# Kernel optimization log

Hardware: AMD Instinct MI355X
Metric: run time of the kernel (lower is better)

Reference implementation:

```python
"""Hybrid parallel-branch autoregressive decoder trunk (DEPTH layers + final RMSNorm).

Per layer l:
  x = x + 0.5 * SwiGLU_1(RMSNorm(x))                       (macaron half-step 1)
  h = RMSNorm(x); z = h @ W_in  (one combined projection, columns partitioned)
  yA = mLSTM matrix memory   (4 heads x 256, chunkwise-parallel, stabilised)
  yB = MoBA block-sparse attention (8 heads x 128, NoPE, top-3 past blocks + own block)
  yC = conv1d(4) + RG-LRU recurrence, times GeLU gate branch (8 channel blocks x 128)
  x = x + W_out( sum_b sigmoid(g_b) * (y_b @ W_up_b) )     (per-channel gates from z)
  x = x + 0.5 * SwiGLU_2(RMSNorm(x))                       (macaron half-step 2)
out = RMSNorm_final(x)
Input x: (BATCH, SEQ, D_MODEL) float32. Output: (BATCH, SEQ, D_MODEL).
"""
import jax
import jax.numpy as jnp
from jax import lax
import numpy as np

D_MODEL = 2048
BATCH = 1
SEQ = 8192
DEPTH = 4

MLSTM_WIDTH = D_MODEL // 2
MLSTM_HEADS = 4
MLSTM_HEAD_DIM = MLSTM_WIDTH // MLSTM_HEADS
MLSTM_CHUNK = 64
MOBA_WIDTH = D_MODEL // 2
MOBA_HEADS = 8
MOBA_BLOCK = 256
MOBA_TOPK = 3
MOBA_QCHUNK = 64
LRU_WIDTH = D_MODEL // 2
LRU_BLOCKS = 8
LRU_BLOCK_DIM = LRU_WIDTH // LRU_BLOCKS
LRU_CONV = 4
LRU_C = 8.0
D_FF = ((8 * D_MODEL // 3 + 127) // 128) * 128
EPS = 1e-6
IN_SPLITS = (MLSTM_WIDTH, MLSTM_WIDTH, MLSTM_WIDTH, MLSTM_WIDTH, MLSTM_HEADS, MLSTM_HEADS, MOBA_WIDTH, MOBA_WIDTH, MOBA_WIDTH, LRU_WIDTH, LRU_WIDTH, D_MODEL, D_MODEL, D_MODEL)
N_IN = sum(IN_SPLITS)


def rms_norm(x, g):
    xf = x.astype(jnp.float32)
    y = xf * lax.rsqrt(jnp.mean(xf * xf, axis=-1, keepdims=True) + EPS)
    return (y * g.astype(jnp.float32)).astype(x.dtype)


def swiglu(h, w_gate, w_up, w_down):
    return (jax.nn.silu(h @ w_gate) * (h @ w_up)) @ w_down


def to_heads(t, n_heads):
    b, s, w = t.shape
    return t.reshape(b, s, n_heads, w // n_heads).transpose(0, 2, 1, 3)


def from_heads(t):
    b, h, s, d = t.shape
    return t.transpose(0, 2, 1, 3).reshape(b, s, h * d)


def mlstm_chunkwise(q, k, v, i_pre, log_f):
    b, h, s, d = q.shape
    nc = s // MLSTM_CHUNK

    def to_chunks(t):
        return jnp.moveaxis(t.reshape(b, h, nc, MLSTM_CHUNK, *t.shape[3:]), 2, 0)

    causal = jnp.tril(jnp.ones((MLSTM_CHUNK, MLSTM_CHUNK), dtype=bool))

    def step(carry, inp):
        c_state, n_state, m_state = carry
        qc, kc, vc, ic, fc = inp
        bcum = jnp.cumsum(fc, axis=-1)
        d_intra = jnp.where(causal, bcum[..., :, None] - bcum[..., None, :] + ic[..., None, :], -jnp.inf)
        d_inter = bcum + m_state[..., None]
        m_t = jnp.maximum(jnp.max(d_intra, axis=-1), d_inter)
        w_intra = jnp.exp(d_intra - m_t[..., None])
        w_inter = jnp.exp(d_inter - m_t)
        sc = jnp.einsum('bhtd,bhsd->bhts', qc, kc) * w_intra
        num = jnp.einsum('bhts,bhsd->bhtd', sc, vc) + w_inter[..., None] * jnp.einsum('bhtk,bhvk->bhtv', qc, c_state)
        den = jnp.sum(sc, axis=-1) + w_inter * jnp.einsum('bhtk,bhk->bht', qc, n_state)
        h_out = num / jnp.maximum(jnp.abs(den), jnp.exp(-m_t))[..., None]
        b_last = bcum[..., -1]
        g = b_last[..., None] - bcum + ic
        m_new = jnp.maximum(b_last + m_state, jnp.max(g, axis=-1))
        decay = jnp.exp(b_last + m_state - m_new)
        w = jnp.exp(g - m_new[..., None])
        c_new = decay[..., None, None] * c_state + jnp.einsum('bhs,bhsv,bhsk->bhvk', w, vc, kc)
        n_new = decay[..., None] * n_state + jnp.einsum('bhs,bhsk->bhk', w, kc)
        return (c_new, n_new, m_new), h_out

    init = (jnp.zeros((b, h, d, d), jnp.float32), jnp.zeros((b, h, d), jnp.float32), jnp.zeros((b, h), jnp.float32))
    _, hs = lax.scan(step, init, (to_chunks(q), to_chunks(k), to_chunks(v), to_chunks(i_pre), to_chunks(log_f)))
    return jnp.moveaxis(hs, 0, 2).reshape(b, h, s, d)


def mlstm_branch(q, k, v, o_pre, i_pre, f_pre, b_i, b_f, head_gain):
    f32 = jnp.float32
    qh = to_heads(q.astype(f32), MLSTM_HEADS)
    kh = to_heads(k.astype(f32), MLSTM_HEADS) * (MLSTM_HEAD_DIM ** -0.5)
    vh = to_heads(v.astype(f32), MLSTM_HEADS)
    ig = (i_pre.astype(f32) + b_i.astype(f32)).transpose(0, 2, 1)
    lf = jax.nn.log_sigmoid(f_pre.astype(f32) + b_f.astype(f32)).transpose(0, 2, 1)
    hh = mlstm_chunkwise(qh, kh, vh, ig, lf)
    hh = hh * lax.rsqrt(jnp.mean(hh * hh, axis=-1, keepdims=True) + EPS)
    hh = from_heads(hh) * head_gain.astype(f32)
    return (jax.nn.sigmoid(o_pre.astype(f32)) * hh).astype(q.dtype)


def moba_attention(q, k, v):
    f32 = jnp.float32
    b, h, s, d = q.shape
    n_blk = -(-s // MOBA_BLOCK)
    s_pad = n_blk * MOBA_BLOCK
    pad = ((0, 0), (0, 0), (0, s_pad - s), (0, 0))
    q, k, v = jnp.pad(q, pad), jnp.pad(k, pad), jnp.pad(v, pad)
    kb = k.reshape(b, h, n_blk, MOBA_BLOCK, d)
    vb = v.reshape(b, h, n_blk, MOBA_BLOCK, d)
    k_mean = jnp.mean(kb.astype(f32), axis=3)
    q_blk = jnp.arange(s_pad) // MOBA_BLOCK
    past = jnp.arange(n_blk)[None, :] < q_blk[:, None]
    gate = jnp.einsum('bhtd,bhnd->bhtn', q.astype(f32), k_mean)
    gate = jnp.where(past, gate, -jnp.inf)
    top_k = min(MOBA_TOPK, n_blk)
    _, sel = lax.top_k(gate, top_k)
    sel_valid = sel < q_blk[None, None, :, None]
    scale = d ** -0.5
    bi = jnp.arange(b)[:, None, None, None]
    hi = jnp.arange(h)[None, :, None, None]

    def one_block(c):
        start = c * MOBA_QCHUNK
        qc = lax.dynamic_slice_in_dim(q, start, MOBA_QCHUNK, axis=2)
        sc = lax.dynamic_slice_in_dim(sel, start, MOBA_QCHUNK, axis=2)
        ok = lax.dynamic_slice_in_dim(sel_valid, start, MOBA_QCHUNK, axis=2)
        k_sel = kb[bi, hi, sc]
        v_sel = vb[bi, hi, sc]
        s_sel = jnp.einsum('bhqd,bhqnkd->bhqnk', qc, k_sel).astype(f32) * scale
        s_sel = jnp.where(ok[..., None], s_sel, -jnp.inf).reshape(b, h, MOBA_QCHUNK, top_k * MOBA_BLOCK)
        own = start // MOBA_BLOCK
        k_own = lax.dynamic_index_in_dim(kb, own, axis=2, keepdims=False)
        v_own = lax.dynamic_index_in_dim(vb, own, axis=2, keepdims=False)
        s_own = jnp.einsum('bhqd,bhkd->bhqk', qc, k_own).astype(f32) * scale
        q_pos = start + jnp.arange(MOBA_QCHUNK)
        k_pos = own * MOBA_BLOCK + jnp.arange(MOBA_BLOCK)
        s_own = jnp.where(k_pos[None, :] <= q_pos[:, None], s_own, -jnp.inf)
        p = jax.nn.softmax(jnp.concatenate([s_sel, s_own], axis=-1), axis=-1).astype(v.dtype)
        p_sel = p[..., :top_k * MOBA_BLOCK].reshape(b, h, MOBA_QCHUNK, top_k, MOBA_BLOCK)
        p_own = p[..., top_k * MOBA_BLOCK:]
        return jnp.einsum('bhqnk,bhqnkd->bhqd', p_sel, v_sel) + jnp.einsum('bhqk,bhkd->bhqd', p_own, v_own)

    out = lax.map(one_block, jnp.arange(s_pad // MOBA_QCHUNK))
    out = jnp.moveaxis(out, 0, 2).reshape(b, h, s_pad, d)
    return out[:, :, :s]


def moba_branch(q, k, v):
    return from_heads(moba_attention(to_heads(q, MOBA_HEADS), to_heads(k, MOBA_HEADS), to_heads(v, MOBA_HEADS)))


def linear_recurrence_combine(e1, e2):
    a1, b1 = e1
    a2, b2 = e2
    return a1 * a2, a2 * b1 + b2


def rglru_branch(xr, gate, conv_w, conv_b, w_a, b_a, w_x, b_x, lam):
    f32 = jnp.float32
    b, s, c = xr.shape
    xc = lax.conv_general_dilated(xr, conv_w[:, None, :], window_strides=(1,), padding=[(LRU_CONV - 1, 0)], dimension_numbers=('NWC', 'WIO', 'NWC'), feature_group_count=c) + conv_b

    def block_diag(t, w, bias):
        return jnp.einsum('bsnc,ncd->bsnd', t.reshape(b, s, LRU_BLOCKS, LRU_BLOCK_DIM), w).reshape(b, s, c) + bias

    r = jax.nn.sigmoid(block_diag(xc, w_a, b_a).astype(f32))
    i = jax.nn.sigmoid(block_diag(xc, w_x, b_x).astype(f32))
    log_a = -LRU_C * r * jax.nn.softplus(-lam.astype(f32))
    a = jnp.exp(log_a)
    u = jnp.sqrt(-jnp.expm1(2.0 * log_a)) * (i * xc.astype(f32))
    _, hseq = lax.associative_scan(linear_recurrence_combine, (a, u), axis=1)
    return (hseq * jax.nn.gelu(gate.astype(f32))).astype(xr.dtype)


def setup_inputs(seed: int = 0) -> dict:
    key = jax.random.key(seed)
    ks = iter(jax.random.split(key, 40))
    f32 = jnp.float32
    L = DEPTH

    def nrm(shape, fan_in):
        return jax.random.normal(next(ks), shape, f32) * (fan_in ** -0.5)

    def gain(shape):
        return 1.0 + 0.01 * jax.random.normal(next(ks), shape, f32)

    def small(shape, scale=0.01):
        return scale * jax.random.normal(next(ks), shape, f32)

    x = jax.random.normal(next(ks), (BATCH, SEQ, D_MODEL), f32)
    ffn1_norm = gain((L, D_MODEL))
    ffn1_w_gate = nrm((L, D_MODEL, D_FF), D_MODEL)
    ffn1_w_up = nrm((L, D_MODEL, D_FF), D_MODEL)
    ffn1_w_down = nrm((L, D_FF, D_MODEL), D_FF)
    mix_norm = gain((L, D_MODEL))
    w_in = nrm((L, D_MODEL, N_IN), D_MODEL)
    mlstm_b_i = small((L, MLSTM_HEADS), 0.1)
    mlstm_b_f = jnp.linspace(3.0, 6.0, MLSTM_HEADS, dtype=f32)[None, :] + small((L, MLSTM_HEADS), 0.1)
    mlstm_head_norm = gain((L, MLSTM_WIDTH))
    lru_conv_w = nrm((L, LRU_CONV, LRU_WIDTH), LRU_CONV)
    lru_conv_b = small((L, LRU_WIDTH))
    lru_w_a = nrm((L, LRU_BLOCKS, LRU_BLOCK_DIM, LRU_BLOCK_DIM), LRU_BLOCK_DIM)
    lru_b_a = small((L, LRU_WIDTH))
    lru_w_x = nrm((L, LRU_BLOCKS, LRU_BLOCK_DIM, LRU_BLOCK_DIM), LRU_BLOCK_DIM)
    lru_b_x = small((L, LRU_WIDTH))
    a0 = jax.random.uniform(next(ks), (L, LRU_WIDTH), f32, 0.9, 0.999)
    p0 = a0 ** (1.0 / LRU_C)
    lru_lambda = jnp.log(p0) - jnp.log1p(-p0)
    w_up_a = nrm((L, MLSTM_WIDTH, D_MODEL), MLSTM_WIDTH)
    w_up_b = nrm((L, MOBA_WIDTH, D_MODEL), MOBA_WIDTH)
    w_up_c = nrm((L, LRU_WIDTH, D_MODEL), LRU_WIDTH)
    w_out = nrm((L, D_MODEL, D_MODEL), D_MODEL)
    ffn2_norm = gain((L, D_MODEL))
    ffn2_w_gate = nrm((L, D_MODEL, D_FF), D_MODEL)
    ffn2_w_up = nrm((L, D_MODEL, D_FF), D_MODEL)
    ffn2_w_down = nrm((L, D_FF, D_MODEL), D_FF)
    final_norm = gain((D_MODEL,))
    return {'x': x, 'ffn1_norm': ffn1_norm, 'ffn1_w_gate': ffn1_w_gate, 'ffn1_w_up': ffn1_w_up, 'ffn1_w_down': ffn1_w_down,
            'mix_norm': mix_norm, 'w_in': w_in, 'mlstm_b_i': mlstm_b_i, 'mlstm_b_f': mlstm_b_f, 'mlstm_head_norm': mlstm_head_norm,
            'lru_conv_w': lru_conv_w, 'lru_conv_b': lru_conv_b, 'lru_w_a': lru_w_a, 'lru_b_a': lru_b_a, 'lru_w_x': lru_w_x,
            'lru_b_x': lru_b_x, 'lru_lambda': lru_lambda, 'w_up_a': w_up_a, 'w_up_b': w_up_b, 'w_up_c': w_up_c, 'w_out': w_out,
            'ffn2_norm': ffn2_norm, 'ffn2_w_gate': ffn2_w_gate, 'ffn2_w_up': ffn2_w_up, 'ffn2_w_down': ffn2_w_down,
            'final_norm': final_norm}


def reference(x, ffn1_norm, ffn1_w_gate, ffn1_w_up, ffn1_w_down, mix_norm, w_in, mlstm_b_i, mlstm_b_f, mlstm_head_norm,
              lru_conv_w, lru_conv_b, lru_w_a, lru_b_a, lru_w_x, lru_b_x, lru_lambda, w_up_a, w_up_b, w_up_c, w_out,
              ffn2_norm, ffn2_w_gate, ffn2_w_up, ffn2_w_down, final_norm):
    split_points = np.cumsum(np.array(IN_SPLITS))[:-1].tolist()
    for l in range(DEPTH):
        x = x + 0.5 * swiglu(rms_norm(x, ffn1_norm[l]), ffn1_w_gate[l], ffn1_w_up[l], ffn1_w_down[l])
        h = rms_norm(x, mix_norm[l])
        z = h @ w_in[l]
        (aq, ak, av, ao, ai, af, bq, bk, bv, cx, cg, ga, gb, gc) = jnp.split(z, split_points, axis=-1)
        y_a = mlstm_branch(aq, ak, av, ao, ai, af, mlstm_b_i[l], mlstm_b_f[l], mlstm_head_norm[l]) @ w_up_a[l]
        y_b = moba_branch(bq, bk, bv) @ w_up_b[l]
        y_c = rglru_branch(cx, cg, lru_conv_w[l], lru_conv_b[l], lru_w_a[l], lru_b_a[l], lru_w_x[l], lru_b_x[l], lru_lambda[l]) @ w_up_c[l]
        merged = jax.nn.sigmoid(ga) * y_a + jax.nn.sigmoid(gb) * y_b + jax.nn.sigmoid(gc) * y_c
        x = x + merged @ w_out[l]
        x = x + 0.5 * swiglu(rms_norm(x, ffn2_norm[l]), ffn2_w_gate[l], ffn2_w_up[l], ffn2_w_down[l])
    return rms_norm(x, final_norm)
```

## Files before the change

### kernel.hip

```cpp
#include <hip/hip_runtime.h>
#include <cstdio>
#include <cstdint>
#include <cstring>
#define LAS __attribute__((address_space(3)))
typedef unsigned short bf16;
constexpr int T_SEQ = 8192, DM = 2048, DFF = 5504, NLAYER = 4;
constexpr int NGU = 2 * DFF;
constexpr int NZ = 13312;
constexpr int NZP = 15616;
constexpr int NZT = 2048;
constexpr int Z_AQ = 0, Z_AK = 1024, Z_AO = 2048, Z_BQ = 3072, Z_BK = 4096, Z_CX = 5120, Z_CG = 6144, Z_GA = 7168, Z_GB = 9216, Z_GC = 11264;
constexpr int ZT_AV = 0, ZT_BV = 1024;
constexpr float RMS_EPS = 1e-6f;
__device__ __forceinline__ float bf2f(unsigned short b) { return __uint_as_float(((unsigned)b) << 16); }
__device__ __forceinline__ unsigned short f2bf(float f) { unsigned u = __float_as_uint(f); return (unsigned short)((u + 0x7fffu + ((u >> 16) & 1u)) >> 16); }
__device__ __forceinline__ float sigmoidf_(float x) { return 1.f / (1.f + __expf(-x)); }
__device__ __forceinline__ float lo_bf(unsigned w) { return __uint_as_float(w << 16); }
__device__ __forceinline__ float hi_bf(unsigned w) { return __uint_as_float(w & 0xffff0000u); }
__device__ __forceinline__ int win_src_col(int n) {
    if (n < 2048) return n;
    if (n < 3072) return 3072 + (n - 2048);
    if (n < 5120) return n + 1032;
    if (n < 13312) return n + 2056;
    if (n < 13320) return 4096 + (n - 13312);
    if (n < 13568) return -1;
    if (n < 14592) return 2048 + (n - 13568);
    return 6152 + (n - 14592);
}
#define MIX_LRU 1
#define MIX_ML 1
#define MIX_MOBA 1
namespace pg8 {
#define PG8_LAS __attribute__((address_space(3)))
typedef unsigned short bf16_t;
typedef short bf16x8 __attribute__((ext_vector_type(8)));
typedef float f32x4 __attribute__((ext_vector_type(4)));
typedef unsigned u32x4 __attribute__((ext_vector_type(4)));
constexpr int BM = 256, BK = 64, HALF = 128, HTB = HALF * BK * 2  , STAGE_BYTES = 8 * HTB, NXCD = 8, WGM = 8;

__host__ __device__ __forceinline__ int lds_byte(int r, int c) { const int st = (r >> 4) * 2 + (c >> 5), rr = r & 15, cc = c & 31, ob = rr * 64 + cc * 2; return st * 1024 + (ob ^ (((ob >> 9) & 1) << 5)); }
__host__ __device__ __forceinline__ void stage_rc(int b, int& R, int& C) { const int st = b / 1024, sb = b % 1024, swz = sb ^ (((sb >> 9) & 1) << 5); R = (st >> 1) * 16 + swz / 64; C = (st & 1) * 32 + (swz % 64) / 2; }
__host__ __device__ __forceinline__ int perm32(int rho) { const int n = rho >> 4, i = rho & 15; return 8 * (i >> 2) + 4 * n + (i & 3); }

struct Unit { int pm, pn, aux; };
struct Gemm { const bf16_t* A; const bf16_t* Bt; int M, N, K; };

struct StaticOrder {
    int nM, nN, nwg, G, c;
    __host__ __device__ void init(int M, int N, int G_, int c_) { nM = M / BM; nN = N / BM; nwg = nM * nN; G = G_; c = c_; }
    __host__ __device__ __forceinline__ bool next(int i, Unit& u) const {
        const long L = (long)i * G + c; if (L >= nwg) return false;
        int wgid = (int)L; { const int q = nwg / NXCD, r = nwg % NXCD, xcd = wgid % NXCD, off = wgid / NXCD; wgid = (xcd < r ? xcd * (q + 1) : r * (q + 1) + (xcd - r) * q) + off; }
        const int nig = WGM * nN, gid = wgid / nig, fm = gid * WGM, gsz = (nM - fm) < WGM ? (nM - fm) : WGM;
        u.pm = fm + ((wgid % nig) % gsz); u.pn = (wgid % nig) / gsz; u.aux = 0; return true;
    }
    __device__ __forceinline__ void bases(const Gemm& g, const Unit& u, size_t tstep, const char*& a, const char*& b) const { a = (const char*)g.A + (size_t)u.pm * tstep; b = (const char*)g.Bt + (size_t)u.pn * tstep; }
    __device__ __forceinline__ void a_ready(const Unit&) const {}
    __device__ __forceinline__ void done(const Unit&) const {}
};
__device__ __forceinline__ unsigned cvt_pk_bf16(float lo, float hi) { unsigned r; asm volatile("v_cvt_pk_bf16_f32 %0, %1, %2" : "=v"(r) : "v"(lo), "v"(hi)); return r; }
typedef float f32x2 __attribute__((ext_vector_type(2)));
typedef unsigned u32x2 __attribute__((ext_vector_type(2)));
__device__ __forceinline__ float fast_sigmoid(float x) { return __builtin_amdgcn_rcpf(1.f + __expf(-x)); }
__device__ __forceinline__ void row_rstd8(const PG8_LAS float* tab, int rloc, float (&rs)[2][4]) {
#pragma unroll
    for (int ai = 0; ai < 2; ++ai)
#pragma unroll
        for (int m = 0; m < 4; ++m) rs[ai][m] = tab[rloc + ai * HALF + m * 16];
}
__device__ __forceinline__ void rstd_table(const float* SSQ, PG8_LAS float* tab, int panel, int tid) {
    asm volatile("" : "+v"(tid));
    const float* p = SSQ + ((size_t)panel * BM + (tid >> 1)) * 32 + (tid & 1) * 16; float t = 0.f;
#pragma unroll
    for (int q = 0; q < 4; ++q) { const f32x4 a = *(const f32x4*)(p + 4 * q); t += (a[0] + a[1]) + (a[2] + a[3]); }
    t += __shfl_xor(t, 1);
    if ((tid & 1) == 0) tab[tid >> 1] = __builtin_amdgcn_rsqf(t * (1.f / 2048.f) + 1e-6f);
    asm volatile("s_waitcnt lgkmcnt(0)" ::: "memory"); __builtin_amdgcn_s_barrier(); asm volatile("" ::: "memory");
}
struct EpiSwiGLU {
    static constexpr bool PERM = true, AFTER_DRAIN = false;
    bf16_t* O; const float* SSQ; const PG8_LAS float* tab; int ldc; int panel;
    __device__ __forceinline__ void operator()(const f32x4 (&acc)[2][2][4][2], const Unit& u, int wr, int wc, int fr, int fq) const {
        const int row0 = u.pm * BM + wr * 64 + fr, col0 = u.pn * HALF + wc * 32 + 8 * fq;
        float rs[2][4]; row_rstd8(tab, wr * 64 + fr, rs);
#pragma unroll
        for (int ai = 0; ai < 2; ++ai)
#pragma unroll
            for (int m = 0; m < 4; ++m) { bf16_t* rowp = O + (size_t)(row0 + ai * HALF + m * 16) * ldc + col0;
                const f32x2 r2 = (f32x2){rs[ai][m], rs[ai][m]}; f32x2 h2[4];
#pragma unroll
                for (int n = 0; n < 2; ++n)
#pragma unroll
                    for (int q = 0; q < 2; ++q) { const f32x2 g = (f32x2){acc[ai][0][m][n][2 * q], acc[ai][0][m][n][2 * q + 1]} * r2, up = (f32x2){acc[ai][1][m][n][2 * q], acc[ai][1][m][n][2 * q + 1]} * r2;
                        const f32x2 t = g * (-1.4426950408889634f); f32x2 d; d.x = __builtin_amdgcn_exp2f(t.x); d.y = __builtin_amdgcn_exp2f(t.y); d = d + 1.0f;
                        f32x2 rc; rc.x = __builtin_amdgcn_rcpf(d.x); rc.y = __builtin_amdgcn_rcpf(d.y); h2[n * 2 + q] = (g * up) * rc; }
                u32x4 w; w.x = cvt_pk_bf16(h2[0].x, h2[0].y); w.y = cvt_pk_bf16(h2[1].x, h2[1].y); w.z = cvt_pk_bf16(h2[2].x, h2[2].y); w.w = cvt_pk_bf16(h2[3].x, h2[3].y);
                *(u32x4*)rowp = w; }
    }
};
struct EpiResAdd {
    static constexpr bool PERM = false, AFTER_DRAIN = false;
    float* X; bf16_t* XB; float* SSQ; int ldc; float alpha;
    __device__ __forceinline__ void operator()(const f32x4 (&acc)[2][2][4][2], const Unit& u, int wr, int wc, int fr, int fq) const {
        const int row0 = u.pm * BM + wr * 64 + fr, col0 = u.pn * BM + wc * 32 + 4 * fq;
        u32x2 xv[3][4];
#define RA_LOAD(rg, b) do { const bf16_t* rp_ = XB + (size_t)(row0 + ((rg) >> 2) * HALF + ((rg) & 3) * 16) * ldc + col0; \
            xv[b][0] = *(const u32x2*)(rp_); xv[b][1] = *(const u32x2*)(rp_ + 16); xv[b][2] = *(const u32x2*)(rp_ + HALF); xv[b][3] = *(const u32x2*)(rp_ + HALF + 16); } while (0)
        RA_LOAD(0, 0); RA_LOAD(1, 1);
#pragma unroll
        for (int rg = 0; rg < 8; ++rg) { const int ai = rg >> 2, m = rg & 3;
            if (rg + 2 < 8) RA_LOAD(rg + 2, (rg + 2) % 3);
            const size_t row = (size_t)(row0 + ai * HALF + m * 16); bf16_t* rowb = XB + row * ldc + col0; float ss = 0.f;
#pragma unroll
            for (int bj = 0; bj < 2; ++bj)
#pragma unroll
                for (int n = 0; n < 2; ++n) { const u32x2 o = xv[rg % 3][bj * 2 + n]; const f32x4 p = acc[ai][bj][m][n] * alpha;
                    u32x2 w; w.x = cvt_pk_bf16(__uint_as_float(o.x << 16) + p[0], __uint_as_float(o.x & 0xffff0000u) + p[1]); w.y = cvt_pk_bf16(__uint_as_float(o.y << 16) + p[2], __uint_as_float(o.y & 0xffff0000u) + p[3]);
                    *(u32x2*)(rowb + bj * HALF + n * 16) = w;
                    const float r0 = __uint_as_float(w.x << 16), r1 = __uint_as_float(w.x & 0xffff0000u), r2 = __uint_as_float(w.y << 16), r3 = __uint_as_float(w.y & 0xffff0000u);
                    ss += (r0 * r0 + r1 * r1) + (r2 * r2 + r3 * r3); }
            ss += __shfl_xor(ss, 16); ss += __shfl_xor(ss, 32);
            if (fq == 0) SSQ[row * 32 + u.pn * 4 + wc] = ss; }
#undef RA_LOAD
    }
};
struct EpiZ {
    static constexpr bool PERM = true, AFTER_DRAIN = false;
    bf16_t* Z; float* G; bf16_t* ZT; const float* SSQ; const PG8_LAS float* tab; int ldz; int ldt; int panel; int pad;
    __device__ __forceinline__ void operator()(const f32x4 (&acc)[2][2][4][2], const Unit& u, int wr, int wc, int fr, int fq) const {
        const int row0 = u.pm * BM + wr * 64 + fr;
        if (u.aux == 0) {
            float rs[2][4]; row_rstd8(tab, wr * 64 + fr, rs);
            const int col0 = u.pn * BM + wc * 64 + 8 * fq;
#pragma unroll
            for (int ai = 0; ai < 2; ++ai)
#pragma unroll
                for (int m = 0; m < 4; ++m) { bf16_t* rowp = Z + (size_t)(row0 + ai * HALF + m * 16) * ldz + col0; const float r = rs[ai][m];
#pragma unroll
                    for (int bj = 0; bj < 2; ++bj) { const f32x4 v0 = acc[ai][bj][m][0] * r, v1 = acc[ai][bj][m][1] * r;
                        u32x4 w; w.x = cvt_pk_bf16(v0[0], v0[1]); w.y = cvt_pk_bf16(v0[2], v0[3]); w.z = cvt_pk_bf16(v1[0], v1[1]); w.w = cvt_pk_bf16(v1[2], v1[3]);
                        *(u32x4*)(rowp + bj * 32) = w; } }
        } else if (u.aux == 1) {
            float rs[2][4]; row_rstd8(tab, wr * 64 + fr, rs);
            if (wc == 0 && fq == 0) {
#pragma unroll
                for (int ai = 0; ai < 2; ++ai)
#pragma unroll
                    for (int m = 0; m < 4; ++m) { float* gp = G + (size_t)(row0 + ai * HALF + m * 16) * 8;
                        *(f32x4*)gp = acc[ai][0][m][0] * rs[ai][m]; *(f32x4*)(gp + 4) = acc[ai][0][m][1] * rs[ai][m]; } }
        } else {
            const int tb = u.pn * BM + wc * 32 + 8 * fq; float rt[16];
#pragma unroll
            for (int j = 0; j < 16; ++j) rt[j] = tab[wc * 32 + 8 * fq + 128 * (j >> 3) + (j & 7)];
            const int col0 = tb;
#pragma unroll
            for (int ai = 0; ai < 2; ++ai)
#pragma unroll
                for (int m = 0; m < 4; ++m) { bf16_t* rowp = ZT + (size_t)(row0 + ai * HALF + m * 16) * ldt + col0;
#pragma unroll
                    for (int bj = 0; bj < 2; ++bj) { const f32x4 v0 = acc[ai][bj][m][0], v1 = acc[ai][bj][m][1];
                        u32x4 w; w.x = cvt_pk_bf16(v0[0] * rt[8 * bj], v0[1] * rt[8 * bj + 1]); w.y = cvt_pk_bf16(v0[2] * rt[8 * bj + 2], v0[3] * rt[8 * bj + 3]);
                        w.z = cvt_pk_bf16(v1[0] * rt[8 * bj + 4], v1[1] * rt[8 * bj + 5]); w.w = cvt_pk_bf16(v1[2] * rt[8 * bj + 6], v1[3] * rt[8 * bj + 7]);
                        *(u32x4*)(rowp + bj * HALF) = w; } }
        }
    }
};
struct ZOrder : StaticOrder {
    __device__ __forceinline__ bool next(int i, Unit& u) const {
        if (!StaticOrder::next(i, u)) return false;
        const int v = u.pn;
        if (v < 52) u.aux = 0; else if (v == 52) u.aux = 1; else { u.aux = 2; u.pn = u.pm; u.pm = v - 53; }
        return true;
    }
    __device__ __forceinline__ void bases(const Gemm& g, const Unit& u, size_t tstep, const char*& a, const char*& b) const {
        if (u.aux == 2) { a = (const char*)g.Bt + (size_t)(53 + u.pm) * tstep; b = (const char*)g.A + (size_t)u.pn * tstep; }
        else { a = (const char*)g.A + (size_t)u.pm * tstep; b = (const char*)g.Bt + (size_t)u.pn * tstep; }
    }
};
struct EpiMerge {
    static constexpr bool PERM = true, AFTER_DRAIN = false;
    bf16_t* MG; const bf16_t* Zg; int ldm; int ldz; int gstride; int pad;
    __device__ __forceinline__ void operator()(const f32x4 (&acc)[2][2][4][2], const Unit& u, int wr, int wc, int fr, int fq) const {
        const int row0 = u.pm * BM + wr * 64 + fr, col0 = u.pn * BM + wc * 32 + 8 * fq; const bool first = (u.aux == 0); const bf16_t* zg = Zg + (size_t)u.aux * gstride;
        u32x4 gzb[3], odb[3];
#define MG_LOAD(st, b) do { const size_t r_ = (size_t)(row0 + ((st) >> 3) * HALF + (((st) >> 1) & 3) * 16); const int c_ = col0 + ((st) & 1) * HALF; \
            gzb[b] = *(const u32x4*)(zg + r_ * ldz + c_); odb[b] = (u32x4){0u, 0u, 0u, 0u}; if (!first) odb[b] = *(const u32x4*)(MG + r_ * ldm + c_); } while (0)
        MG_LOAD(0, 0); MG_LOAD(1, 1);
#pragma unroll
        for (int st = 0; st < 16; ++st) { const int ai = st >> 3, m = (st >> 1) & 3, bj = st & 1;
            if (st + 2 < 16) MG_LOAD(st + 2, (st + 2) % 3);
            const size_t r = (size_t)(row0 + ai * HALF + m * 16); const int c = col0 + bj * HALF;
            const u32x4 gz = gzb[st % 3], old = odb[st % 3];
            float o[8];
#pragma unroll
            for (int j = 0; j < 4; ++j) { const unsigned gw = gz[j], ow = old[j];
                const float g0 = __uint_as_float(gw << 16), g1 = __uint_as_float(gw & 0xffff0000u), o0 = __uint_as_float(ow << 16), o1 = __uint_as_float(ow & 0xffff0000u);
                const float a0 = acc[ai][bj][m][j >> 1][(j & 1) * 2], a1 = acc[ai][bj][m][j >> 1][(j & 1) * 2 + 1];
                o[2 * j] = o0 + fast_sigmoid(g0) * a0; o[2 * j + 1] = o1 + fast_sigmoid(g1) * a1; }
            u32x4 w; w.x = cvt_pk_bf16(o[0], o[1]); w.y = cvt_pk_bf16(o[2], o[3]); w.z = cvt_pk_bf16(o[4], o[5]); w.w = cvt_pk_bf16(o[6], o[7]);
            *(u32x4*)(MG + r * ldm + c) = w; }
#undef MG_LOAD
    }
};
struct MergeOrder : StaticOrder {
    size_t astride, bstride;
    __device__ __forceinline__ bool next(int i, Unit& u) const { if (!StaticOrder::next(i / 3, u)) return false; u.aux = i % 3; return true; }
    __device__ __forceinline__ void bases(const Gemm& g, const Unit& u, size_t tstep, const char*& a, const char*& b) const {
        a = (const char*)(g.A + (size_t)u.aux * astride) + (size_t)u.pm * tstep; b = (const char*)(g.Bt + (size_t)u.aux * bstride) + (size_t)u.pn * tstep; }
};
template <class Epi, class Sched, bool ALIGN_EPI = false, bool SP2 = false>
__device__ __forceinline__ void gemm_phase(PG8_LAS unsigned char* lds, const Gemm g, const Sched& S, const Epi& E) {
    int tid_ = threadIdx.x; asm volatile("" : "+v"(tid_));
    const int tid = tid_, wid = __builtin_amdgcn_readfirstlane(tid >> 6), lane = tid & 63, wr = wid >> 2, wc = wid & 3, fr = lane & 15, fq = lane >> 4;
    const int K = g.K, nt = K / BK;
    unsigned voffA[2], voffB[2];
#pragma unroll
    for (int i = 0; i < 2; ++i) { int R, C; stage_rc(tid * 16 + i * 8192, R, C); const int Rb = Epi::PERM ? ((R & ~31) + perm32(R & 31)) : R;
        voffA[i] = (unsigned)(R * K + C) * 2u; voffB[i] = (unsigned)(Rb * K + C) * 2u; }
    const size_t kstep = (size_t)(BK * 2);
    const size_t hstep = (size_t)HALF * K * 2;
    const size_t tstep = 2 * hstep;
    const unsigned ldsw = (unsigned)wid * 1024u;
    const int aoff = lds_byte(wr * 64 + fr, fq * 8), boff = lds_byte(wc * 32 + fr, fq * 8);
#define PG8_SA(b, h) (((b) * 2 + (h)) * HTB)
#define PG8_SB(b, h) ((4 + (b) * 2 + (h)) * HTB)
#define PG8_STAGE(bufoff, gbase, voff) do { _Pragma("unroll") for (int _i = 0; _i < 2; ++_i) \
        __builtin_amdgcn_global_load_lds((const unsigned*)((const char*)(gbase) + (voff)[_i]), (PG8_LAS unsigned*)(lds + (bufoff) + ldsw + _i * 8192), 16, 0, 0); } while (0)
#define PG8_LDA(dst, b, h) do { _Pragma("unroll") for (int m = 0; m < 4; ++m) _Pragma("unroll") for (int k = 0; k < 2; ++k) dst[m][k] = *(const PG8_LAS bf16x8*)(lds + PG8_SA(b, h) + aoff + m * 2048 + k * 1024); } while (0)
#define PG8_LDB(dst, b, h) do { _Pragma("unroll") for (int n = 0; n < 2; ++n) _Pragma("unroll") for (int k = 0; k < 2; ++k) dst[n][k] = *(const PG8_LAS bf16x8*)(lds + PG8_SB(b, h) + boff + n * 2048 + k * 1024); } while (0)
#define PG8_MMA(ai, bj, At, Bt) do { __builtin_amdgcn_s_setprio(1); _Pragma("unroll") for (int m = 0; m < 4; ++m) _Pragma("unroll") for (int n = 0; n < 2; ++n) _Pragma("unroll") for (int k = 0; k < 2; ++k) \
        acc[ai][bj][m][n] = __builtin_amdgcn_mfma_f32_16x16x32_bf16(Bt[n][k], At[m][k], acc[ai][bj][m][n], 0, 0, 0); __builtin_amdgcn_s_setprio(0); } while (0)
#define PG8_WAIT_V(n) asm volatile("s_waitcnt vmcnt(" #n ")" ::: "memory")
#define PG8_WAIT_L(n) asm volatile("s_waitcnt lgkmcnt(" #n ")" ::: "memory")
#define PG8_BAR __builtin_amdgcn_s_barrier()
#define PG8_SCHED __builtin_amdgcn_sched_barrier(0)
    Unit cur, nxt; int ui = 0;
    if (!S.next(0, cur)) return;
    f32x4 acc[2][2][4][2];
#pragma unroll
    for (int a = 0; a < 2; ++a)
#pragma unroll
        for (int b = 0; b < 2; ++b)
#pragma unroll
            for (int m = 0; m < 4; ++m)
#pragma unroll
                for (int n = 0; n < 2; ++n) acc[a][b][m][n] = (f32x4){0.f, 0.f, 0.f, 0.f};
    bf16x8 At[4][2], B0[2][2], B1[2][2];
    const char* cA; const char* cB; S.bases(g, cur, tstep, cA, cB);
    S.a_ready(cur);
    if constexpr (SP2) {
        PG8_STAGE(PG8_SB(0, 0), cB, voffB); PG8_STAGE(PG8_SB(0, 1), cB + hstep, voffB); PG8_STAGE(PG8_SA(0, 0), cA, voffA); PG8_STAGE(PG8_SA(0, 1), cA + hstep, voffA);
        if (wr == 1) PG8_BAR;
        PG8_WAIT_V(2); PG8_BAR;
        PG8_STAGE(PG8_SB(1, 0), cB + kstep, voffB); PG8_STAGE(PG8_SA(1, 0), cA + kstep, voffA); PG8_STAGE(PG8_SB(1, 1), cB + hstep + kstep, voffB);
        PG8_WAIT_V(6); PG8_BAR;
    } else {
        PG8_STAGE(PG8_SB(0, 0), cB, voffB); PG8_STAGE(PG8_SA(0, 0), cA, voffA); PG8_STAGE(PG8_SB(0, 1), cB + hstep, voffB); PG8_STAGE(PG8_SA(0, 1), cA + hstep, voffA);
        if (wr == 1) PG8_BAR;
        PG8_WAIT_V(4); PG8_BAR;
        PG8_STAGE(PG8_SB(1, 0), cB + kstep, voffB); PG8_STAGE(PG8_SA(1, 0), cA + kstep, voffA); PG8_STAGE(PG8_SB(1, 1), cB + hstep + kstep, voffB);
        PG8_WAIT_V(6); PG8_BAR;
    }
    for (;;) {
        const bool has_next = S.next(ui + 1, nxt);
        const char* nA = cA; const char* nB = cB; if (has_next) S.bases(g, nxt, tstep, nA, nB);
        for (int t = 0; t < nt; t += 2) {
            const bool last = (t == nt - 2);
            const char* a1 = cA + (size_t)(t + 1) * kstep;
            const char* a2 = last ? nA : cA + (size_t)(t + 2) * kstep; const char* b2 = last ? nB : cB + (size_t)(t + 2) * kstep;
            const char* a3 = a2 + kstep; const char* b3 = b2 + kstep;
            if (last && has_next) S.a_ready(nxt);
            if constexpr (SP2) {
            PG8_LDB(B0, 0, 0); PG8_LDB(B1, 0, 1); PG8_SCHED; PG8_LDA(At, 0, 0); PG8_STAGE(PG8_SA(1, 1), a1 + hstep, voffA);
            PG8_WAIT_V(8); PG8_WAIT_L(0); PG8_BAR; PG8_MMA(0, 0, At, B0); PG8_MMA(0, 1, At, B1); PG8_BAR; PG8_SCHED;
            PG8_LDA(At, 0, 1); PG8_STAGE(PG8_SB(0, 0), b2, voffB); PG8_STAGE(PG8_SB(0, 1), b2 + hstep, voffB); PG8_STAGE(PG8_SA(0, 0), a2, voffA);
            PG8_WAIT_V(8); PG8_WAIT_L(0); PG8_BAR; PG8_MMA(1, 0, At, B0); PG8_MMA(1, 1, At, B1); PG8_BAR; PG8_SCHED;
            PG8_LDB(B0, 1, 0); PG8_LDB(B1, 1, 1); PG8_SCHED; PG8_LDA(At, 1, 0); PG8_STAGE(PG8_SA(0, 1), a2 + hstep, voffA);
            PG8_WAIT_V(8); PG8_WAIT_L(0); PG8_BAR; PG8_MMA(0, 0, At, B0); PG8_MMA(0, 1, At, B1); PG8_BAR; PG8_SCHED;
            PG8_LDA(At, 1, 1); PG8_STAGE(PG8_SB(1, 0), b3, voffB); PG8_STAGE(PG8_SB(1, 1), b3 + hstep, voffB); PG8_STAGE(PG8_SA(1, 0), a3, voffA);
            PG8_WAIT_V(8); PG8_WAIT_L(0); PG8_BAR; PG8_MMA(1, 0, At, B0); PG8_MMA(1, 1, At, B1); PG8_BAR; PG8_SCHED;
            } else {
            PG8_LDB(B0, 0, 0); PG8_SCHED; PG8_LDA(At, 0, 0); PG8_STAGE(PG8_SA(1, 1), a1 + hstep, voffA);
            PG8_WAIT_L(8); PG8_BAR; PG8_WAIT_L(0); PG8_MMA(0, 0, At, B0); PG8_BAR; PG8_SCHED;
            PG8_LDB(B1, 0, 1); PG8_STAGE(PG8_SB(0, 0), b2, voffB);
            PG8_BAR; PG8_WAIT_L(0); PG8_MMA(0, 1, At, B1); PG8_BAR;
            PG8_LDA(At, 0, 1); PG8_STAGE(PG8_SA(0, 0), a2, voffA);
            PG8_BAR; PG8_WAIT_L(0); PG8_MMA(1, 0, At, B0); PG8_BAR; PG8_SCHED;
            PG8_STAGE(PG8_SB(0, 1), b2 + hstep, voffB);
            PG8_WAIT_V(6); PG8_BAR; PG8_MMA(1, 1, At, B1); PG8_BAR;
            PG8_LDB(B0, 1, 0); PG8_SCHED; PG8_LDA(At, 1, 0); PG8_STAGE(PG8_SA(0, 1), a2 + hstep, voffA);
            PG8_WAIT_L(8); PG8_BAR; PG8_WAIT_L(0); PG8_MMA(0, 0, At, B0); PG8_BAR; PG8_SCHED;
            PG8_LDB(B1, 1, 1); PG8_STAGE(PG8_SB(1, 0), b3, voffB);
            PG8_BAR; PG8_WAIT_L(0); PG8_MMA(0, 1, At, B1); PG8_BAR;
            PG8_LDA(At, 1, 1); PG8_STAGE(PG8_SA(1, 0), a3, voffA);
            PG8_BAR; PG8_WAIT_L(0); PG8_MMA(1, 0, At, B0); PG8_BAR; PG8_SCHED;
            PG8_STAGE(PG8_SB(1, 1), b3 + hstep, voffB);
            PG8_WAIT_V(6); PG8_BAR; PG8_MMA(1, 1, At, B1); PG8_BAR;
            }
        }
        if constexpr (ALIGN_EPI) { if (wr == 0) PG8_BAR; }
        if constexpr (!Epi::AFTER_DRAIN) { E(acc, cur, wr, wc, fr, fq); S.done(cur); }
        if (!has_next) break;
#pragma unroll
        for (int a = 0; a < 2; ++a)
#pragma unroll
            for (int b = 0; b < 2; ++b)
#pragma unroll
                for (int m = 0; m < 4; ++m)
#pragma unroll
                    for (int n = 0; n < 2; ++n) acc[a][b][m][n] = (f32x4){0.f, 0.f, 0.f, 0.f};
        cur = nxt; cA = nA; cB = nB; ++ui;
        if constexpr (ALIGN_EPI) { if (wr == 1) PG8_BAR; }
    }
    PG8_WAIT_V(0);
    if constexpr (!ALIGN_EPI) { if (wr == 0) PG8_BAR; }
    PG8_BAR;
    if constexpr (Epi::AFTER_DRAIN) { E.fused(acc, cur, wr, wc, fr, fq, lds, wid, lane); S.done(cur); }
#undef PG8_SA
#undef PG8_SB
#undef PG8_STAGE
#undef PG8_LDA
#undef PG8_LDB
#undef PG8_MMA
#undef PG8_WAIT_V
#undef PG8_WAIT_L
#undef PG8_BAR
#undef PG8_SCHED
}
}
#define XB_TMO      128
#define XB_XCNT(j)  (256  + 64 * (j))
#define XB_XSUB(j)  (1280 + 64 * (j))
#define XB_XGEN(j)  (2304 + 64 * (j))
#define XB_TOP      3328
#define XB_TOPGEN   3392
#define XCD_BAR_WORDS 3456
#define XB_SPIN_CAP (1u << 18)

__device__ __forceinline__ unsigned xb_ld(unsigned* p)              { return __hip_atomic_load(p, __ATOMIC_RELAXED, __HIP_MEMORY_SCOPE_AGENT); }
__device__ __forceinline__ unsigned xb_add(unsigned* p, unsigned v) { return __hip_atomic_fetch_add(p, v, __ATOMIC_RELAXED, __HIP_MEMORY_SCOPE_AGENT); }
__device__ __forceinline__ unsigned xb_xcc_id() { return (unsigned)__builtin_amdgcn_s_getreg((3 << 11) | 20) & 0xFu; }
#define XB_SPIN(cond, bar) do { unsigned _sp = 0; while (cond) { __builtin_amdgcn_s_sleep(1); \
    if ((++_sp & 255u) == 0u) { if (xb_ld(&(bar)[XB_TMO])) break; if (_sp > XB_SPIN_CAP) { atomicAdd(&(bar)[XB_TMO], 1u); break; } } } } while (0)

struct XcdBarrier {
    unsigned* bar; unsigned x;
    volatile LAS unsigned* st;
};

__device__ __forceinline__ XcdBarrier xcd_barrier_post(unsigned* bar, volatile LAS unsigned* st) {
    XcdBarrier b; b.bar = bar; b.x = xb_xcc_id(); b.st = st;
    if (threadIdx.x == 0) (void)xb_add(&bar[XB_XCNT(b.x)], 1u);
    return b;
}
__device__ __forceinline__ void xcd_barrier_complete(unsigned* bar, unsigned x, unsigned& nloc, unsigned& nx) {
    const unsigned G = gridDim.x * gridDim.y * gridDim.z;
    unsigned sum, cnt, mine, sp = 0u;
    for (;;) {
        sum = 0u; cnt = 0u; mine = 0u;
#pragma unroll
        for (unsigned j = 0; j < 16; ++j) { const unsigned c = xb_ld(&bar[XB_XCNT(j)]); sum += c; cnt += (c > 0u) ? 1u : 0u; mine = (j == x) ? c : mine; }
        if (sum == G) break;
        __builtin_amdgcn_s_sleep(1);
        if ((++sp & 255u) == 0u) { if (xb_ld(&bar[XB_TMO])) break; if (sp > XB_SPIN_CAP) { atomicAdd(&bar[XB_TMO], 1u); break; } }
    }
    nloc = mine > 0u ? mine : 1u; nx = cnt > 0u ? cnt : 1u;
}

__device__ __forceinline__ void xcd_barrier(const XcdBarrier& b) {
    asm volatile("s_waitcnt vmcnt(0)" ::: "memory");
    __syncthreads();
    if (threadIdx.x == 0) {
        unsigned* bar = b.bar;
        __builtin_amdgcn_s_waitcnt(0);
        unsigned nloc = b.st[0], nx = b.st[1];
        if (nloc == 0u) { xcd_barrier_complete(bar, b.x, nloc, nx); b.st[0] = nloc; b.st[1] = nx; }
        const unsigned old = xb_add(&bar[XB_XSUB(b.x)], 1u);
        const unsigned gen = old / nloc;
        if (old + 1u == (gen + 1u) * nloc) {
            __builtin_amdgcn_fence(__ATOMIC_RELEASE, "agent");
            asm volatile("s_waitcnt vmcnt(0)" ::: "memory");
            const unsigned og = xb_add(&bar[XB_TOP], 1u);
            const unsigned tg = og / nx;
            if (og + 1u == (tg + 1u) * nx) xb_add(&bar[XB_TOPGEN], 1u);
            else XB_SPIN(xb_ld(&bar[XB_TOPGEN]) == tg, bar);
            __builtin_amdgcn_fence(__ATOMIC_ACQUIRE, "agent");
            xb_add(&bar[XB_XGEN(b.x)], 1u);
            asm volatile("s_waitcnt vmcnt(0)" ::: "memory");
        } else {
            XB_SPIN(xb_ld(&bar[XB_XGEN(b.x)]) == gen, bar);
            __builtin_amdgcn_fence(__ATOMIC_ACQUIRE, "agent");
            asm volatile("s_waitcnt vmcnt(0)" ::: "memory");
        }
    }
    __syncthreads();
}
constexpr size_t MiB = 1u << 20;
constexpr size_t SZ_WGU = (size_t)NGU * DM * 2, SZ_WD = (size_t)DM * DFF * 2, SZ_WIN = (size_t)NZP * DM * 2, SZ_WUP = (size_t)DM * 1024 * 2, SZ_WOUT = (size_t)DM * DM * 2, SZ_LRUW = (size_t)8 * 256 * 128 * 2;
constexpr size_t LW_GU1 = 0, LW_D1 = LW_GU1 + SZ_WGU, LW_IN = LW_D1 + SZ_WD, LW_UPA = LW_IN + SZ_WIN, LW_UPB = LW_UPA + SZ_WUP, LW_UPC = LW_UPB + SZ_WUP, LW_OUT = LW_UPC + SZ_WUP,
                 LW_GU2 = LW_OUT + SZ_WOUT, LW_D2 = LW_GU2 + SZ_WGU, LW_LRU = LW_D2 + SZ_WD, LW_END = LW_LRU + SZ_LRUW;
constexpr size_t LW_STRIDE = (LW_END + MiB - 1) / MiB * MiB;
constexpr size_t SZ_Y = (size_t)T_SEQ * 1024 * 2;
constexpr size_t WS_CTL = 0, CTL_BYTES = 2 * MiB, WS_W = CTL_BYTES, WS_X = WS_W + NLAYER * LW_STRIDE, WS_HN = WS_X + (size_t)T_SEQ * DM * 4, WS_HID = WS_HN + (size_t)T_SEQ * DM * 2,
                 WS_Z = WS_HID + (size_t)T_SEQ * DFF * 2, WS_ZT = WS_Z + (size_t)T_SEQ * NZ * 2, WS_G = WS_ZT + (size_t)NZT * T_SEQ * 2, WS_YA = WS_G + 1 * MiB, WS_YB = WS_YA + SZ_Y, WS_YC = WS_YB + SZ_Y,
                 WS_MG = WS_YC + SZ_Y, WS_SCR = WS_MG + (size_t)T_SEQ * DM * 2;
constexpr size_t SC_XC = 0, SC_LA = SC_XC + (size_t)T_SEQ * 1024 * 4, SC_LU = SC_LA + (size_t)T_SEQ * 1024 * 4, SC_MLA = SC_LU + (size_t)T_SEQ * 1024 * 4, SC_MLM = SC_MLA + 1 * MiB, SC_MLF = SC_MLM + 1 * MiB,
                 SC_KM = SC_MLF + 1 * MiB, SC_CARRY = SC_KM + 1 * MiB, SC_AKT = SC_CARRY + 1 * MiB, SC_LST = SC_AKT + (size_t)1024 * T_SEQ * 2, SC_CST = SC_LST + (size_t)64 * 4 * 65536 * 4, SC_NL = SC_CST + (size_t)64 * 4 * 65536 * 2,
                 SC_NST = SC_NL + 1 * MiB, SC_BG = SC_NST + 1 * MiB, SC_MST = SC_BG + 1 * MiB, SC_SEL = SC_MST + 1 * MiB, SC_PLSE = SC_SEL + 1 * MiB, SC_PO = SC_PLSE + 1 * MiB, SC_SSQ = SC_PO + (size_t)T_SEQ * 8 * 3 * 128 * 2, SC_END = SC_SSQ + 1 * MiB;
constexpr size_t WS_END = WS_SCR + SC_END;
constexpr int CW_BAR = 1024, MAX_LAUNCH = 96, CW_Q = 512;
constexpr int LDS_STAGE = 131072, LDS_MISC = LDS_STAGE, LDS_BYTES = 147456;

#include <hip/hip_runtime.h>
__device__ __forceinline__ unsigned pk_bf16(float lo, float hi) { unsigned r; asm volatile("v_cvt_pk_bf16_f32 %0, %1, %2" : "=v"(r) : "v"(lo), "v"(hi)); return r; }
struct PItem { int l, hf, p_lo, p_hi; };
constexpr int MAX_ITEMS = 48;
struct MegaArgs { const float* in[26]; float* out; unsigned char* ws; int n_items, do_pro, do_fin, li; PItem items[MAX_ITEMS]; };
__device__ __forceinline__ float wave_sum(float v) {
#pragma unroll
    for (int o = 1; o < 64; o <<= 1) v += __shfl_xor(v, o);
    return v;
}
constexpr int CT_GU = (NGU / 64) * (DM / 64), CT_D = (DM / 64) * (DFF / 64), CT_IN = (NZP / 64) * (DM / 64), CT_UP = (DM / 64) * (1024 / 64), CT_OUT = (DM / 64) * (DM / 64), CT_LRU = 8 * 4 * 2;
constexpr int CT_LAYER = 2 * CT_GU + 2 * CT_D + CT_IN + 3 * CT_UP + CT_OUT + CT_LRU;
typedef float f32x4w __attribute__((ext_vector_type(4)));
typedef unsigned u32x4w __attribute__((ext_vector_type(4)));
struct ConvTile { const float* sp; const float* gs; bf16* dp; int K, Nsrc; float sc, gm; };
template <class KA> __device__ __forceinline__ ConvTile conv_desc(KA a, int gidx, int lane) {
    const int l = gidx / CT_LAYER; int r = gidx - l * CT_LAYER; unsigned char* lw = a->ws + WS_W + (size_t)l * LW_STRIDE;
    const float* s0; const float* s1 = nullptr; const float* gs = nullptr; bf16* dst; int K, Nsrc, mode = 0, ntn;
    if (r < CT_GU) { gs = a->in[1] + (size_t)l * DM; s0 = a->in[2] + (size_t)l * DM * DFF; s1 = a->in[3] + (size_t)l * DM * DFF; dst = (bf16*)(lw + LW_GU1); K = DM; Nsrc = DFF; mode = 1; ntn = NGU / 64; }
    else if ((r -= CT_GU) < CT_D) { s0 = a->in[4] + (size_t)l * DFF * DM; dst = (bf16*)(lw + LW_D1); K = DFF; Nsrc = DM; ntn = DM / 64; }
    else if ((r -= CT_D) < CT_IN) { gs = a->in[5] + (size_t)l * DM; s0 = a->in[6] + (size_t)l * DM * 15368; dst = (bf16*)(lw + LW_IN); K = DM; Nsrc = 15368; mode = 2; ntn = NZP / 64; }
    else if ((r -= CT_IN) < CT_LRU) { const int blk = r >> 3; r &= 7; s0 = a->in[12] + ((size_t)l * 8 + blk) * 128 * 128; s1 = a->in[14] + ((size_t)l * 8 + blk) * 128 * 128; dst = (bf16*)(lw + LW_LRU) + (size_t)blk * 256 * 128; K = 128; Nsrc = 128; mode = 3; ntn = 4; }
    else if ((r -= CT_LRU) < 3 * CT_UP) { const int b = r / CT_UP; r -= b * CT_UP; s0 = (b == 0 ? a->in[17] : (b == 1 ? a->in[18] : a->in[19])) + (size_t)l * 1024 * DM; dst = (bf16*)(lw + LW_UPA + (size_t)b * SZ_WUP); K = 1024; Nsrc = DM; ntn = DM / 64; }
    else if ((r -= 3 * CT_UP) < CT_OUT) { s0 = a->in[20] + (size_t)l * DM * DM; dst = (bf16*)(lw + LW_OUT); K = DM; Nsrc = DM; ntn = DM / 64; }
    else if ((r -= CT_OUT) < CT_GU) { gs = a->in[21] + (size_t)l * DM; s0 = a->in[22] + (size_t)l * DM * DFF; s1 = a->in[23] + (size_t)l * DM * DFF; dst = (bf16*)(lw + LW_GU2); K = DM; Nsrc = DFF; mode = 1; ntn = NGU / 64; }
    else { r -= CT_GU; s0 = a->in[24] + (size_t)l * DFF * DM; dst = (bf16*)(lw + LW_D2); K = DFF; Nsrc = DM; ntn = DM / 64; }
    int nti, kti; if (mode == 1 || mode == 2) { const int grp = r >> 7, w = r & 127; kti = w >> 2; nti = grp * 4 + (w & 3); } else { nti = r % ntn; kti = r / ntn; }
    const int n0 = nti * 64, k0 = kti * 64, n = n0 + (lane & 15) * 4; const float* src = s0; int col = n; float sc = 1.f;
    if (mode == 1) { const int b = (n >> 7) & 1; col = ((n >> 8) << 7) | (n & 127); src = b ? s1 : s0; }
    else if (mode == 2) { int nl = n; if (n < NZ) { const int p_ = n & 255; nl = (n & ~255) + 64 * ((p_ >> 5) & 3) + 32 * (p_ >> 7) + (p_ & 31); }
        col = win_src_col(nl); if (nl >= Z_AK && nl < Z_AO) sc = 0.0625f; }
    else if (mode == 3) { src = (n & 128) ? s1 : s0; col = n & 127; }
    if (col < 0) { sc = 0.f; col = 0; }
    ConvTile t; t.sp = src + (size_t)(k0 + (lane >> 4)) * Nsrc + col; t.gs = (gs ? gs : a->in[1]) + k0 % DM + (lane >> 4); t.gm = gs ? 1.f : 0.f; t.dp = dst + (size_t)n0 * K + k0; t.K = K; t.Nsrc = Nsrc; t.sc = sc; return t;
}
__device__ __forceinline__ void conv_load(const ConvTile& t, f32x4w (&v)[16], float (&g)[16]) {
#pragma unroll
    for (int i = 0; i < 16; ++i) g[i] = t.gs[4 * i];
#pragma unroll
    for (int i = 0; i < 16; ++i) v[i] = __builtin_nontemporal_load((const f32x4w*)(t.sp + (size_t)(4 * i) * t.Nsrc));
}
__device__ __forceinline__ void conv_finish(const ConvTile& t, const f32x4w (&v)[16], const float (&gg)[16], LAS unsigned short* tl, int lane) {
    const int nl = (lane & 15) * 4;
#pragma unroll
    for (int i = 0; i < 16; ++i) { const float g = (gg[i] * t.gm + (1.f - t.gm)) * t.sc;
        LAS unsigned* w = (LAS unsigned*)(tl + (4 * i + (lane >> 4)) * 66 + nl); w[0] = pk_bf16(v[i][0] * g, v[i][1] * g); w[1] = pk_bf16(v[i][2] * g, v[i][3] * g); }
    asm volatile("s_waitcnt lgkmcnt(0)" ::: "memory");
    const int kc = (lane & 7) * 8;
#pragma unroll
    for (int q = 0; q < 8; ++q) { const int r = 8 * q + (lane >> 3); unsigned w[4];
#pragma unroll
        for (int e = 0; e < 4; ++e) w[e] = (unsigned)tl[(kc + 2 * e) * 66 + r] | ((unsigned)tl[(kc + 2 * e + 1) * 66 + r] << 16);
        __builtin_nontemporal_store((u32x4w){w[0], w[1], w[2], w[3]}, (u32x4w*)(t.dp + (size_t)r * t.K + kc)); }
    asm volatile("s_waitcnt lgkmcnt(0)" ::: "memory");
}
template <class KA> __device__ __forceinline__ void convert_range(KA a, LAS unsigned char* lds, int t_lo, int t_hi, int rank, int nrank) {
    int tid_ = threadIdx.x; asm volatile("" : "+v"(tid_));
    const int lane = tid_ & 63, wave = __builtin_amdgcn_readfirstlane(tid_ >> 6); LAS unsigned short* tl = (LAS unsigned short*)(lds + wave * 16384);
    const int stride = nrank * 8; int it = t_lo + rank * 8 + wave;
    if (it >= t_hi) return;
    f32x4w va[16], vb[16]; float ga[16], gb[16];
    ConvTile ta = conv_desc(a, it, lane), tb = ta; conv_load(ta, va, ga);
    for (;;) {
        const bool nb = (it + stride) < t_hi; tb = conv_desc(a, nb ? it + stride : it, lane); conv_load(tb, vb, gb);
        conv_finish(ta, va, ga, tl, lane);
        if (!nb) break;
        it += stride;
        const bool na = (it + stride) < t_hi; ta = conv_desc(a, na ? it + stride : it, lane); conv_load(ta, va, ga);
        conv_finish(tb, vb, gb, tl, lane);
        if (!na) break;
        it += stride;
    }
}
constexpr int CVT_PRO = 8704, CVT_GU = 9600, CVT_Z = 7400, CVT_TOTAL = NLAYER * CT_LAYER;
__host__ __device__ constexpr int cvt_slot_lo(int q) { return CVT_PRO + (q / 3) * (2 * CVT_GU + CVT_Z) + (q % 3 == 0 ? 0 : (q % 3 == 1 ? CVT_GU : CVT_GU + CVT_Z)); }
__host__ __device__ constexpr int cvt_slot_hi(int q) { return cvt_slot_lo(q) + (q % 3 == 1 ? CVT_Z : CVT_GU); }
__host__ __device__ constexpr int cvt_need_before(int q) {
    return (q / 3) * CT_LAYER + (q % 3 == 0 ? CT_GU + CT_D + CT_IN : (q % 3 == 1 ? CT_GU + CT_D + CT_IN + CT_LRU + 3 * CT_UP + CT_OUT + CT_GU : CT_LAYER + ((q / 3) + 1 < NLAYER ? CT_GU : 0))); }
__host__ __device__ constexpr bool cvt_schedule_ok() { if (CVT_PRO < CT_GU) return false; for (int q = 0; q < 3 * NLAYER; ++q) { const int hi = cvt_slot_hi(q) < CVT_TOTAL ? cvt_slot_hi(q) : CVT_TOTAL; if (hi < cvt_need_before(q)) return false; } return cvt_slot_hi(3 * NLAYER - 1) >= CVT_TOTAL; }
static_assert(cvt_schedule_ok(), "conversion schedule: a weight matrix would be read before it is converted");
__device__ __forceinline__ void phase_xinit(const float* x, float* X, bf16* XB, float* SSQ) {
    int tid_ = threadIdx.x; asm volatile("" : "+v"(tid_));
    const int lane = tid_ & 63, gw = blockIdx.x * 8 + (tid_ >> 6), nw = gridDim.x * 8;
    for (int row = gw; row < T_SEQ; row += nw) {
        const float4* xr = (const float4*)(x + (size_t)row * DM) + lane;
        float4 v[8]; float ss = 0.f;
#pragma unroll
        for (int j = 0; j < 8; ++j) v[j] = xr[64 * j];
#pragma unroll
        for (int j = 0; j < 8; ++j) { const unsigned w0 = pk_bf16(v[j].x, v[j].y), w1 = pk_bf16(v[j].z, v[j].w); ((uint2*)(XB + (size_t)row * DM))[lane + 64 * j] = make_uint2(w0, w1);
            const float r0 = lo_bf(w0), r1 = hi_bf(w0), r2 = lo_bf(w1), r3 = hi_bf(w1); ss += (r0 * r0 + r1 * r1) + (r2 * r2 + r3 * r3); }
        ss = wave_sum(ss);
        if (lane < 32) SSQ[(size_t)row * 32 + lane] = (lane == 0) ? ss : 0.f;
    }
}
__device__ __forceinline__ void phase_final(const bf16* XB, const float* g, float* out) {
    int tid_ = threadIdx.x; asm volatile("" : "+v"(tid_));
    const int lane = tid_ & 63, gw = blockIdx.x * 8 + (tid_ >> 6), nw = gridDim.x * 8;
    for (int row = gw; row < T_SEQ; row += nw) {
        const uint4* xr = (const uint4*)(XB + (size_t)row * DM) + lane;
        uint4 w[4]; float ss = 0.f;
#pragma unroll
        for (int j = 0; j < 4; ++j) w[j] = xr[64 * j];
#pragma unroll
        for (int j = 0; j < 4; ++j) { const float a0 = lo_bf(w[j].x), a1 = hi_bf(w[j].x), a2 = lo_bf(w[j].y), a3 = hi_bf(w[j].y), a4 = lo_bf(w[j].z), a5 = hi_bf(w[j].z), a6 = lo_bf(w[j].w), a7 = hi_bf(w[j].w);
            ss += (a0 * a0 + a1 * a1) + (a2 * a2 + a3 * a3) + (a4 * a4 + a5 * a5) + (a6 * a6 + a7 * a7); }
        const float rstd = rsqrtf(wave_sum(ss) * (1.f / DM) + RMS_EPS);
#pragma unroll
        for (int j = 0; j < 4; ++j) { const float4 g0 = *(const float4*)(g + 512 * j + 8 * lane), g1 = *(const float4*)(g + 512 * j + 8 * lane + 4); float* o = out + (size_t)row * DM + 512 * j + 8 * lane;
            *(float4*)o = make_float4(lo_bf(w[j].x) * rstd * g0.x, hi_bf(w[j].x) * rstd * g0.y, lo_bf(w[j].y) * rstd * g0.z, hi_bf(w[j].y) * rstd * g0.w);
            *(float4*)(o + 4) = make_float4(lo_bf(w[j].z) * rstd * g1.x, hi_bf(w[j].z) * rstd * g1.y, lo_bf(w[j].w) * rstd * g1.z, hi_bf(w[j].w) * rstd * g1.w); }
    }
}
__device__ __forceinline__ void phase_norm(const float* src, const float* g, bf16* obf, float* of32, float* xcopy) {
    int tid_ = threadIdx.x; asm volatile("" : "+v"(tid_));
    const int lane = tid_ & 63, gw = blockIdx.x * 8 + (tid_ >> 6), nw = gridDim.x * 8;
    const float4* gr = (const float4*)g + lane;
    for (int row = gw; row < T_SEQ; row += nw) {
        const float4* xr = (const float4*)(src + (size_t)row * DM) + lane;
        float4 v[8]; float ss = 0.f;
#pragma unroll
        for (int j = 0; j < 8; ++j) { v[j] = xr[64 * j]; ss += v[j].x * v[j].x + v[j].y * v[j].y + v[j].z * v[j].z + v[j].w * v[j].w; }
        const float rstd = rsqrtf(wave_sum(ss) * (1.f / DM) + RMS_EPS);
        if (xcopy) {
#pragma unroll
            for (int j = 0; j < 8; ++j) ((float4*)(xcopy + (size_t)row * DM))[lane + 64 * j] = v[j]; }
#pragma unroll
        for (int j = 0; j < 8; ++j) { const float4 gg = gr[64 * j]; const float a = v[j].x * rstd * gg.x, b = v[j].y * rstd * gg.y, c = v[j].z * rstd * gg.z, d = v[j].w * rstd * gg.w;
            if (of32) ((float4*)(of32 + (size_t)row * DM))[lane + 64 * j] = make_float4(a, b, c, d);
            else ((uint2*)(obf + (size_t)row * DM))[lane + 64 * j] = make_uint2((unsigned)f2bf(a) | ((unsigned)f2bf(b) << 16), (unsigned)f2bf(c) | ((unsigned)f2bf(d) << 16)); }
    }
}
typedef short bf16x8 __attribute__((ext_vector_type(8)));
typedef short bf16x4 __attribute__((ext_vector_type(4)));
typedef float f32x16 __attribute__((ext_vector_type(16)));
typedef float f32x4v __attribute__((ext_vector_type(4)));
typedef unsigned u32x4v __attribute__((ext_vector_type(4)));
#define MFMA32(a, b, c) __builtin_amdgcn_mfma_f32_32x32x16_bf16((a), (b), (c), 0, 0, 0)
__device__ __forceinline__ bf16x8 pack8(const float* v) { typedef unsigned u32x4_ __attribute__((ext_vector_type(4))); u32x4_ w; w.x = pk_bf16(v[0], v[1]); w.y = pk_bf16(v[2], v[3]); w.z = pk_bf16(v[4], v[5]); w.w = pk_bf16(v[6], v[7]); return __builtin_bit_cast(bf16x8, w); }
__device__ __forceinline__ float gelu_tanh_f(float x) { const float u = 0.7978845608028654f * (x + 0.044715f * x * x * x); const float th = 1.f - 2.f / (1.f + __expf(2.f * u)); return 0.5f * x * (1.f + th); }
__device__ __forceinline__ int kperm(int r) { return (r & 0x13) | ((r & 4) << 1) | ((r & 8) >> 1); }
__device__ __forceinline__ float neg_expm1_small(float x, float a_half) {
    const float p = -x * (1.f + x * (0.5f + x * (0.16666667f + x * (0.041666668f + x * (0.0083333338f + x * 0.0013888889f)))));
    return (x > -0.25f) ? p : (1.f - a_half * a_half);
}
#define LRU_BAR() do { asm volatile("s_waitcnt vmcnt(0) lgkmcnt(0)" ::: "memory"); __builtin_amdgcn_s_barrier(); asm volatile("" ::: "memory"); } while (0)
template <int PASS> __device__ __forceinline__ void lru_pass(const bf16* __restrict__ Z, const bf16* __restrict__ LW, const float* __restrict__ cw_g, const float* __restrict__ cb_g, const float* __restrict__ b_a, const float* __restrict__ b_x, const float* __restrict__ lam,
                                                              float2* __restrict__ CARRY, bf16* __restrict__ YC, LAS unsigned char* lds) {
    int tid_ = threadIdx.x; asm volatile("" : "+v"(tid_));
    const int tid = tid_, lane = tid & 63, wave = __builtin_amdgcn_readfirstlane(tid >> 6), r = lane & 31, hh = lane >> 5, jt = wave & 3, th = wave >> 2;
    LAS unsigned short* RAW = (LAS unsigned short*)lds; LAS unsigned char* XC = lds + 36864; LAS unsigned short* GT = (LAS unsigned short*)(lds + 69632);
    LAS float* xcomp = (LAS float*)(lds + LDS_MISC + 1024);
    for (int u = blockIdx.x; u < 512; u += gridDim.x) {
        const int R = u >> 3, blk = u & 7, tok0 = R * 128, dd = 32 * jt + r, d = blk * 128 + dd;
        LRU_BAR();
        { int t_ = tid; asm volatile("" : "+v"(t_));
#pragma unroll
          for (int i = 0; i < 5; ++i) { const int idx = t_ + 512 * i; if (idx < 131 * 16) { const int row = idx >> 4, c = idx & 15, t = tok0 - 3 + row; u32x4v v = (u32x4v){0u, 0u, 0u, 0u};
              if (t >= 0) v = *(const u32x4v*)(Z + (size_t)t * NZ + Z_CX + blk * 128 + c * 8); *(LAS u32x4v*)(RAW + row * 128 + c * 8) = v; } }
          if (PASS == 2) {
#pragma unroll
              for (int i = 0; i < 4; ++i) { const int idx = t_ + 512 * i, row = idx >> 4, c = idx & 15; *(LAS u32x4v*)(GT + row * 128 + c * 8) = *(const u32x4v*)(Z + (size_t)(tok0 + row) * NZ + Z_CG + blk * 128 + c * 8); } } }
        const bf16* wt = LW + (size_t)blk * 256 * 128;
        bf16x8 ba[8], bx[8];
#pragma unroll
        for (int s = 0; s < 8; ++s) { ba[s] = *(const bf16x8*)(wt + (size_t)dd * 128 + 16 * s + 8 * hh); bx[s] = *(const bf16x8*)(wt + (size_t)(128 + dd) * 128 + 16 * s + 8 * hh); }
        const float bav = b_a[d], bxv = b_x[d], sp8 = 8.f * log1pf(expf(-lam[d]));
        const float w0 = cw_g[d], w1 = cw_g[1024 + d], w2 = cw_g[2048 + d], w3 = cw_g[3072 + d], wb = cb_g[d];
        float hc = 0.f;
        if (PASS == 2) { for (int q0 = 0; q0 < R; q0 += 8) { float2 cc[8];
#pragma unroll
                for (int j = 0; j < 8; ++j) cc[j] = (q0 + j < R) ? CARRY[(size_t)(q0 + j) * 1024 + d] : make_float2(1.f, 0.f);
#pragma unroll
                for (int j = 0; j < 8; ++j) hc = hc * cc[j].x + cc[j].y; } }
        LRU_BAR();
        { const int c8 = tid & 15; const float* cwp = cw_g + blk * 128 + c8 * 8; float cw[4][8], cbv[8];
#pragma unroll
          for (int jj = 0; jj < 4; ++jj) { const float4 q0 = *(const float4*)(cwp + jj * 1024), q1 = *(const float4*)(cwp + jj * 1024 + 4); cw[jj][0] = q0.x; cw[jj][1] = q0.y; cw[jj][2] = q0.z; cw[jj][3] = q0.w; cw[jj][4] = q1.x; cw[jj][5] = q1.y; cw[jj][6] = q1.z; cw[jj][7] = q1.w; }
          { const float4 q0 = *(const float4*)(cb_g + blk * 128 + c8 * 8), q1 = *(const float4*)(cb_g + blk * 128 + c8 * 8 + 4); cbv[0] = q0.x; cbv[1] = q0.y; cbv[2] = q0.z; cbv[3] = q0.w; cbv[4] = q1.x; cbv[5] = q1.y; cbv[6] = q1.z; cbv[7] = q1.w; }
#pragma unroll
          for (int i = 0; i < 4; ++i) { const int t = (tid >> 4) + 32 * i; float xv[8];
#pragma unroll
              for (int e = 0; e < 8; ++e) xv[e] = cbv[e];
#pragma unroll
              for (int jj = 0; jj < 4; ++jj) { const u32x4v raw = *(const LAS u32x4v*)(RAW + (t + jj) * 128 + c8 * 8);
                  xv[0] += cw[jj][0] * lo_bf(raw[0]); xv[1] += cw[jj][1] * hi_bf(raw[0]); xv[2] += cw[jj][2] * lo_bf(raw[1]); xv[3] += cw[jj][3] * hi_bf(raw[1]);
                  xv[4] += cw[jj][4] * lo_bf(raw[2]); xv[5] += cw[jj][5] * hi_bf(raw[2]); xv[6] += cw[jj][6] * lo_bf(raw[3]); xv[7] += cw[jj][7] * hi_bf(raw[3]); }
              *(LAS bf16x8*)(XC + t * 256 + ((c8 ^ (t & 15)) << 4)) = pack8(xv); } }
        LRU_BAR();
        float av[2][16], uv[2][16]; float Aw = 1.f, Hw = 0.f;
        float Ag[2][4], Hg[2][4], Ap[2][4], Hp[2][4];
#pragma unroll
        for (int tt = 0; tt < 2; ++tt) {
            const int tl0 = 64 * th + 32 * tt;
            f32x16 accA, accX;
#pragma unroll
            for (int i = 0; i < 16; ++i) { accA[i] = 0.f; accX[i] = 0.f; }
#pragma unroll
            for (int s = 0; s < 8; ++s) { const bf16x8 af = *(const LAS bf16x8*)(XC + (tl0 + r) * 256 + (((2 * s + hh) ^ (r & 15)) << 4)); accA = MFMA32(af, ba[s], accA); accX = MFMA32(af, bx[s], accX); }
#pragma unroll
            for (int gq = 0; gq < 4; ++gq) { const int t0 = tl0 + 8 * gq + 4 * hh; float cxr[7];
#pragma unroll
                for (int q = 0; q < 7; ++q) cxr[q] = bf2f(RAW[(t0 + q) * 128 + dd]);
#pragma unroll
                for (int e = 0; e < 4; ++e) { const int i = 4 * gq + e;
                    const float xc = wb + w0 * cxr[e] + w1 * cxr[e + 1] + w2 * cxr[e + 2] + w3 * cxr[e + 3];
                    const float rr = __builtin_amdgcn_rcpf(1.f + __expf(-(accA[i] + bav))), ig = __builtin_amdgcn_rcpf(1.f + __expf(-(accX[i] + bxv)));
                    const float la = -sp8 * rr, a_ = __expf(la); av[tt][i] = a_; uv[tt][i] = __builtin_amdgcn_sqrtf(neg_expm1_small(2.f * la, a_)) * (ig * xc); } }
#pragma unroll
            for (int gq = 0; gq < 4; ++gq) { float A = av[tt][4 * gq], H = uv[tt][4 * gq];
#pragma unroll
                for (int e = 1; e < 4; ++e) { H = H * av[tt][4 * gq + e] + uv[tt][4 * gq + e]; A *= av[tt][4 * gq + e]; }
                Ag[tt][gq] = A; Hg[tt][gq] = H; Ap[tt][gq] = __shfl_xor(A, 32); Hp[tt][gq] = __shfl_xor(H, 32); }
#pragma unroll
            for (int p = 0; p < 8; ++p) { const bool own = ((p & 1) == hh); const float A = own ? Ag[tt][p >> 1] : Ap[tt][p >> 1], H = own ? Hg[tt][p >> 1] : Hp[tt][p >> 1]; Hw = Hw * A + H; Aw *= A; }
        }
        if (hh == 0) { xcomp[(wave * 32 + r) * 2] = Aw; xcomp[(wave * 32 + r) * 2 + 1] = Hw; }
        LRU_BAR();
        if (PASS == 1) {
            if (th == 0 && hh == 0) { const float A1 = xcomp[((wave + 4) * 32 + r) * 2], H1 = xcomp[((wave + 4) * 32 + r) * 2 + 1]; CARRY[(size_t)R * 1024 + d] = make_float2(Aw * A1, Hw * A1 + H1); }
        } else {
            if (th == 1) { const float A0 = xcomp[((wave - 4) * 32 + r) * 2], H0 = xcomp[((wave - 4) * 32 + r) * 2 + 1]; hc = hc * A0 + H0; }
#pragma unroll
            for (int tt = 0; tt < 2; ++tt) { const int tl0 = 64 * th + 32 * tt; float hin[4];
#pragma unroll
                for (int p = 0; p < 8; ++p) { const bool own = ((p & 1) == hh); if (own) hin[p >> 1] = hc; const float A = own ? Ag[tt][p >> 1] : Ap[tt][p >> 1], H = own ? Hg[tt][p >> 1] : Hp[tt][p >> 1]; hc = hc * A + H; }
#pragma unroll
                for (int gq = 0; gq < 4; ++gq) { float h = hin[gq]; const int t0 = tl0 + 8 * gq + 4 * hh;
#pragma unroll
                    for (int e = 0; e < 4; ++e) { h = h * av[tt][4 * gq + e] + uv[tt][4 * gq + e];
                        YC[(size_t)(tok0 + t0 + e) * 1024 + d] = f2bf(h * gelu_tanh_f(bf2f(GT[(t0 + e) * 128 + dd]))); } } }
        }
    }
    LRU_BAR();
}
__device__ __forceinline__ float wave_incl_sum(float v, int lane) {
#pragma unroll
    for (int o = 1; o < 64; o <<= 1) { const float t = __shfl_up(v, o); if (lane >= o) v += t; }
    return v;
}
__device__ __forceinline__ float wave_incl_max(float v, int lane) {
#pragma unroll
    for (int o = 1; o < 64; o <<= 1) { const float t = __shfl_up(v, o); if (lane >= o) v = fmaxf(v, t); }
    return v;
}
__device__ __forceinline__ float wave_max(float v) {
#pragma unroll
    for (int o = 1; o < 64; o <<= 1) v = fmaxf(v, __shfl_xor(v, o));
    return v;
}
constexpr int ML_L = 128, ML_NC = T_SEQ / ML_L;
struct ChunkGates { float a0, a1, b0, b1, Bc; };
__device__ __forceinline__ ChunkGates chunk_gates(const float* G, float bi, float bfv, int tok0, int h, int lane) {
    const size_t t = (size_t)tok0 + 2 * lane;
    const float ip0 = G[t * 8 + h] + bi, fp0 = G[t * 8 + 4 + h] + bfv, ip1 = G[(t + 1) * 8 + h] + bi, fp1 = G[(t + 1) * 8 + 4 + h] + bfv;
    const float lf0 = fminf(fp0, 0.f) - log1pf(expf(-fabsf(fp0))), lf1 = fminf(fp1, 0.f) - log1pf(expf(-fabsf(fp1)));
    const float s1 = lf0 + lf1, inc = wave_incl_sum(s1, lane), excl = inc - s1;
    ChunkGates g; g.b0 = excl + lf0; g.b1 = inc; g.Bc = __builtin_bit_cast(float, __builtin_amdgcn_readlane(__builtin_bit_cast(int, inc), 63)); g.a0 = ip0 - g.b0; g.a1 = ip1 - g.b1; return g;
}
__device__ __forceinline__ void ml_ktrans(const bf16* __restrict__ Z, bf16* __restrict__ AKT, LAS unsigned char* lds) {
    int tid_ = threadIdx.x; asm volatile("" : "+v"(tid_));
    const int lane = tid_ & 63, wave = __builtin_amdgcn_readfirstlane(tid_ >> 6), gw = blockIdx.x * 8 + wave, nw = gridDim.x * 8;
    LAS unsigned short* tl = (LAS unsigned short*)(lds + wave * 16384);
    for (int u = gw; u < 2048; u += nw) { const int tok0 = (u >> 4) * 64, ch0 = (u & 15) * 64;
#pragma unroll
        for (int i = 0; i < 8; ++i) { const int tk = 8 * i + (lane >> 3), cc = (lane & 7) * 8;
            *(LAS u32x4v*)(tl + tk * 72 + cc) = *(const u32x4v*)(Z + (size_t)(tok0 + tk) * NZ + Z_AK + ch0 + cc); }
        asm volatile("s_waitcnt lgkmcnt(0)" ::: "memory");
#pragma unroll
        for (int i = 0; i < 8; ++i) { const int ch = 8 * i + (lane >> 3), tc = (lane & 7) * 8; unsigned w[4];
#pragma unroll
            for (int e = 0; e < 4; ++e) w[e] = (unsigned)tl[(tc + 2 * e) * 72 + ch] | ((unsigned)tl[(tc + 2 * e + 1) * 72 + ch] << 16);
            *(uint4*)(AKT + (size_t)(ch0 + ch) * T_SEQ + tok0 + tc) = make_uint4(w[0], w[1], w[2], w[3]); }
        asm volatile("s_waitcnt lgkmcnt(0)" ::: "memory");
    }
}
template <int CHUNKS> __device__ __forceinline__ void ml_stage(LAS unsigned char* dst, const bf16* src, size_t row_stride, int tid) {
    asm volatile("" : "+v"(tid));
    u32x4v v[8];
#pragma unroll
    for (int i = 0; i < 8; ++i) { const int idx = tid + 512 * i, row = idx / CHUNKS, c = idx % CHUNKS; v[i] = *(const u32x4v*)(src + (size_t)row * row_stride + c * 8); }
#pragma unroll
    for (int i = 0; i < 8; ++i) { const int idx = tid + 512 * i, row = idx / CHUNKS, c = idx % CHUNKS; *(LAS u32x4v*)(dst + row * (CHUNKS * 16) + ((c ^ (row & 15)) << 4)) = v[i]; }
}
#define ML_BAR() do { asm volatile("s_waitcnt vmcnt(0) lgkmcnt(0)" ::: "memory"); __builtin_amdgcn_s_barrier(); asm volatile("" ::: "memory"); } while (0)
template <int CHUNKS> __device__ __forceinline__ void ml_load(u32x4v (&v)[8], const bf16* src, size_t row_stride, int tid) {
    asm volatile("" : "+v"(tid));
#pragma unroll
    for (int i = 0; i < 8; ++i) { const int idx = tid + 512 * i, row = idx / CHUNKS, c = idx % CHUNKS; v[i] = *(const u32x4v*)(src + (size_t)row * row_stride + c * 8); }
}
template <int CHUNKS> __device__ __forceinline__ void ml_store(LAS unsigned char* dst, const u32x4v (&v)[8], int tid) {
    asm volatile("" : "+v"(tid));
#pragma unroll
    for (int i = 0; i < 8; ++i) { const int idx = tid + 512 * i, row = idx / CHUNKS, c = idx % CHUNKS; *(LAS u32x4v*)(dst + row * (CHUNKS * 16) + ((c ^ (row & 15)) << 4)) = v[i]; }
}
#define ML_BAR_L() do { asm volatile("s_waitcnt lgkmcnt(0)" ::: "memory"); __builtin_amdgcn_s_barrier(); asm volatile("" ::: "memory"); } while (0)
__device__ __forceinline__ void ml_local(const bf16* __restrict__ ZT, const bf16* __restrict__ AKT, const float* __restrict__ G, const float* __restrict__ b_i, const float* __restrict__ b_f, float* __restrict__ LST, float* __restrict__ NL, float2* __restrict__ BG, LAS unsigned char* lds) {
    int tid_ = threadIdx.x; asm volatile("" : "+v"(tid_));
    const int tid = tid_, lane = tid & 63, wave = __builtin_amdgcn_readfirstlane(tid >> 6), r = lane & 31, hh = lane >> 5, it = wave;
    LAS float* wl = (LAS float*)(lds + LDS_MISC + 12288);
    for (int u = blockIdx.x; u < ML_NC * 4; u += gridDim.x) { const int c = u >> 2, h = u & 3, tok0 = c * ML_L;
        ML_BAR();
        ml_stage<16>(lds, ZT + (size_t)(ZT_AV + h * 256) * T_SEQ + tok0, T_SEQ, tid);
        ml_stage<16>(lds + 65536, AKT + (size_t)(h * 256) * T_SEQ + tok0, T_SEQ, tid);
        if (wave == 0) { const ChunkGates cg = chunk_gates(G, b_i[h], b_f[h], tok0, h, lane);
            const float g0 = cg.Bc + cg.a0, g1 = cg.Bc + cg.a1, Gc = wave_max(fmaxf(g0, g1));
            wl[2 * lane] = __expf(g0 - Gc); wl[2 * lane + 1] = __expf(g1 - Gc);
            if (lane == 0) BG[h * ML_NC + c] = make_float2(cg.Bc, Gc); }
        ML_BAR();
        f32x16 acc[8];
#pragma unroll
        for (int jt = 0; jt < 8; ++jt)
#pragma unroll
            for (int i = 0; i < 16; ++i) acc[jt][i] = 0.f;
        const int vrow = 32 * it + r, x = r & 15;
#pragma unroll 2
        for (int s = 0; s < 8; ++s) {
            const u32x4v vr = *(const LAS u32x4v*)(lds + vrow * 256 + (((2 * s + hh) ^ x) << 4));
            const f32x4v w0 = *(const LAS f32x4v*)(wl + 16 * s + 8 * hh), w1 = *(const LAS f32x4v*)(wl + 16 * s + 8 * hh + 4);
            float vv[8] = {lo_bf(vr[0]) * w0[0], hi_bf(vr[0]) * w0[1], lo_bf(vr[1]) * w0[2], hi_bf(vr[1]) * w0[3], lo_bf(vr[2]) * w1[0], hi_bf(vr[2]) * w1[1], lo_bf(vr[3]) * w1[2], hi_bf(vr[3]) * w1[3]};
            const bf16x8 af = pack8(vv);
#pragma unroll
            for (int jt = 0; jt < 8; ++jt) { const bf16x8 bfr = *(const LAS bf16x8*)(lds + 65536 + (32 * jt + r) * 256 + (((2 * s + hh) ^ x) << 4)); acc[jt] = MFMA32(af, bfr, acc[jt]); }
        }
        float* lo = LST + ((size_t)(c * 4 + h) * 256 + 32 * it + 4 * hh) * 256 + r;
#pragma unroll
        for (int jt = 0; jt < 8; ++jt)
#pragma unroll
            for (int i = 0; i < 16; ++i) lo[(size_t)((i & 3) + 8 * (i >> 2)) * 256 + 32 * jt] = acc[jt][i];
        { float ns = 0.f;
#pragma unroll
            for (int q = 0; q < 8; ++q) { const u32x4v kv = *(const LAS u32x4v*)(lds + 65536 + vrow * 256 + (((8 * hh + q) ^ x) << 4)); const f32x4v w0 = *(const LAS f32x4v*)(wl + 64 * hh + 8 * q), w1 = *(const LAS f32x4v*)(wl + 64 * hh + 8 * q + 4);
                ns += lo_bf(kv[0]) * w0[0] + hi_bf(kv[0]) * w0[1] + lo_bf(kv[1]) * w0[2] + hi_bf(kv[1]) * w0[3] + lo_bf(kv[2]) * w1[0] + hi_bf(kv[2]) * w1[1] + lo_bf(kv[3]) * w1[2] + hi_bf(kv[3]) * w1[3]; }
            ns += __shfl_xor(ns, 32);
            if (hh == 0) NL[(size_t)(c * 4 + h) * 256 + 32 * it + r] = ns; }
    }
    ML_BAR();
}
__device__ __forceinline__ void ml_scan(const float* __restrict__ LST, const float* __restrict__ NL, const float2* __restrict__ BG, bf16* __restrict__ CST, float* __restrict__ NST, float* __restrict__ MST) {
    int tid_ = threadIdx.x; asm volatile("" : "+v"(tid_));
    const int lane = tid_ & 63, wave = __builtin_amdgcn_readfirstlane(tid_ >> 6), gw = blockIdx.x * 8 + wave, nw = gridDim.x * 8;
    for (int u = gw; u < 2048; u += nw) {
        const int h = u >> 9; const size_t e = ((size_t)u * 64 + lane) * 2;
        const size_t eh = e - (size_t)h * 65536;
        float c0 = 0.f, c1 = 0.f, m = 0.f;
        const bool do_n = (u & 511) < 4;  const int nk = (u & 511) * 64 + lane;
        float nv = 0.f;
        for (int cb = 0; cb < ML_NC; cb += 8) {
            float2 lv[8], bg[8]; float nl[8];
#pragma unroll
            for (int j = 0; j < 8; ++j) { lv[j] = *(const float2*)(LST + (size_t)((cb + j) * 4 + h) * 65536 + eh); bg[j] = BG[h * ML_NC + cb + j]; nl[j] = do_n ? NL[(size_t)((cb + j) * 4 + h) * 256 + nk] : 0.f; }
#pragma unroll
            for (int j = 0; j < 8; ++j) { const int c = cb + j;
                *(unsigned*)(CST + (size_t)(c * 4 + h) * 65536 + eh) = pk_bf16(c0, c1);
                if (eh == 0) MST[h * ML_NC + c] = m;
                const float mn = fmaxf(bg[j].x + m, bg[j].y), dec = __expf(bg[j].x + m - mn), inj = __expf(bg[j].y - mn);
                c0 = dec * c0 + inj * lv[j].x; c1 = dec * c1 + inj * lv[j].y;
                if (do_n) { NST[(size_t)(c * 4 + h) * 256 + nk] = nv; nv = dec * nv + inj * nl[j]; }
                m = mn; }
        }
    }
}
__device__ __forceinline__ void ml_out(const bf16* __restrict__ Z, const bf16* __restrict__ ZT, const float* __restrict__ G, const float* __restrict__ b_i, const float* __restrict__ b_f, const bf16* __restrict__ CST, const float* __restrict__ NST, const float* __restrict__ MST, const float* __restrict__ gain, bf16* __restrict__ YA, LAS unsigned char* lds) {
    int tid_ = threadIdx.x; asm volatile("" : "+v"(tid_));
    const int tid = tid_, lane = tid & 63, wave = __builtin_amdgcn_readfirstlane(tid >> 6), r = lane & 31, hh = lane >> 5, qt = wave >> 1, dvh = wave & 1;
    LAS float* al = (LAS float*)(lds + LDS_MISC + 12288);
    LAS float* xch = (LAS float*)(lds + LDS_MISC + 1024);
    LAS float* gl = (LAS float*)(lds + LDS_MISC + 2048); LAS float* nl = (LAS float*)(lds + LDS_MISC + 3072);
    LAS unsigned char* TA = lds; LAS unsigned char* TB = lds + 65536;
    const int x = r & 15, kr = kperm(r), kx = kr & 15;
    for (int u = blockIdx.x; u < ML_NC * 4; u += gridDim.x) { const int c = u >> 2, h = u & 3, tok0 = c * ML_L;
        ML_BAR();
        ml_stage<32>(TA, Z + (size_t)tok0 * NZ + Z_AQ + h * 256, NZ, tid);
        ml_stage<16>(TB, CST + (size_t)(c * 4 + h) * 65536, 256, tid);
        { int t_ = tid; asm volatile("" : "+v"(t_)); if (t_ < 256) gl[t_] = gain[h * 256 + t_]; else nl[t_ - 256] = NST[(size_t)(c * 4 + h) * 256 + t_ - 256]; }
        if (wave == 0) { const ChunkGates cg = chunk_gates(G, b_i[h], b_f[h], tok0, h, lane);
            const float pm1 = fmaxf(cg.a0, cg.a1), inc = wave_incl_max(pm1, lane); float ex = __shfl_up(inc, 1); if (lane == 0) ex = -INFINITY;
            al[2 * lane] = cg.a0; al[2 * lane + 1] = cg.a1; al[128 + 2 * lane] = fmaxf(ex, cg.a0); al[128 + 2 * lane + 1] = inc; al[256 + 2 * lane] = cg.b0; al[256 + 2 * lane + 1] = cg.b1; }
        u32x4v pre[8];
        ml_load<16>(pre, CST + (size_t)(c * 4 + h) * 65536 + 128, 256, tid);
        ML_BAR_L();
        const float mc = MST[h * ML_NC + c];
        const int tq = 32 * qt + r; const size_t tglob = (size_t)tok0 + tq;
        const float Mt = fmaxf(mc, al[128 + tq]), wi = __expf(mc - Mt), emt = __expf(-(al[256 + tq] + Mt));
        f32x16 acc[4];
#pragma unroll
        for (int dt = 0; dt < 4; ++dt)
#pragma unroll
            for (int i = 0; i < 16; ++i) acc[dt][i] = 0.f;
        const LAS float* nrow = nl + 8 * hh;
        float qn = 0.f;
#pragma unroll
        for (int half = 0; half < 2; ++half) {
            if (half == 1) { ML_BAR_L(); ml_store<16>(TB, pre, tid); ml_load<32>(pre, Z + (size_t)tok0 * NZ + Z_AK + h * 256, NZ, tid); ML_BAR_L(); }
#pragma unroll 2
            for (int s8 = 0; s8 < 8; ++s8) { const int s = 8 * half + s8;
                const u32x4v qr = *(const LAS u32x4v*)(TA + tq * 512 + (((2 * s + hh) ^ x) << 4)); const bf16x8 qf = __builtin_bit_cast(bf16x8, qr);
                const f32x4v n0 = *(const LAS f32x4v*)(nrow + 16 * s), n1 = *(const LAS f32x4v*)(nrow + 16 * s + 4);
                qn += lo_bf(qr[0]) * n0[0] + hi_bf(qr[0]) * n0[1] + lo_bf(qr[1]) * n0[2] + hi_bf(qr[1]) * n0[3] + lo_bf(qr[2]) * n1[0] + hi_bf(qr[2]) * n1[1] + lo_bf(qr[3]) * n1[2] + hi_bf(qr[3]) * n1[3];
#pragma unroll
                for (int dt = 0; dt < 4; ++dt) { const bf16x8 cf = *(const LAS bf16x8*)(TB + (128 * dvh + 32 * dt + r) * 256 + (((2 * s8 + hh) ^ x) << 4)); acc[dt] = MFMA32(cf, qf, acc[dt]); }
            }
        }
        qn += __shfl_xor(qn, 32);
#pragma unroll
        for (int dt = 0; dt < 4; ++dt)
#pragma unroll
            for (int i = 0; i < 16; ++i) acc[dt][i] *= wi;
        ML_BAR_L(); ml_store<32>(TB, pre, tid); ml_load<16>(pre, ZT + (size_t)(ZT_AV + h * 256) * T_SEQ + tok0, T_SEQ, tid); ML_BAR_L();
        bf16x8 pf[4][2]; float dsum = 0.f;
#pragma unroll
        for (int kt = 0; kt < 4; ++kt) { if (kt <= qt) {
            f32x16 X;
#pragma unroll
            for (int i = 0; i < 16; ++i) X[i] = 0.f;
#pragma unroll 2
            for (int s = 0; s < 16; ++s) { const bf16x8 kf = *(const LAS bf16x8*)(TB + (32 * kt + kr) * 512 + (((2 * s + hh) ^ kx) << 4)), qf = *(const LAS bf16x8*)(TA + tq * 512 + (((2 * s + hh) ^ x) << 4)); X = MFMA32(kf, qf, X); }
            float P[16];
#pragma unroll
            for (int g8 = 0; g8 < 2; ++g8) { const int s0 = 32 * kt + 16 * g8 + 8 * hh; const f32x4v a0 = *(const LAS f32x4v*)(al + s0), a1 = *(const LAS f32x4v*)(al + s0 + 4);
#pragma unroll
                for (int e = 0; e < 8; ++e) { const float av = (e < 4) ? a0[e & 3] : a1[e & 3]; const float p = (s0 + e <= tq) ? X[8 * g8 + e] * __expf(av - Mt) : 0.f; P[8 * g8 + e] = p; dsum += p; } }
            pf[kt][0] = pack8(P); pf[kt][1] = pack8(P + 8); } }
        dsum += __shfl_xor(dsum, 32);
        ML_BAR_L(); ml_store<16>(TB, pre, tid); ML_BAR_L();
        uint2 ow[16];
#pragma unroll
        for (int j = 0; j < 16; ++j) ow[j] = *(const uint2*)(Z + tglob * NZ + Z_AO + h * 256 + 128 * dvh + 32 * (j >> 2) + 8 * (j & 3) + 4 * hh);
#pragma unroll
        for (int kt = 0; kt < 4; ++kt) { if (kt <= qt) {
#pragma unroll
            for (int s2 = 0; s2 < 2; ++s2)
#pragma unroll
                for (int dt = 0; dt < 4; ++dt) { const bf16x8 vf = *(const LAS bf16x8*)(TB + (128 * dvh + 32 * dt + r) * 256 + (((4 * kt + 2 * s2 + hh) ^ x) << 4)); acc[dt] = MFMA32(vf, pf[kt][s2], acc[dt]); } } }
        const float den = dsum + wi * qn, inv = 1.f / fmaxf(fabsf(den), emt);
        float ss = 0.f;
#pragma unroll
        for (int dt = 0; dt < 4; ++dt)
#pragma unroll
            for (int i = 0; i < 16; ++i) { acc[dt][i] *= inv; ss += acc[dt][i] * acc[dt][i]; }
        ss += __shfl_xor(ss, 32);
        if (hh == 0) xch[wave * 32 + r] = ss;
        ML_BAR();
        const float rs = rsqrtf((ss + xch[(wave ^ 1) * 32 + r]) * (1.f / 256.f) + RMS_EPS);
#pragma unroll
        for (int dt = 0; dt < 4; ++dt)
#pragma unroll
            for (int gq = 0; gq < 4; ++gq) { const int dv0 = 128 * dvh + 32 * dt + 8 * gq + 4 * hh;
                const uint2 o2 = ow[4 * dt + gq]; const f32x4v gg = *(const LAS f32x4v*)(gl + dv0);
                const float y0 = sigmoidf_(lo_bf(o2.x)) * acc[dt][4 * gq] * rs * gg[0], y1 = sigmoidf_(hi_bf(o2.x)) * acc[dt][4 * gq + 1] * rs * gg[1],
                            y2 = sigmoidf_(lo_bf(o2.y)) * acc[dt][4 * gq + 2] * rs * gg[2], y3 = sigmoidf_(hi_bf(o2.y)) * acc[dt][4 * gq + 3] * rs * gg[3];
                *(uint2*)(YA + tglob * 1024 + h * 256 + dv0) = make_uint2(pk_bf16(y0, y1), pk_bf16(y2, y3)); }
    }
    ML_BAR();
}
constexpr float MOBA_SCALE = 0.08838834764831845f;
__device__ __forceinline__ void moba_kmean(const bf16* __restrict__ Z, float* __restrict__ KMP) {
    int tid_ = threadIdx.x; asm volatile("" : "+v"(tid_));
    const int lane = tid_ & 63, wave = __builtin_amdgcn_readfirstlane(tid_ >> 6), gw = blockIdx.x * 8 + wave, nw = gridDim.x * 8;
    for (int u = gw; u < 512; u += nw) { const int h = u >> 6, n = (u >> 1) & 31, half = u & 1; float s[8];
#pragma unroll
        for (int e = 0; e < 8; ++e) s[e] = 0.f;
        const bf16* kp = Z + (size_t)(n * 256 + half * 128 + (lane >> 4)) * NZ + Z_BK + h * 128 + (lane & 15) * 8;
#pragma unroll 8
        for (int j = 0; j < 32; ++j) { const uint4 w = *(const uint4*)(kp + (size_t)(4 * j) * NZ);
            s[0] += lo_bf(w.x); s[1] += hi_bf(w.x); s[2] += lo_bf(w.y); s[3] += hi_bf(w.y); s[4] += lo_bf(w.z); s[5] += hi_bf(w.z); s[6] += lo_bf(w.w); s[7] += hi_bf(w.w); }
#pragma unroll
        for (int e = 0; e < 8; ++e) { s[e] += __shfl_xor(s[e], 16); s[e] += __shfl_xor(s[e], 32); }
        if (lane < 16) { float* o = KMP + (size_t)u * 128 + lane * 8; *(float4*)o = make_float4(s[0], s[1], s[2], s[3]); *(float4*)(o + 4) = make_float4(s[4], s[5], s[6], s[7]); } }
}
__device__ __forceinline__ void top3_insert(float g, int n, float& v1, float& v2, float& v3, int& i1, int& i2, int& i3) {
    const bool b1 = (g > v1) || (g == v1 && n < i1), b2 = (g > v2) || (g == v2 && n < i2), b3 = (g > v3) || (g == v3 && n < i3);
    const float nv3 = b2 ? v2 : (b3 ? g : v3), nv2 = b1 ? v1 : (b2 ? g : v2), nv1 = b1 ? g : v1;
    const int ni3 = b2 ? i2 : (b3 ? n : i3), ni2 = b1 ? i1 : (b2 ? n : i2), ni1 = b1 ? n : i1;
    v1 = nv1; v2 = nv2; v3 = nv3; i1 = ni1; i2 = ni2; i3 = ni3;
}
__device__ __forceinline__ void moba_select(const bf16* __restrict__ Z, const float* __restrict__ KM, unsigned* __restrict__ SEL, float* __restrict__ PLSE, LAS unsigned char* lds) {
    int tid_ = threadIdx.x; asm volatile("" : "+v"(tid_));
    const int lane = tid_ & 63, wave = __builtin_amdgcn_readfirstlane(tid_ >> 6), r = lane & 31, hh = lane >> 5, gw = blockIdx.x * 8 + wave, nw = gridDim.x * 8;
    for (int u = gw; u < 2048; u += nw) { const int h = u & 7, t0 = (u >> 3) * 32, qb = t0 >> 8; const size_t t = (size_t)t0 + r;
        f32x16 X;
#pragma unroll
        for (int i = 0; i < 16; ++i) X[i] = 0.f;
        if (qb > 0) {
            const bf16* qp = Z + t * NZ + Z_BQ + h * 128 + 8 * hh;
            const float* kq = KM + ((size_t)(h * 32 + r) * 2) * 128 + 8 * hh;
#pragma unroll 2
            for (int s = 0; s < 8; ++s) { const bf16x8 qf = *(const bf16x8*)(qp + 16 * s);
                const float4 a0 = *(const float4*)(kq + 16 * s), a1 = *(const float4*)(kq + 16 * s + 4), b0 = *(const float4*)(kq + 128 + 16 * s), b1 = *(const float4*)(kq + 128 + 16 * s + 4);
                float km[8] = {(a0.x + b0.x) * (1.f / 256.f), (a0.y + b0.y) * (1.f / 256.f), (a0.z + b0.z) * (1.f / 256.f), (a0.w + b0.w) * (1.f / 256.f), (a1.x + b1.x) * (1.f / 256.f), (a1.y + b1.y) * (1.f / 256.f), (a1.z + b1.z) * (1.f / 256.f), (a1.w + b1.w) * (1.f / 256.f)};
                float hi[8], lo[8];
#pragma unroll
                for (int e = 0; e < 8; ++e) { hi[e] = __uint_as_float(__float_as_uint(km[e]) & 0xffff0000u); lo[e] = km[e] - hi[e]; }
                X = MFMA32(pack8(hi), qf, X); X = MFMA32(pack8(lo), qf, X); }
        }
        float v1 = -INFINITY, v2 = -INFINITY, v3 = -INFINITY; int i1 = 255, i2 = 255, i3 = 255;
#pragma unroll
        for (int i = 0; i < 16; ++i) { const int n = (i & 3) + 8 * (i >> 2) + 4 * hh; top3_insert((n < qb) ? X[i] : -INFINITY, (n < qb) ? n : 255, v1, v2, v3, i1, i2, i3); }
        const float p1 = __shfl_xor(v1, 32), p2 = __shfl_xor(v2, 32), p3 = __shfl_xor(v3, 32); const int j1 = __shfl_xor(i1, 32), j2 = __shfl_xor(i2, 32), j3 = __shfl_xor(i3, 32);
        top3_insert(p1, j1, v1, v2, v3, i1, i2, i3); top3_insert(p2, j2, v1, v2, v3, i1, i2, i3); top3_insert(p3, j3, v1, v2, v3, i1, i2, i3);
        if (hh == 0) { SEL[(size_t)h * T_SEQ + t] = (unsigned)i1 | ((unsigned)i2 << 8) | ((unsigned)i3 << 16);
            float* pl = PLSE + (t * 8 + h) * 3;
            if (i1 == 255) pl[0] = -INFINITY;
            if (i2 == 255) pl[1] = -INFINITY;
            if (i3 == 255) pl[2] = -INFINITY; }
    }
}
__device__ __forceinline__ void moba_stage(const bf16* __restrict__ Z, const bf16* __restrict__ ZT, int h, int kb, LAS unsigned char* lds, int tid) {
    asm volatile("" : "+v"(tid));
    u32x4v kv[8], vv[8];
#pragma unroll
    for (int i = 0; i < 8; ++i) { const int idx = tid + 512 * i, row = idx >> 4, c = idx & 15; kv[i] = *(const u32x4v*)(Z + (size_t)(kb * 256 + row) * NZ + Z_BK + h * 128 + c * 8); }
#pragma unroll
    for (int i = 0; i < 8; ++i) { const int idx = tid + 512 * i, row = idx >> 5, c = idx & 31; vv[i] = *(const u32x4v*)(ZT + (size_t)(ZT_BV + h * 128 + row) * T_SEQ + kb * 256 + c * 8); }
#pragma unroll
    for (int i = 0; i < 8; ++i) { const int idx = tid + 512 * i, row = idx >> 4, c = idx & 15; *(LAS u32x4v*)(lds + row * 256 + ((c ^ (row & 15)) << 4)) = kv[i]; }
#pragma unroll
    for (int i = 0; i < 8; ++i) { const int idx = tid + 512 * i, row = idx >> 5, c = idx & 31; *(LAS u32x4v*)(lds + 65536 + row * 512 + ((c ^ (row & 15)) << 4)) = vv[i]; }
}
__device__ __forceinline__ void moba_tile(const bf16* __restrict__ Z, LAS unsigned char* lds, int h, int nkt, int diag, size_t tq, int qloc, int r, int hh, f32x16 (&acc)[4], float& m_out, float& l_out) {
    bf16x8 qf[8];
    const bf16* qp = Z + tq * NZ + Z_BQ + h * 128 + 8 * hh;
#pragma unroll
    for (int s = 0; s < 8; ++s) qf[s] = *(const bf16x8*)(qp + 16 * s);
#pragma unroll
    for (int dt = 0; dt < 4; ++dt)
#pragma unroll
        for (int i = 0; i < 16; ++i) acc[dt][i] = 0.f;
    float m = -1e30f, l = 0.f;
    const int kr = kperm(r), kx = kr & 15, vx = r & 15;
    for (int kt = 0; kt < nkt; ++kt) {
        f32x16 X;
#pragma unroll
        for (int i = 0; i < 16; ++i) X[i] = 0.f;
        LAS unsigned char* kb_ = lds + (32 * kt + kr) * 256;
#pragma unroll
        for (int s = 0; s < 8; ++s) { const bf16x8 kf = *(const LAS bf16x8*)(kb_ + (((2 * s + hh) ^ kx) << 4)); X = MFMA32(kf, qf[s], X); }
        float mx = -1e30f;
#pragma unroll
        for (int i = 0; i < 16; ++i) { float x = X[i] * MOBA_SCALE; if (kt == diag && (32 * kt + (i & 7) + 8 * hh + 16 * (i >> 3)) > qloc) x = -1e30f; X[i] = x; mx = fmaxf(mx, x); }
        mx = fmaxf(mx, __shfl_xor(mx, 32));
        const float mn = fmaxf(m, mx), alpha = __expf(m - mn);
        l *= alpha;
#pragma unroll
        for (int dt = 0; dt < 4; ++dt)
#pragma unroll
            for (int i = 0; i < 16; ++i) acc[dt][i] *= alpha;
        float P[16];
#pragma unroll
        for (int i = 0; i < 16; ++i) { const float p = (X[i] > -1e29f) ? __expf(X[i] - mn) : 0.f; P[i] = p; l += p; }
        m = mn;
#pragma unroll
        for (int s2 = 0; s2 < 2; ++s2) { const bf16x8 pf = pack8(P + 8 * s2);
#pragma unroll
            for (int dt = 0; dt < 4; ++dt) { const bf16x8 vf = *(const LAS bf16x8*)(lds + 65536 + (32 * dt + r) * 512 + (((4 * kt + 2 * s2 + hh) ^ vx) << 4)); acc[dt] = MFMA32(vf, pf, acc[dt]); } }
    }
    l += __shfl_xor(l, 32);
    m_out = m; l_out = l;
}
constexpr int MOBA_SEGS = 9, MOBA_ITEMS_PER_HEAD = 98, MOBA_ITEMS = 8 * MOBA_ITEMS_PER_HEAD;
__device__ __forceinline__ void moba_gather(const bf16* __restrict__ Z, const bf16* __restrict__ ZT, const unsigned* __restrict__ SEL, bf16* __restrict__ PO, float* __restrict__ PLSE, unsigned* qctr, LAS unsigned char* lds) {
    int tid_ = threadIdx.x; asm volatile("" : "+v"(tid_));
    const int tid = tid_, lane = tid & 63, wave = __builtin_amdgcn_readfirstlane(tid >> 6), r = lane & 31, hh = lane >> 5;
    LAS unsigned* cntp = (LAS unsigned*)(lds + LDS_MISC + 2048); LAS unsigned* lst = (LAS unsigned*)(lds + LDS_MISC + 4096);
    LAS unsigned* itp = (LAS unsigned*)(lds + LDS_MISC + 2048 + 64);
    for (;;) {
        __syncthreads();
        if (tid == 0) *itp = __hip_atomic_fetch_add(qctr, 1u, __ATOMIC_RELAXED, __HIP_MEMORY_SCOPE_AGENT);
        asm volatile("s_waitcnt vmcnt(0) lgkmcnt(0)" ::: "memory"); __syncthreads();
        const int it = (int)*itp; if (it >= MOBA_ITEMS) break;
        const int h = it & 7; int k = it >> 3, seg = 0, sa = 1, sb = 2;
        if (k < 76) { for (;;) { const int cnt = (sa < sb - 1) ? sa : sb - 1; if (k < cnt) break; k -= cnt; ++seg; sa = sb; sb = (seg < 3) ? sb + 1 : (seg < 5 ? sb + 2 : (seg < 7 ? sb + 4 : sb + 8)); } }
        else { k -= 76; for (;;) { const int cnt = (sb - 1 > sa) ? sb - 1 - sa : 0; if (k < cnt) break; k -= cnt; ++seg; sa = sb; sb = (seg < 3) ? sb + 1 : (seg < 5 ? sb + 2 : (seg < 7 ? sb + 4 : sb + 8)); } k += sa; }
        const int n = k, qa = (sa > n + 1) ? sa : n + 1;
        __syncthreads();
        moba_stage(Z, ZT, h, n, lds, tid);
        for (int base = qa * 256; base < sb * 256; base += 1024) {
            if (tid == 0) *cntp = 0u;
            asm volatile("s_waitcnt lgkmcnt(0)" ::: "memory"); __syncthreads();
#pragma unroll
            for (int sub = 0; sub < 2; ++sub) { const int t = base + sub * 512 + tid; int slot = -1;
                if (t < sb * 256) { const unsigned sel = SEL[(size_t)h * T_SEQ + t]; slot = ((sel & 0xffu) == (unsigned)n) ? 0 : ((((sel >> 8) & 0xffu) == (unsigned)n) ? 1 : ((((sel >> 16) & 0xffu) == (unsigned)n) ? 2 : -1)); }
                const unsigned long long bal = __ballot(slot >= 0); const int nb = __popcll(bal);
                unsigned wbase = 0u; if (lane == 0 && nb) wbase = __hip_atomic_fetch_add(cntp, (unsigned)nb, __ATOMIC_RELAXED, __HIP_MEMORY_SCOPE_WORKGROUP);
                wbase = __builtin_amdgcn_readfirstlane(wbase);
                if (slot >= 0) lst[wbase + __popcll(bal & ((1ull << lane) - 1ull))] = (unsigned)t | ((unsigned)slot << 16); }
            asm volatile("s_waitcnt lgkmcnt(0)" ::: "memory"); __syncthreads();
            const int count = (int)*cntp;
            for (int tb = wave * 32; tb < count; tb += 256) {
                const bool live = (tb + r) < count; const unsigned ent = lst[live ? tb + r : tb];
                const size_t tq = ent & 0xffffu; const int slot = (int)(ent >> 16);
                f32x16 acc[4]; float m, l;
                moba_tile(Z, lds, h, 8, -1, tq, 0, r, hh, acc, m, l);
                const float inv = 1.f / l;
                if (live) { bf16* po = PO + (((size_t)tq * 8 + h) * 3 + slot) * 128;
#pragma unroll
                    for (int dt = 0; dt < 4; ++dt)
#pragma unroll
                        for (int gq = 0; gq < 4; ++gq) *(uint2*)(po + 32 * dt + 8 * gq + 4 * hh) = make_uint2(pk_bf16(acc[dt][4 * gq] * inv, acc[dt][4 * gq + 1] * inv), pk_bf16(acc[dt][4 * gq + 2] * inv, acc[dt][4 * gq + 3] * inv));
                    if (hh == 0) PLSE[((size_t)tq * 8 + h) * 3 + slot] = m + __logf(l); }
            }
            __syncthreads();
        }
    }
    __syncthreads();
}
__device__ __forceinline__ void moba_own(const bf16* __restrict__ Z, const bf16* __restrict__ ZT, const bf16* __restrict__ PO, const float* __restrict__ PLSE, bf16* __restrict__ YB, LAS unsigned char* lds) {
    int tid_ = threadIdx.x; asm volatile("" : "+v"(tid_));
    const int tid = tid_, lane = tid & 63, wave = __builtin_amdgcn_readfirstlane(tid >> 6), r = lane & 31, hh = lane >> 5;
    for (int it = blockIdx.x; it < 256; it += gridDim.x) { const int h = it >> 5, qb = it & 31, kd = wave;
        __syncthreads();
        moba_stage(Z, ZT, h, qb, lds, tid);
        asm volatile("s_waitcnt lgkmcnt(0)" ::: "memory"); __syncthreads();
        const size_t tq = (size_t)qb * 256 + 32 * kd + r; const int qloc = 32 * kd + r;
        f32x16 acc[4]; float m, l;
        moba_tile(Z, lds, h, kd + 1, kd, tq, qloc, r, hh, acc, m, l);
        const float* pl = PLSE + (tq * 8 + h) * 3; const float e0 = pl[0], e1 = pl[1], e2 = pl[2];
        const float M = fmaxf(fmaxf(m, e0), fmaxf(e1, e2));
        const float wo = __expf(m - M), w0 = __expf(e0 - M), w1 = __expf(e1 - M), w2 = __expf(e2 - M), inv = 1.f / (l * wo + w0 + w1 + w2);
        const bf16* po = PO + ((tq * 8 + h) * 3) * 128;
        uint2 pp[3][16];
#pragma unroll
        for (int sl = 0; sl < 3; ++sl)
#pragma unroll
            for (int j = 0; j < 16; ++j) pp[sl][j] = *(const uint2*)(po + 128 * sl + 32 * (j >> 2) + 8 * (j & 3) + 4 * hh);
#pragma unroll
        for (int dt = 0; dt < 4; ++dt)
#pragma unroll
            for (int gq = 0; gq < 4; ++gq) { const int d0 = 32 * dt + 8 * gq + 4 * hh, j = 4 * dt + gq;
                float o0 = acc[dt][4 * gq] * wo, o1 = acc[dt][4 * gq + 1] * wo, o2 = acc[dt][4 * gq + 2] * wo, o3 = acc[dt][4 * gq + 3] * wo;
                { const uint2 p = pp[0][j]; const bool on = w0 > 0.f; o0 += on ? w0 * lo_bf(p.x) : 0.f; o1 += on ? w0 * hi_bf(p.x) : 0.f; o2 += on ? w0 * lo_bf(p.y) : 0.f; o3 += on ? w0 * hi_bf(p.y) : 0.f; }
                { const uint2 p = pp[1][j]; const bool on = w1 > 0.f; o0 += on ? w1 * lo_bf(p.x) : 0.f; o1 += on ? w1 * hi_bf(p.x) : 0.f; o2 += on ? w1 * lo_bf(p.y) : 0.f; o3 += on ? w1 * hi_bf(p.y) : 0.f; }
                { const uint2 p = pp[2][j]; const bool on = w2 > 0.f; o0 += on ? w2 * lo_bf(p.x) : 0.f; o1 += on ? w2 * hi_bf(p.x) : 0.f; o2 += on ? w2 * lo_bf(p.y) : 0.f; o3 += on ? w2 * hi_bf(p.y) : 0.f; }
                *(uint2*)(YB + tq * 1024 + h * 128 + d0) = make_uint2(pk_bf16(o0 * inv, o1 * inv), pk_bf16(o2 * inv, o3 * inv)); }
    }
    __syncthreads();
}

typedef const __attribute__((address_space(4))) MegaArgs* KArgs;
#define KP() ({ KArgs kp_ = kp0; asm volatile("" : "+s"(kp_)); kp_; })
__global__ void __launch_bounds__(512, 2) mega(MegaArgs a) {
    extern __shared__ __attribute__((aligned(16))) unsigned char lds_raw[];
    LAS unsigned char* lds = (LAS unsigned char*)lds_raw;
    volatile LAS unsigned* MISC = (volatile LAS unsigned*)(lds + LDS_MISC);
    for (int u = threadIdx.x; u < (LDS_BYTES - LDS_MISC) / 4; u += 512) ((LAS unsigned*)(lds + LDS_MISC))[u] = 0u;
    __syncthreads();
    const KArgs kp0 = (KArgs)__builtin_amdgcn_kernarg_segment_ptr();
    XcdBarrier bar = xcd_barrier_post((unsigned*)(a.ws + WS_CTL) + CW_BAR + a.li * XCD_BAR_WORDS, MISC + 8);
    const int G_ = (int)gridDim.x, c_ = (int)blockIdx.x;
#define IT(f) (KP()->items[it].f)
#define PH(k) (IT(p_lo) <= (k) && (k) < IT(p_hi))
    if (a.do_pro) { convert_range(kp0, lds, 0, CVT_PRO, c_, G_);
        phase_xinit(a.in[0], (float*)(a.ws + WS_X), (bf16*)(a.ws + WS_HN), (float*)(a.ws + WS_SCR + SC_SSQ)); xcd_barrier(bar); }
    for (int it = 0; it < kp0->n_items; ++it) {
        const int l = IT(l), hf = IT(hf), half = hf & 1;
        if (PH(1)) { KArgs kp = KP(); unsigned char* ws = kp->ws; unsigned char* lw = ws + WS_W + (size_t)l * LW_STRIDE;
            pg8::Gemm g{(const bf16*)(ws + WS_HN), (const bf16*)(lw + (half ? LW_GU2 : LW_GU1)), T_SEQ, NGU, DM}; pg8::StaticOrder S; S.init(T_SEQ, NGU, G_, c_);
            PG8_LAS float* tab = (PG8_LAS float*)(lds + LDS_MISC + 1024); int panel = -1; { pg8::Unit u0; if (S.next(0, u0)) { panel = u0.pm; pg8::rstd_table((const float*)(ws + WS_SCR + SC_SSQ), tab, panel, (int)threadIdx.x); } }
            pg8::EpiSwiGLU E{(bf16*)(ws + WS_HID), (const float*)(ws + WS_SCR + SC_SSQ), tab, DFF, panel}; pg8::gemm_phase<pg8::EpiSwiGLU, pg8::StaticOrder, true, true>(lds, g, S, E);
            { const int rem = ((T_SEQ / 256) * (NGU / 256)) % G_, q = 3 * l + (half ? 2 : 0), hi = cvt_slot_hi(q) < CVT_TOTAL ? cvt_slot_hi(q) : CVT_TOTAL;
              if (!(hf & 2) && rem && c_ >= rem && cvt_slot_lo(q) < hi) { KArgs kq = KP(); convert_range(kq, lds, cvt_slot_lo(q), hi, c_ - rem, G_ - rem); } }
            xcd_barrier(bar); }
        if (PH(2)) { KArgs kp = KP(); unsigned char* ws = kp->ws; unsigned char* lw = ws + WS_W + (size_t)l * LW_STRIDE;
            pg8::Gemm g{(const bf16*)(ws + WS_HID), (const bf16*)(lw + (half ? LW_D2 : LW_D1)), T_SEQ, DM, DFF}; pg8::StaticOrder S; S.init(T_SEQ, DM, G_, c_);
            pg8::EpiResAdd E{(float*)(ws + WS_X), (bf16*)(ws + WS_HN), (float*)(ws + WS_SCR + SC_SSQ), DM, (hf & 2) ? 0.f : 0.5f}; pg8::gemm_phase<pg8::EpiResAdd, pg8::StaticOrder, true, true>(lds, g, S, E); xcd_barrier(bar); }
        if (half == 0) {
            if (PH(4)) { KArgs kp = KP(); unsigned char* ws = kp->ws; unsigned char* lw = ws + WS_W + (size_t)l * LW_STRIDE;
                pg8::Gemm g{(const bf16*)(ws + WS_HN), (const bf16*)(lw + LW_IN), T_SEQ, NZP, DM}; pg8::ZOrder S; S.init(T_SEQ, NZP, G_, c_);
                PG8_LAS float* tab = (PG8_LAS float*)(lds + LDS_MISC + 1024); int panel = -1; { pg8::Unit u0; if (S.next(0, u0)) { panel = (u0.aux == 2) ? u0.pn : u0.pm; pg8::rstd_table((const float*)(ws + WS_SCR + SC_SSQ), tab, panel, (int)threadIdx.x); } }
                pg8::EpiZ E{(bf16*)(ws + WS_Z), (float*)(ws + WS_G), (bf16*)(ws + WS_ZT), (const float*)(ws + WS_SCR + SC_SSQ), tab, NZ, T_SEQ, panel, 0}; pg8::gemm_phase<pg8::EpiZ, pg8::ZOrder, true, true>(lds, g, S, E);
                { const int rem = ((T_SEQ / 256) * (NZP / 256)) % G_, q = 3 * l + 1, hi = cvt_slot_hi(q) < CVT_TOTAL ? cvt_slot_hi(q) : CVT_TOTAL;
                  if (!(hf & 2) && rem && c_ >= rem && cvt_slot_lo(q) < hi) { KArgs kq = KP(); convert_range(kq, lds, cvt_slot_lo(q), hi, c_ - rem, G_ - rem); } }
                xcd_barrier(bar); }
            if (PH(5)) {
#if MIX_MOBA
                { KArgs kp = KP(); unsigned char* ws = kp->ws; moba_kmean((const bf16*)(ws + WS_Z), (float*)(ws + WS_SCR + SC_KM)); }
#endif
#if MIX_ML
                { KArgs kp = KP(); unsigned char* ws = kp->ws; ml_ktrans((const bf16*)(ws + WS_Z), (bf16*)(ws + WS_SCR + SC_AKT), lds); }
#endif
#if MIX_LRU
                { KArgs kp = KP(); unsigned char* ws = kp->ws; unsigned char* lw = ws + WS_W + (size_t)l * LW_STRIDE;
                  lru_pass<1>((const bf16*)(ws + WS_Z), (const bf16*)(lw + LW_LRU), kp->in[10] + (size_t)l * 4096, kp->in[11] + (size_t)l * 1024, kp->in[13] + (size_t)l * 1024, kp->in[15] + (size_t)l * 1024, kp->in[16] + (size_t)l * 1024,
                              (float2*)(ws + WS_SCR + SC_CARRY), (bf16*)(ws + WS_YC), lds); }
#endif
                xcd_barrier(bar); }
            if (PH(6)) {
#if MIX_MOBA
                { KArgs kp = KP(); unsigned char* ws = kp->ws; unsigned char* sc = ws + WS_SCR; moba_select((const bf16*)(ws + WS_Z), (const float*)(sc + SC_KM), (unsigned*)(sc + SC_SEL), (float*)(sc + SC_PLSE), lds); }
#endif
#if MIX_ML
                { KArgs kp = KP(); unsigned char* ws = kp->ws; unsigned char* sc = ws + WS_SCR;
                  ml_local((const bf16*)(ws + WS_ZT), (const bf16*)(sc + SC_AKT), (const float*)(ws + WS_G), kp->in[7] + l * 4, kp->in[8] + l * 4, (float*)(sc + SC_LST), (float*)(sc + SC_NL), (float2*)(sc + SC_BG), lds); }
#endif
#if MIX_LRU
                { KArgs kp = KP(); unsigned char* ws = kp->ws; unsigned char* lw = ws + WS_W + (size_t)l * LW_STRIDE;
                  lru_pass<2>((const bf16*)(ws + WS_Z), (const bf16*)(lw + LW_LRU), kp->in[10] + (size_t)l * 4096, kp->in[11] + (size_t)l * 1024, kp->in[13] + (size_t)l * 1024, kp->in[15] + (size_t)l * 1024, kp->in[16] + (size_t)l * 1024,
                              (float2*)(ws + WS_SCR + SC_CARRY), (bf16*)(ws + WS_YC), lds); }
#endif
                xcd_barrier(bar); }
            if (PH(7)) {
#if MIX_MOBA
                { KArgs kp = KP(); unsigned char* ws = kp->ws; unsigned char* sc = ws + WS_SCR; moba_gather((const bf16*)(ws + WS_Z), (const bf16*)(ws + WS_ZT), (const unsigned*)(sc + SC_SEL), (bf16*)(sc + SC_PO), (float*)(sc + SC_PLSE), (unsigned*)(ws + WS_CTL) + CW_Q + it, lds); }
#endif
#if MIX_ML
                { KArgs kp = KP(); unsigned char* sc = kp->ws + WS_SCR;
                  ml_scan((const float*)(sc + SC_LST), (const float*)(sc + SC_NL), (const float2*)(sc + SC_BG), (bf16*)(sc + SC_CST), (float*)(sc + SC_NST), (float*)(sc + SC_MST)); }
#endif
                xcd_barrier(bar); }
            if (PH(8)) {
#if MIX_MOBA
                { KArgs kp = KP(); unsigned char* ws = kp->ws; unsigned char* sc = ws + WS_SCR; moba_own((const bf16*)(ws + WS_Z), (const bf16*)(ws + WS_ZT), (const bf16*)(sc + SC_PO), (const float*)(sc + SC_PLSE), (bf16*)(ws + WS_YB), lds); }
#endif
#if MIX_ML
                { KArgs kp = KP(); unsigned char* ws = kp->ws; unsigned char* sc = ws + WS_SCR;
                  ml_out((const bf16*)(ws + WS_Z), (const bf16*)(ws + WS_ZT), (const float*)(ws + WS_G), kp->in[7] + l * 4, kp->in[8] + l * 4, (const bf16*)(sc + SC_CST), (const float*)(sc + SC_NST), (const float*)(sc + SC_MST),
                         kp->in[9] + (size_t)l * 1024, (bf16*)(ws + WS_YA), lds); }
#endif
                xcd_barrier(bar); }
            if (PH(9)) { KArgs kp = KP(); unsigned char* ws = kp->ws; unsigned char* lw = ws + WS_W + (size_t)l * LW_STRIDE;
                pg8::Gemm g{(const bf16*)(ws + WS_YA), (const bf16*)(lw + LW_UPA), T_SEQ, DM, 1024}; pg8::MergeOrder S; S.init(T_SEQ, DM, G_, c_); S.astride = SZ_Y / 2; S.bstride = SZ_WUP / 2;
                pg8::EpiMerge E{(bf16*)(ws + WS_MG), (const bf16*)(ws + WS_Z) + Z_GA, DM, NZ, 2048, 0}; pg8::gemm_phase<pg8::EpiMerge, pg8::MergeOrder, true, true>(lds, g, S, E); xcd_barrier(bar); }
            if (PH(10)) { KArgs kp = KP(); unsigned char* ws = kp->ws; unsigned char* lw = ws + WS_W + (size_t)l * LW_STRIDE;
                pg8::Gemm g{(const bf16*)(ws + WS_MG), (const bf16*)(lw + LW_OUT), T_SEQ, DM, DM}; pg8::StaticOrder S; S.init(T_SEQ, DM, G_, c_);
                pg8::EpiResAdd E{(float*)(ws + WS_X), (bf16*)(ws + WS_HN), (float*)(ws + WS_SCR + SC_SSQ), DM, (hf & 2) ? 0.f : 1.0f}; pg8::gemm_phase<pg8::EpiResAdd, pg8::StaticOrder, true, true>(lds, g, S, E); xcd_barrier(bar); }
        }
    }
    if (a.do_fin) phase_final((const bf16*)(a.ws + WS_HN), a.in[25], a.out);
#undef PH
#undef IT
}
extern "C" void kernel_launch(void* const* d_in, const int* in_sizes, int n_in, void* d_out, int out_size, void* d_ws, size_t ws_size, hipStream_t stream) {
    if (n_in != 26 || out_size != T_SEQ * DM || ws_size < WS_END) { fprintf(stderr, "kernel_launch: unexpected problem (n_in %d out %d ws %zu need %zu)\n", n_in, out_size, ws_size, (size_t)WS_END); return; }
    static int grid = 0;
    if (!grid) { int dev = 0, cus = 0, per_cu = 0; (void)hipGetDevice(&dev); (void)hipDeviceGetAttribute(&cus, hipDeviceAttributeMultiprocessorCount, dev);
        (void)hipFuncSetAttribute((const void*)mega, hipFuncAttributeMaxDynamicSharedMemorySize, LDS_BYTES);
        if (hipOccupancyMaxActiveBlocksPerMultiprocessor(&per_cu, (const void*)mega, 512, LDS_BYTES) != hipSuccess || per_cu < 1) fprintf(stderr, "kernel_launch: occupancy query reports %d blocks per CU\n", per_cu);
        (void)hipGetLastError();
        grid = 256; if (cus != 256) fprintf(stderr, "kernel_launch: built for 256 CUs (one workgroup per CU), device reports %d\n", cus); }
    unsigned char* ws = (unsigned char*)d_ws;
    (void)hipMemsetAsync(ws + WS_CTL, 0, CTL_BYTES, stream);
    MegaArgs a; memset(&a, 0, sizeof a); for (int i = 0; i < 26; ++i) a.in[i] = (const float*)d_in[i]; a.out = (float*)d_out; a.ws = ws;
    a.do_pro = 1; a.do_fin = 1; a.li = 0; int n = 0;
    for (int l = 0; l < NLAYER; ++l) {
        a.items[n++] = PItem{l, 0, 0, 11};
#ifdef DUP_LO
        a.items[n++] = PItem{l, 2 | DUP_HF, DUP_LO, DUP_HI};
#endif
        a.items[n++] = PItem{l, 1, 0, 11}; }
    a.n_items = n;
    hipLaunchKernelGGL(mega, dim3(grid), dim3(512), LDS_BYTES, stream, a);
}
```

Measured before the change: 7.941 ms.

## Keep merge accumulators across branches, split LRU work, specialise MoBA tiles

```diff
diff --git a/kernel.hip b/kernel.hip
--- a/kernel.hip
+++ b/kernel.hip
@@ -14,7 +14,7 @@
 constexpr float RMS_EPS = 1e-6f;
 __device__ __forceinline__ float bf2f(unsigned short b) { return __uint_as_float(((unsigned)b) << 16); }
 __device__ __forceinline__ unsigned short f2bf(float f) { unsigned u = __float_as_uint(f); return (unsigned short)((u + 0x7fffu + ((u >> 16) & 1u)) >> 16); }
-__device__ __forceinline__ float sigmoidf_(float x) { return 1.f / (1.f + __expf(-x)); }
+__device__ __forceinline__ float sigmoidf_(float x) { return __builtin_amdgcn_rcpf(1.f + __expf(-x)); }
 __device__ __forceinline__ float lo_bf(unsigned w) { return __uint_as_float(w << 16); }
 __device__ __forceinline__ float hi_bf(unsigned w) { return __uint_as_float(w & 0xffff0000u); }
 __device__ __forceinline__ int win_src_col(int n) {
@@ -78,7 +78,7 @@
     asm volatile("s_waitcnt lgkmcnt(0)" ::: "memory"); __builtin_amdgcn_s_barrier(); asm volatile("" ::: "memory");
 }
 struct EpiSwiGLU {
-    static constexpr bool PERM = true, AFTER_DRAIN = false;
+    static constexpr bool PERM = true, AFTER_DRAIN = false, KEEP_ACC = false;
     bf16_t* O; const float* SSQ; const PG8_LAS float* tab; int ldc; int panel;
     __device__ __forceinline__ void operator()(const f32x4 (&acc)[2][2][4][2], const Unit& u, int wr, int wc, int fr, int fq) const {
         const int row0 = u.pm * BM + wr * 64 + fr, col0 = u.pn * HALF + wc * 32 + 8 * fq;
@@ -99,7 +99,7 @@
     }
 };
 struct EpiResAdd {
-    static constexpr bool PERM = false, AFTER_DRAIN = false;
+    static constexpr bool PERM = false, AFTER_DRAIN = false, KEEP_ACC = false;
     float* X; bf16_t* XB; float* SSQ; int ldc; float alpha;
     __device__ __forceinline__ void operator()(const f32x4 (&acc)[2][2][4][2], const Unit& u, int wr, int wc, int fr, int fq) const {
         const int row0 = u.pm * BM + wr * 64 + fr, col0 = u.pn * BM + wc * 32 + 4 * fq;
@@ -125,7 +125,7 @@
     }
 };
 struct EpiZ {
-    static constexpr bool PERM = true, AFTER_DRAIN = false;
+    static constexpr bool PERM = true, AFTER_DRAIN = false, KEEP_ACC = false;
     bf16_t* Z; float* G; bf16_t* ZT; const float* SSQ; const PG8_LAS float* tab; int ldz; int ldt; int panel; int pad;
     __device__ __forceinline__ void operator()(const f32x4 (&acc)[2][2][4][2], const Unit& u, int wr, int wc, int fr, int fq) const {
         const int row0 = u.pm * BM + wr * 64 + fr;
@@ -178,32 +178,40 @@
     }
 };
 struct EpiMerge {
-    static constexpr bool PERM = true, AFTER_DRAIN = false;
-    bf16_t* MG; const bf16_t* Zg; int ldm; int ldz; int gstride; int pad;
-    __device__ __forceinline__ void operator()(const f32x4 (&acc)[2][2][4][2], const Unit& u, int wr, int wc, int fr, int fq) const {
-        const int row0 = u.pm * BM + wr * 64 + fr, col0 = u.pn * BM + wc * 32 + 8 * fq; const bool first = (u.aux == 0); const bf16_t* zg = Zg + (size_t)u.aux * gstride;
-        u32x4 gzb[3], odb[3];
-#define MG_LOAD(st, b) do { const size_t r_ = (size_t)(row0 + ((st) >> 3) * HALF + (((st) >> 1) & 3) * 16); const int c_ = col0 + ((st) & 1) * HALF; \
-            gzb[b] = *(const u32x4*)(zg + r_ * ldz + c_); odb[b] = (u32x4){0u, 0u, 0u, 0u}; if (!first) odb[b] = *(const u32x4*)(MG + r_ * ldm + c_); } while (0)
-        MG_LOAD(0, 0); MG_LOAD(1, 1);
-#pragma unroll
-        for (int st = 0; st < 16; ++st) { const int ai = st >> 3, m = (st >> 1) & 3, bj = st & 1;
-            if (st + 2 < 16) MG_LOAD(st + 2, (st + 2) % 3);
-            const size_t r = (size_t)(row0 + ai * HALF + m * 16); const int c = col0 + bj * HALF;
-            const u32x4 gz = gzb[st % 3], old = odb[st % 3];
-            float o[8];
-#pragma unroll
-            for (int j = 0; j < 4; ++j) { const unsigned gw = gz[j], ow = old[j];
-                const float g0 = __uint_as_float(gw << 16), g1 = __uint_as_float(gw & 0xffff0000u), o0 = __uint_as_float(ow << 16), o1 = __uint_as_float(ow & 0xffff0000u);
-                const float a0 = acc[ai][bj][m][j >> 1][(j & 1) * 2], a1 = acc[ai][bj][m][j >> 1][(j & 1) * 2 + 1];
-                o[2 * j] = o0 + fast_sigmoid(g0) * a0; o[2 * j + 1] = o1 + fast_sigmoid(g1) * a1; }
-            u32x4 w; w.x = cvt_pk_bf16(o[0], o[1]); w.y = cvt_pk_bf16(o[2], o[3]); w.z = cvt_pk_bf16(o[4], o[5]); w.w = cvt_pk_bf16(o[6], o[7]);
-            *(u32x4*)(MG + r * ldm + c) = w; }
-#undef MG_LOAD
+    static constexpr bool PERM = true, AFTER_DRAIN = false, KEEP_ACC = true;
+    bf16_t* MG; const bf16_t* Zg; static constexpr int ldm = 2048, ldz = 13312, gstride = 2048;
+    __device__ __forceinline__ void operator()(f32x4 (&acc)[2][2][4][2], const Unit& u, int wr, int wc, int fr, int fq) const {
+        const int row0 = u.pm * BM + wr * 64 + fr, col0 = u.pn * BM + wc * 32 + 8 * fq; const bf16_t* za = Zg + (size_t)u.aux * gstride; const bf16_t* zb = za + gstride;
+        if (u.aux < 2) {
+#pragma unroll
+            for (int st = 0; st < 16; ++st) { const int ai = st >> 3, m = (st >> 1) & 3, bj = st & 1;
+                const size_t r = (size_t)(row0 + ai * HALF + m * 16); const int c = col0 + bj * HALF;
+                const u32x4 ga = *(const u32x4*)(za + r * ldz + c), gb = *(const u32x4*)(zb + r * ldz + c);
+#pragma unroll
+                for (int j = 0; j < 4; ++j) { const unsigned wa = ga[j], wb = gb[j];
+                    const float a0 = fminf(fmaxf(__uint_as_float(wa << 16), -30.f), 30.f), a1 = fminf(fmaxf(__uint_as_float(wa & 0xffff0000u), -30.f), 30.f);
+                    const float b0 = fminf(fmaxf(__uint_as_float(wb << 16), -30.f), 30.f), b1 = fminf(fmaxf(__uint_as_float(wb & 0xffff0000u), -30.f), 30.f);
+                    const float r0 = (1.f + __expf(-b0)) * __builtin_amdgcn_rcpf(1.f + __expf(-a0)), r1 = (1.f + __expf(-b1)) * __builtin_amdgcn_rcpf(1.f + __expf(-a1));
+                    acc[ai][bj][m][j >> 1][(j & 1) * 2] *= r0; acc[ai][bj][m][j >> 1][(j & 1) * 2 + 1] *= r1; }
+                if ((st & 3) == 3) asm volatile("" ::: "memory"); }
+        } else {
+#pragma unroll
+            for (int st = 0; st < 16; ++st) { const int ai = st >> 3, m = (st >> 1) & 3, bj = st & 1;
+                const size_t r = (size_t)(row0 + ai * HALF + m * 16); const int c = col0 + bj * HALF;
+                const u32x4 ga = *(const u32x4*)(za + r * ldz + c);
+                float o[8];
+#pragma unroll
+                for (int j = 0; j < 4; ++j) { const unsigned wa = ga[j];
+                    const float a0 = fminf(fmaxf(__uint_as_float(wa << 16), -30.f), 30.f), a1 = fminf(fmaxf(__uint_as_float(wa & 0xffff0000u), -30.f), 30.f);
+                    o[2 * j] = acc[ai][bj][m][j >> 1][(j & 1) * 2] * fast_sigmoid(a0); o[2 * j + 1] = acc[ai][bj][m][j >> 1][(j & 1) * 2 + 1] * fast_sigmoid(a1); }
+                u32x4 w; w.x = cvt_pk_bf16(o[0], o[1]); w.y = cvt_pk_bf16(o[2], o[3]); w.z = cvt_pk_bf16(o[4], o[5]); w.w = cvt_pk_bf16(o[6], o[7]);
+                *(u32x4*)(MG + r * ldm + c) = w;
+                if ((st & 3) == 3) asm volatile("" ::: "memory"); }
+        }
     }
 };
 struct MergeOrder : StaticOrder {
-    size_t astride, bstride;
+    static constexpr size_t astride = (size_t)8192 * 1024, bstride = (size_t)2048 * 1024;
     __device__ __forceinline__ bool next(int i, Unit& u) const { if (!StaticOrder::next(i / 3, u)) return false; u.aux = i % 3; return true; }
     __device__ __forceinline__ void bases(const Gemm& g, const Unit& u, size_t tstep, const char*& a, const char*& b) const {
         a = (const char*)(g.A + (size_t)u.aux * astride) + (size_t)u.pm * tstep; b = (const char*)(g.Bt + (size_t)u.aux * bstride) + (size_t)u.pn * tstep; }
@@ -301,6 +309,8 @@
         if constexpr (ALIGN_EPI) { if (wr == 0) PG8_BAR; }
         if constexpr (!Epi::AFTER_DRAIN) { E(acc, cur, wr, wc, fr, fq); S.done(cur); }
         if (!has_next) break;
+        bool zero_acc = true; if constexpr (Epi::KEEP_ACC) zero_acc = (cur.aux == 2);
+        if (zero_acc) {
 #pragma unroll
         for (int a = 0; a < 2; ++a)
 #pragma unroll
@@ -309,6 +319,7 @@
                 for (int m = 0; m < 4; ++m)
 #pragma unroll
                     for (int n = 0; n < 2; ++n) acc[a][b][m][n] = (f32x4){0.f, 0.f, 0.f, 0.f};
+        }
         cur = nxt; cA = nA; cB = nB; ++ui;
         if constexpr (ALIGN_EPI) { if (wr == 1) PG8_BAR; }
     }
@@ -490,6 +501,7 @@
 __host__ __device__ constexpr int cvt_need_before(int q) {
     return (q / 3) * CT_LAYER + (q % 3 == 0 ? CT_GU + CT_D + CT_IN : (q % 3 == 1 ? CT_GU + CT_D + CT_IN + CT_LRU + 3 * CT_UP + CT_OUT + CT_GU : CT_LAYER + ((q / 3) + 1 < NLAYER ? CT_GU : 0))); }
 __host__ __device__ constexpr bool cvt_schedule_ok() { if (CVT_PRO < CT_GU) return false; for (int q = 0; q < 3 * NLAYER; ++q) { const int hi = cvt_slot_hi(q) < CVT_TOTAL ? cvt_slot_hi(q) : CVT_TOTAL; if (hi < cvt_need_before(q)) return false; } return cvt_slot_hi(3 * NLAYER - 1) >= CVT_TOTAL; }
+static_assert(T_SEQ % (2 * 256 * 8) == 0, "phase_final: two rows per wave");
 static_assert(cvt_schedule_ok(), "conversion schedule: a weight matrix would be read before it is converted");
 __device__ __forceinline__ void phase_xinit(const float* x, float* X, bf16* XB, float* SSQ) {
     int tid_ = threadIdx.x; asm volatile("" : "+v"(tid_));
@@ -509,19 +521,22 @@
 __device__ __forceinline__ void phase_final(const bf16* XB, const float* g, float* out) {
     int tid_ = threadIdx.x; asm volatile("" : "+v"(tid_));
     const int lane = tid_ & 63, gw = blockIdx.x * 8 + (tid_ >> 6), nw = gridDim.x * 8;
-    for (int row = gw; row < T_SEQ; row += nw) {
-        const uint4* xr = (const uint4*)(XB + (size_t)row * DM) + lane;
-        uint4 w[4]; float ss = 0.f;
-#pragma unroll
-        for (int j = 0; j < 4; ++j) w[j] = xr[64 * j];
-#pragma unroll
-        for (int j = 0; j < 4; ++j) { const float a0 = lo_bf(w[j].x), a1 = hi_bf(w[j].x), a2 = lo_bf(w[j].y), a3 = hi_bf(w[j].y), a4 = lo_bf(w[j].z), a5 = hi_bf(w[j].z), a6 = lo_bf(w[j].w), a7 = hi_bf(w[j].w);
-            ss += (a0 * a0 + a1 * a1) + (a2 * a2 + a3 * a3) + (a4 * a4 + a5 * a5) + (a6 * a6 + a7 * a7); }
-        const float rstd = rsqrtf(wave_sum(ss) * (1.f / DM) + RMS_EPS);
-#pragma unroll
-        for (int j = 0; j < 4; ++j) { const float4 g0 = *(const float4*)(g + 512 * j + 8 * lane), g1 = *(const float4*)(g + 512 * j + 8 * lane + 4); float* o = out + (size_t)row * DM + 512 * j + 8 * lane;
-            *(float4*)o = make_float4(lo_bf(w[j].x) * rstd * g0.x, hi_bf(w[j].x) * rstd * g0.y, lo_bf(w[j].y) * rstd * g0.z, hi_bf(w[j].y) * rstd * g0.w);
-            *(float4*)(o + 4) = make_float4(lo_bf(w[j].z) * rstd * g1.x, hi_bf(w[j].z) * rstd * g1.y, lo_bf(w[j].w) * rstd * g1.z, hi_bf(w[j].w) * rstd * g1.w); }
+    for (int row0 = gw; row0 < T_SEQ; row0 += 2 * nw) {
+        uint4 w[2][4];
+#pragma unroll
+        for (int q = 0; q < 2; ++q) { const uint4* xr = (const uint4*)(XB + (size_t)(row0 + q * nw) * DM) + lane;
+#pragma unroll
+            for (int j = 0; j < 4; ++j) w[q][j] = xr[64 * j]; }
+#pragma unroll
+        for (int q = 0; q < 2; ++q) { const int row = row0 + q * nw; float ss = 0.f;
+#pragma unroll
+            for (int j = 0; j < 4; ++j) { const float a0 = lo_bf(w[q][j].x), a1 = hi_bf(w[q][j].x), a2 = lo_bf(w[q][j].y), a3 = hi_bf(w[q][j].y), a4 = lo_bf(w[q][j].z), a5 = hi_bf(w[q][j].z), a6 = lo_bf(w[q][j].w), a7 = hi_bf(w[q][j].w);
+                ss += (a0 * a0 + a1 * a1) + (a2 * a2 + a3 * a3) + (a4 * a4 + a5 * a5) + (a6 * a6 + a7 * a7); }
+            const float rstd = rsqrtf(wave_sum(ss) * (1.f / DM) + RMS_EPS);
+#pragma unroll
+            for (int j = 0; j < 4; ++j) { const float4 g0 = *(const float4*)(g + 512 * j + 8 * lane), g1 = *(const float4*)(g + 512 * j + 8 * lane + 4); float* o = out + (size_t)row * DM + 512 * j + 8 * lane;
+                *(float4*)o = make_float4(lo_bf(w[q][j].x) * rstd * g0.x, hi_bf(w[q][j].x) * rstd * g0.y, lo_bf(w[q][j].y) * rstd * g0.z, hi_bf(w[q][j].y) * rstd * g0.w);
+                *(float4*)(o + 4) = make_float4(lo_bf(w[q][j].z) * rstd * g1.x, hi_bf(w[q][j].z) * rstd * g1.y, lo_bf(w[q][j].w) * rstd * g1.z, hi_bf(w[q][j].w) * rstd * g1.w); } }
     }
 }
 __device__ __forceinline__ void phase_norm(const float* src, const float* g, bf16* obf, float* of32, float* xcopy) {
@@ -550,7 +565,7 @@
 typedef unsigned u32x4v __attribute__((ext_vector_type(4)));
 #define MFMA32(a, b, c) __builtin_amdgcn_mfma_f32_32x32x16_bf16((a), (b), (c), 0, 0, 0)
 __device__ __forceinline__ bf16x8 pack8(const float* v) { typedef unsigned u32x4_ __attribute__((ext_vector_type(4))); u32x4_ w; w.x = pk_bf16(v[0], v[1]); w.y = pk_bf16(v[2], v[3]); w.z = pk_bf16(v[4], v[5]); w.w = pk_bf16(v[6], v[7]); return __builtin_bit_cast(bf16x8, w); }
-__device__ __forceinline__ float gelu_tanh_f(float x) { const float u = 0.7978845608028654f * (x + 0.044715f * x * x * x); const float th = 1.f - 2.f / (1.f + __expf(2.f * u)); return 0.5f * x * (1.f + th); }
+__device__ __forceinline__ float gelu_tanh_f(float x) { const float u = 0.7978845608028654f * (x + 0.044715f * x * x * x); const float th = 1.f - 2.f * __builtin_amdgcn_rcpf(1.f + __expf(2.f * u)); return 0.5f * x * (1.f + th); }
 __device__ __forceinline__ int kperm(int r) { return (r & 0x13) | ((r & 4) << 1) | ((r & 8) >> 1); }
 __device__ __forceinline__ float neg_expm1_small(float x, float a_half) {
     const float p = -x * (1.f + x * (0.5f + x * (0.16666667f + x * (0.041666668f + x * (0.0083333338f + x * 0.0013888889f)))));
@@ -558,67 +573,174 @@
 }
 #define LRU_BAR() do { asm volatile("s_waitcnt vmcnt(0) lgkmcnt(0)" ::: "memory"); __builtin_amdgcn_s_barrier(); asm volatile("" ::: "memory"); } while (0)
 template <int PASS> __device__ __forceinline__ void lru_pass(const bf16* __restrict__ Z, const bf16* __restrict__ LW, const float* __restrict__ cw_g, const float* __restrict__ cb_g, const float* __restrict__ b_a, const float* __restrict__ b_x, const float* __restrict__ lam,
-                                                              float2* __restrict__ CARRY, bf16* __restrict__ YC, LAS unsigned char* lds) {
+                                                              float2* __restrict__ CARRY, bf16* __restrict__ YC, float* __restrict__ LA, float* __restrict__ LU, LAS unsigned char* lds, const int u_lo, const int u_hi) {
     int tid_ = threadIdx.x; asm volatile("" : "+v"(tid_));
     const int tid = tid_, lane = tid & 63, wave = __builtin_amdgcn_readfirstlane(tid >> 6), r = lane & 31, hh = lane >> 5, jt = wave & 3, th = wave >> 2;
     LAS unsigned short* RAW = (LAS unsigned short*)lds; LAS unsigned char* XC = lds + 36864; LAS unsigned short* GT = (LAS unsigned short*)(lds + 69632);
     LAS float* xcomp = (LAS float*)(lds + LDS_MISC + 1024);
-    for (int u = blockIdx.x; u < 512; u += gridDim.x) {
+    for (int u = u_lo + blockIdx.x; u < u_hi; u += gridDim.x) {
         const int R = u >> 3, blk = u & 7, tok0 = R * 128, dd = 32 * jt + r, d = blk * 128 + dd;
         LRU_BAR();
-        { int t_ = tid; asm volatile("" : "+v"(t_));
-#pragma unroll
-          for (int i = 0; i < 5; ++i) { const int idx = t_ + 512 * i; if (idx < 131 * 16) { const int row = idx >> 4, c = idx & 15, t = tok0 - 3 + row; u32x4v v = (u32x4v){0u, 0u, 0u, 0u};
-              if (t >= 0) v = *(const u32x4v*)(Z + (size_t)t * NZ + Z_CX + blk * 128 + c * 8); *(LAS u32x4v*)(RAW + row * 128 + c * 8) = v; } }
-          if (PASS == 2) {
-#pragma unroll
-              for (int i = 0; i < 4; ++i) { const int idx = t_ + 512 * i, row = idx >> 4, c = idx & 15; *(LAS u32x4v*)(GT + row * 128 + c * 8) = *(const u32x4v*)(Z + (size_t)(tok0 + row) * NZ + Z_CG + blk * 128 + c * 8); } } }
-        const bf16* wt = LW + (size_t)blk * 256 * 128;
-        bf16x8 ba[8], bx[8];
-#pragma unroll
-        for (int s = 0; s < 8; ++s) { ba[s] = *(const bf16x8*)(wt + (size_t)dd * 128 + 16 * s + 8 * hh); bx[s] = *(const bf16x8*)(wt + (size_t)(128 + dd) * 128 + 16 * s + 8 * hh); }
-        const float bav = b_a[d], bxv = b_x[d], sp8 = 8.f * log1pf(expf(-lam[d]));
-        const float w0 = cw_g[d], w1 = cw_g[1024 + d], w2 = cw_g[2048 + d], w3 = cw_g[3072 + d], wb = cb_g[d];
+        float av[2][16], uv[2][16]; float hc = 0.f;
+        if constexpr (PASS == 1) {
+            { int t_ = tid; asm volatile("" : "+v"(t_));
+#pragma unroll
+              for (int i = 0; i < 5; ++i) { const int idx = t_ + 512 * i; if (idx < 131 * 16) { const int row = idx >> 4, c = idx & 15, t = tok0 - 3 + row; u32x4v v = (u32x4v){0u, 0u, 0u, 0u};
+                  if (t >= 0) v = *(const u32x4v*)(Z + (size_t)t * NZ + Z_CX + blk * 128 + c * 8); *(LAS u32x4v*)(RAW + row * 128 + c * 8) = v; } } }
+            const bf16* wt = LW + (size_t)blk * 256 * 128;
+            bf16x8 ba[8], bx[8];
+#pragma unroll
+            for (int s = 0; s < 8; ++s) { ba[s] = *(const bf16x8*)(wt + (size_t)dd * 128 + 16 * s + 8 * hh); bx[s] = *(const bf16x8*)(wt + (size_t)(128 + dd) * 128 + 16 * s + 8 * hh); }
+            const float bav = b_a[d], bxv = b_x[d], sp8 = 8.f * log1pf(expf(-lam[d]));
+            const float w0 = cw_g[d], w1 = cw_g[1024 + d], w2 = cw_g[2048 + d], w3 = cw_g[3072 + d], wb = cb_g[d];
+            LRU_BAR();
+            { const int c8 = tid & 15; const float* cwp = cw_g + blk * 128 + c8 * 8; float cw[4][8], cbv[8];
+#pragma unroll
+              for (int jj = 0; jj < 4; ++jj) { const float4 q0 = *(const float4*)(cwp + jj * 1024), q1 = *(const float4*)(cwp + jj * 1024 + 4); cw[jj][0] = q0.x; cw[jj][1] = q0.y; cw[jj][2] = q0.z; cw[jj][3] = q0.w; cw[jj][4] = q1.x; cw[jj][5] = q1.y; cw[jj][6] = q1.z; cw[jj][7] = q1.w; }
+              { const float4 q0 = *(const float4*)(cb_g + blk * 128 + c8 * 8), q1 = *(const float4*)(cb_g + blk * 128 + c8 * 8 + 4); cbv[0] = q0.x; cbv[1] = q0.y; cbv[2] = q0.z; cbv[3] = q0.w; cbv[4] = q1.x; cbv[5] = q1.y; cbv[6] = q1.z; cbv[7] = q1.w; }
+#pragma unroll
+              for (int i = 0; i < 4; ++i) { const int t = (tid >> 4) + 32 * i; float xv[8];
+#pragma unroll
+                  for (int e = 0; e < 8; ++e) xv[e] = cbv[e];
+#pragma unroll
+                  for (int jj = 0; jj < 4; ++jj) { const u32x4v raw = *(const LAS u32x4v*)(RAW + (t + jj) * 128 + c8 * 8);
+                      xv[0] += cw[jj][0] * lo_bf(raw[0]); xv[1] += cw[jj][1] * hi_bf(raw[0]); xv[2] += cw[jj][2] * lo_bf(raw[1]); xv[3] += cw[jj][3] * hi_bf(raw[1]);
+                      xv[4] += cw[jj][4] * lo_bf(raw[2]); xv[5] += cw[jj][5] * hi_bf(raw[2]); xv[6] += cw[jj][6] * lo_bf(raw[3]); xv[7] += cw[jj][7] * hi_bf(raw[3]); }
+                  *(LAS bf16x8*)(XC + t * 256 + ((c8 ^ (t & 15)) << 4)) = pack8(xv); } }
+            LRU_BAR();
+            float* pa = LA + (size_t)(tok0 + 64 * th + 4 * hh) * 1024 + d; float* pu = LU + (size_t)(tok0 + 64 * th + 4 * hh) * 1024 + d;
+#pragma unroll
+            for (int tt = 0; tt < 2; ++tt) {
+                const int tl0 = 64 * th + 32 * tt;
+                f32x16 accA, accX;
+#pragma unroll
+                for (int i = 0; i < 16; ++i) { accA[i] = 0.f; accX[i] = 0.f; }
+#pragma unroll
+                for (int s = 0; s < 8; ++s) { const bf16x8 af = *(const LAS bf16x8*)(XC + (tl0 + r) * 256 + (((2 * s + hh) ^ (r & 15)) << 4)); accA = MFMA32(af, ba[s], accA); accX = MFMA32(af, bx[s], accX); }
+#pragma unroll
+                for (int gq = 0; gq < 4; ++gq) { const int t0 = tl0 + 8 * gq + 4 * hh; float cxr[7];
+#pragma unroll
+                    for (int q = 0; q < 7; ++q) cxr[q] = bf2f(RAW[(t0 + q) * 128 + dd]);
+#pragma unroll
+                    for (int e = 0; e < 4; ++e) { const int i = 4 * gq + e;
+                        const float xc = wb + w0 * cxr[e] + w1 * cxr[e + 1] + w2 * cxr[e + 2] + w3 * cxr[e + 3];
+                        const float rr = __builtin_amdgcn_rcpf(1.f + __expf(-(accA[i] + bav))), ig = __builtin_amdgcn_rcpf(1.f + __expf(-(accX[i] + bxv)));
+                        const float la = -sp8 * rr, a_ = __expf(la); av[tt][i] = a_; uv[tt][i] = __builtin_amdgcn_sqrtf(neg_expm1_small(2.f * la, a_)) * (ig * xc);
+                        pa[(32 * tt + 8 * gq + e) * 1024] = av[tt][i]; pu[(32 * tt + 8 * gq + e) * 1024] = uv[tt][i]; } }
+            }
+        } else {
+            { int t_ = tid; asm volatile("" : "+v"(t_));
+#pragma unroll
+              for (int i = 0; i < 4; ++i) { const int idx = t_ + 512 * i, row = idx >> 4, c = idx & 15; *(LAS u32x4v*)(GT + row * 128 + c * 8) = *(const u32x4v*)(Z + (size_t)(tok0 + row) * NZ + Z_CG + blk * 128 + c * 8); } }
+            const float* pa = LA + (size_t)(tok0 + 64 * th + 4 * hh) * 1024 + d; const float* pu = LU + (size_t)(tok0 + 64 * th + 4 * hh) * 1024 + d;
+#pragma unroll
+            for (int tt = 0; tt < 2; ++tt)
+#pragma unroll
+                for (int i = 0; i < 16; ++i) { av[tt][i] = pa[(32 * tt + 8 * (i >> 2) + (i & 3)) * 1024]; uv[tt][i] = pu[(32 * tt + 8 * (i >> 2) + (i & 3)) * 1024]; }
+            for (int q0 = 0; q0 < R; q0 += 8) { float2 cc[8];
+#pragma unroll
+                for (int j = 0; j < 8; ++j) cc[j] = (q0 + j < R) ? CARRY[(size_t)(q0 + j) * 1024 + d] : make_float2(1.f, 0.f);
+#pragma unroll
+                for (int j = 0; j < 8; ++j) hc = hc * cc[j].x + cc[j].y; }
+        }
+        float Aw = 1.f, Hw = 0.f; float Ag[2][4], Hg[2][4], Ap[2][4], Hp[2][4];
+#pragma unroll
+        for (int tt = 0; tt < 2; ++tt) {
+#pragma unroll
+            for (int gq = 0; gq < 4; ++gq) { float A = av[tt][4 * gq], H = uv[tt][4 * gq];
+#pragma unroll
+                for (int e = 1; e < 4; ++e) { H = H * av[tt][4 * gq + e] + uv[tt][4 * gq + e]; A *= av[tt][4 * gq + e]; }
+                Ag[tt][gq] = A; Hg[tt][gq] = H; Ap[tt][gq] = __shfl_xor(A, 32); Hp[tt][gq] = __shfl_xor(H, 32); }
+#pragma unroll
+            for (int p = 0; p < 8; ++p) { const bool own = ((p & 1) == hh); const float A = own ? Ag[tt][p >> 1] : Ap[tt][p >> 1], H = own ? Hg[tt][p >> 1] : Hp[tt][p >> 1]; Hw = Hw * A + H; Aw *= A; }
+        }
+        if (hh == 0) { xcomp[(wave * 32 + r) * 2] = Aw; xcomp[(wave * 32 + r) * 2 + 1] = Hw; }
+        LRU_BAR();
+        if (PASS == 1) {
+            if (th == 0 && hh == 0) { const float A1 = xcomp[((wave + 4) * 32 + r) * 2], H1 = xcomp[((wave + 4) * 32 + r) * 2 + 1]; CARRY[(size_t)R * 1024 + d] = make_float2(Aw * A1, Hw * A1 + H1); }
+        } else {
+            if (th == 1) { const float A0 = xcomp[((wave - 4) * 32 + r) * 2], H0 = xcomp[((wave - 4) * 32 + r) * 2 + 1]; hc = hc * A0 + H0; }
+#pragma unroll
+            for (int tt = 0; tt < 2; ++tt) { const int tl0 = 64 * th + 32 * tt; float hin[4];
+#pragma unroll
+                for (int p = 0; p < 8; ++p) { const bool own = ((p & 1) == hh); if (own) hin[p >> 1] = hc; const float A = own ? Ag[tt][p >> 1] : Ap[tt][p >> 1], H = own ? Hg[tt][p >> 1] : Hp[tt][p >> 1]; hc = hc * A + H; }
+#pragma unroll
+                for (int gq = 0; gq < 4; ++gq) { float h = hin[gq]; const int t0 = tl0 + 8 * gq + 4 * hh;
+#pragma unroll
+                    for (int e = 0; e < 4; ++e) { h = h * av[tt][4 * gq + e] + uv[tt][4 * gq + e];
+                        YC[(size_t)(tok0 + t0 + e) * 1024 + d] = f2bf(h * gelu_tanh_f(bf2f(GT[(t0 + e) * 128 + dd]))); } } }
+        }
+    }
+    LRU_BAR();
+}
+template <int PASS> __device__ __forceinline__ void lru_unit(const int u, const bf16* __restrict__ Z, const bf16* __restrict__ LW, const float* __restrict__ cw_g, const float* __restrict__ cb_g, const float* __restrict__ b_a, const float* __restrict__ b_x, const float* __restrict__ lam,
+                                                              float2* __restrict__ CARRY, bf16* __restrict__ YC, float (&av)[2][16], float (&uv)[2][16], LAS unsigned char* lds) {
+    int tid_ = threadIdx.x; asm volatile("" : "+v"(tid_));
+    const int tid = tid_, lane = tid & 63, wave = __builtin_amdgcn_readfirstlane(tid >> 6), r = lane & 31, hh = lane >> 5, jt = wave & 3, th = wave >> 2;
+    LAS unsigned short* RAW = (LAS unsigned short*)lds; LAS unsigned char* XC = lds + 36864; LAS unsigned short* GT = (LAS unsigned short*)(lds + 69632);
+    LAS float* xcomp = (LAS float*)(lds + LDS_MISC + 1024);
+    {
+        const int R = u >> 3, blk = u & 7, tok0 = R * 128, dd = 32 * jt + r, d = blk * 128 + dd;
+        LRU_BAR();
         float hc = 0.f;
-        if (PASS == 2) { for (int q0 = 0; q0 < R; q0 += 8) { float2 cc[8];
+        if constexpr (PASS == 1) {
+            { int t_ = tid; asm volatile("" : "+v"(t_));
+#pragma unroll
+              for (int i = 0; i < 5; ++i) { const int idx = t_ + 512 * i; if (idx < 131 * 16) { const int row = idx >> 4, c = idx & 15, t = tok0 - 3 + row; u32x4v v = (u32x4v){0u, 0u, 0u, 0u};
+                  if (t >= 0) v = *(const u32x4v*)(Z + (size_t)t * NZ + Z_CX + blk * 128 + c * 8); *(LAS u32x4v*)(RAW + row * 128 + c * 8) = v; } } }
+            const bf16* wt = LW + (size_t)blk * 256 * 128;
+            bf16x8 ba[8], bx[8];
+#pragma unroll
+            for (int s = 0; s < 8; ++s) { ba[s] = *(const bf16x8*)(wt + (size_t)dd * 128 + 16 * s + 8 * hh); bx[s] = *(const bf16x8*)(wt + (size_t)(128 + dd) * 128 + 16 * s + 8 * hh); }
+            const float bav = b_a[d], bxv = b_x[d], sp8 = 8.f * log1pf(expf(-lam[d]));
+            const float w0 = cw_g[d], w1 = cw_g[1024 + d], w2 = cw_g[2048 + d], w3 = cw_g[3072 + d], wb = cb_g[d];
+            LRU_BAR();
+            { const int c8 = tid & 15; const float* cwp = cw_g + blk * 128 + c8 * 8; float cw[4][8], cbv[8];
+#pragma unroll
+              for (int jj = 0; jj < 4; ++jj) { const float4 q0 = *(const float4*)(cwp + jj * 1024), q1 = *(const float4*)(cwp + jj * 1024 + 4); cw[jj][0] = q0.x; cw[jj][1] = q0.y; cw[jj][2] = q0.z; cw[jj][3] = q0.w; cw[jj][4] = q1.x; cw[jj][5] = q1.y; cw[jj][6] = q1.z; cw[jj][7] = q1.w; }
+              { const float4 q0 = *(const float4*)(cb_g + blk * 128 + c8 * 8), q1 = *(const float4*)(cb_g + blk * 128 + c8 * 8 + 4); cbv[0] = q0.x; cbv[1] = q0.y; cbv[2] = q0.z; cbv[3] = q0.w; cbv[4] = q1.x; cbv[5] = q1.y; cbv[6] = q1.z; cbv[7] = q1.w; }
+#pragma unroll
+              for (int i = 0; i < 4; ++i) { const int t = (tid >> 4) + 32 * i; float xv[8];
+#pragma unroll
+                  for (int e = 0; e < 8; ++e) xv[e] = cbv[e];
+#pragma unroll
+                  for (int jj = 0; jj < 4; ++jj) { const u32x4v raw = *(const LAS u32x4v*)(RAW + (t + jj) * 128 + c8 * 8);
+                      xv[0] += cw[jj][0] * lo_bf(raw[0]); xv[1] += cw[jj][1] * hi_bf(raw[0]); xv[2] += cw[jj][2] * lo_bf(raw[1]); xv[3] += cw[jj][3] * hi_bf(raw[1]);
+                      xv[4] += cw[jj][4] * lo_bf(raw[2]); xv[5] += cw[jj][5] * hi_bf(raw[2]); xv[6] += cw[jj][6] * lo_bf(raw[3]); xv[7] += cw[jj][7] * hi_bf(raw[3]); }
+                  *(LAS bf16x8*)(XC + t * 256 + ((c8 ^ (t & 15)) << 4)) = pack8(xv); } }
+            LRU_BAR();
+#pragma unroll
+            for (int tt = 0; tt < 2; ++tt) {
+                const int tl0 = 64 * th + 32 * tt;
+                f32x16 accA, accX;
+#pragma unroll
+                for (int i = 0; i < 16; ++i) { accA[i] = 0.f; accX[i] = 0.f; }
+#pragma unroll
+                for (int s = 0; s < 8; ++s) { const bf16x8 af = *(const LAS bf16x8*)(XC + (tl0 + r) * 256 + (((2 * s + hh) ^ (r & 15)) << 4)); accA = MFMA32(af, ba[s], accA); accX = MFMA32(af, bx[s], accX); }
+#pragma unroll
+                for (int gq = 0; gq < 4; ++gq) { const int t0 = tl0 + 8 * gq + 4 * hh; float cxr[7];
+#pragma unroll
+                    for (int q = 0; q < 7; ++q) cxr[q] = bf2f(RAW[(t0 + q) * 128 + dd]);
+#pragma unroll
+                    for (int e = 0; e < 4; ++e) { const int i = 4 * gq + e;
+                        const float xc = wb + w0 * cxr[e] + w1 * cxr[e + 1] + w2 * cxr[e + 2] + w3 * cxr[e + 3];
+                        const float rr = __builtin_amdgcn_rcpf(1.f + __expf(-(accA[i] + bav))), ig = __builtin_amdgcn_rcpf(1.f + __expf(-(accX[i] + bxv)));
+                        const float la = -sp8 * rr, a_ = __expf(la); av[tt][i] = a_; uv[tt][i] = __builtin_amdgcn_sqrtf(neg_expm1_small(2.f * la, a_)) * (ig * xc);
+                    } }
+            }
+        } else {
+            { int t_ = tid; asm volatile("" : "+v"(t_));
+#pragma unroll
+              for (int i = 0; i < 4; ++i) { const int idx = t_ + 512 * i, row = idx >> 4, c = idx & 15; *(LAS u32x4v*)(GT + row * 128 + c * 8) = *(const u32x4v*)(Z + (size_t)(tok0 + row) * NZ + Z_CG + blk * 128 + c * 8); } }
+            for (int q0 = 0; q0 < R; q0 += 8) { float2 cc[8];
 #pragma unroll
                 for (int j = 0; j < 8; ++j) cc[j] = (q0 + j < R) ? CARRY[(size_t)(q0 + j) * 1024 + d] : make_float2(1.f, 0.f);
 #pragma unroll
-                for (int j = 0; j < 8; ++j) hc = hc * cc[j].x + cc[j].y; } }
-        LRU_BAR();
-        { const int c8 = tid & 15; const float* cwp = cw_g + blk * 128 + c8 * 8; float cw[4][8], cbv[8];
-#pragma unroll
-          for (int jj = 0; jj < 4; ++jj) { const float4 q0 = *(const float4*)(cwp + jj * 1024), q1 = *(const float4*)(cwp + jj * 1024 + 4); cw[jj][0] = q0.x; cw[jj][1] = q0.y; cw[jj][2] = q0.z; cw[jj][3] = q0.w; cw[jj][4] = q1.x; cw[jj][5] = q1.y; cw[jj][6] = q1.z; cw[jj][7] = q1.w; }
-          { const float4 q0 = *(const float4*)(cb_g + blk * 128 + c8 * 8), q1 = *(const float4*)(cb_g + blk * 128 + c8 * 8 + 4); cbv[0] = q0.x; cbv[1] = q0.y; cbv[2] = q0.z; cbv[3] = q0.w; cbv[4] = q1.x; cbv[5] = q1.y; cbv[6] = q1.z; cbv[7] = q1.w; }
-#pragma unroll
-          for (int i = 0; i < 4; ++i) { const int t = (tid >> 4) + 32 * i; float xv[8];
-#pragma unroll
-              for (int e = 0; e < 8; ++e) xv[e] = cbv[e];
-#pragma unroll
-              for (int jj = 0; jj < 4; ++jj) { const u32x4v raw = *(const LAS u32x4v*)(RAW + (t + jj) * 128 + c8 * 8);
-                  xv[0] += cw[jj][0] * lo_bf(raw[0]); xv[1] += cw[jj][1] * hi_bf(raw[0]); xv[2] += cw[jj][2] * lo_bf(raw[1]); xv[3] += cw[jj][3] * hi_bf(raw[1]);
-                  xv[4] += cw[jj][4] * lo_bf(raw[2]); xv[5] += cw[jj][5] * hi_bf(raw[2]); xv[6] += cw[jj][6] * lo_bf(raw[3]); xv[7] += cw[jj][7] * hi_bf(raw[3]); }
-              *(LAS bf16x8*)(XC + t * 256 + ((c8 ^ (t & 15)) << 4)) = pack8(xv); } }
-        LRU_BAR();
-        float av[2][16], uv[2][16]; float Aw = 1.f, Hw = 0.f;
-        float Ag[2][4], Hg[2][4], Ap[2][4], Hp[2][4];
+                for (int j = 0; j < 8; ++j) hc = hc * cc[j].x + cc[j].y; }
+        }
+        float Aw = 1.f, Hw = 0.f; float Ag[2][4], Hg[2][4], Ap[2][4], Hp[2][4];
 #pragma unroll
         for (int tt = 0; tt < 2; ++tt) {
-            const int tl0 = 64 * th + 32 * tt;
-            f32x16 accA, accX;
-#pragma unroll
-            for (int i = 0; i < 16; ++i) { accA[i] = 0.f; accX[i] = 0.f; }
-#pragma unroll
-            for (int s = 0; s < 8; ++s) { const bf16x8 af = *(const LAS bf16x8*)(XC + (tl0 + r) * 256 + (((2 * s + hh) ^ (r & 15)) << 4)); accA = MFMA32(af, ba[s], accA); accX = MFMA32(af, bx[s], accX); }
-#pragma unroll
-            for (int gq = 0; gq < 4; ++gq) { const int t0 = tl0 + 8 * gq + 4 * hh; float cxr[7];
-#pragma unroll
-                for (int q = 0; q < 7; ++q) cxr[q] = bf2f(RAW[(t0 + q) * 128 + dd]);
-#pragma unroll
-                for (int e = 0; e < 4; ++e) { const int i = 4 * gq + e;
-                    const float xc = wb + w0 * cxr[e] + w1 * cxr[e + 1] + w2 * cxr[e + 2] + w3 * cxr[e + 3];
-                    const float rr = __builtin_amdgcn_rcpf(1.f + __expf(-(accA[i] + bav))), ig = __builtin_amdgcn_rcpf(1.f + __expf(-(accX[i] + bxv)));
-                    const float la = -sp8 * rr, a_ = __expf(la); av[tt][i] = a_; uv[tt][i] = __builtin_amdgcn_sqrtf(neg_expm1_small(2.f * la, a_)) * (ig * xc); } }
 #pragma unroll
             for (int gq = 0; gq < 4; ++gq) { float A = av[tt][4 * gq], H = uv[tt][4 * gq];
 #pragma unroll
@@ -713,12 +835,14 @@
     LAS float* wl = (LAS float*)(lds + LDS_MISC + 12288);
     for (int u = blockIdx.x; u < ML_NC * 4; u += gridDim.x) { const int c = u >> 2, h = u & 3, tok0 = c * ML_L;
         ML_BAR();
-        ml_stage<16>(lds, ZT + (size_t)(ZT_AV + h * 256) * T_SEQ + tok0, T_SEQ, tid);
-        ml_stage<16>(lds + 65536, AKT + (size_t)(h * 256) * T_SEQ + tok0, T_SEQ, tid);
+        u32x4v sva[8], svb[8];
+        ml_load<16>(sva, ZT + (size_t)(ZT_AV + h * 256) * T_SEQ + tok0, T_SEQ, tid);
+        ml_load<16>(svb, AKT + (size_t)(h * 256) * T_SEQ + tok0, T_SEQ, tid);
         if (wave == 0) { const ChunkGates cg = chunk_gates(G, b_i[h], b_f[h], tok0, h, lane);
             const float g0 = cg.Bc + cg.a0, g1 = cg.Bc + cg.a1, Gc = wave_max(fmaxf(g0, g1));
             wl[2 * lane] = __expf(g0 - Gc); wl[2 * lane + 1] = __expf(g1 - Gc);
             if (lane == 0) BG[h * ML_NC + c] = make_float2(cg.Bc, Gc); }
+        ml_store<16>(lds, sva, tid); ml_store<16>(lds + 65536, svb, tid);
         ML_BAR();
         f32x16 acc[8];
 #pragma unroll
@@ -735,11 +859,14 @@
 #pragma unroll
             for (int jt = 0; jt < 8; ++jt) { const bf16x8 bfr = *(const LAS bf16x8*)(lds + 65536 + (32 * jt + r) * 256 + (((2 * s + hh) ^ x) << 4)); acc[jt] = MFMA32(af, bfr, acc[jt]); }
         }
-        float* lo = LST + ((size_t)(c * 4 + h) * 256 + 32 * it + 4 * hh) * 256 + r;
+        unsigned short* lo16 = (unsigned short*)LST + ((size_t)(c * 4 + h) * 256 + 32 * it + 4 * hh) * 256; const bool odd = (r & 1) != 0;
 #pragma unroll
         for (int jt = 0; jt < 8; ++jt)
 #pragma unroll
-            for (int i = 0; i < 16; ++i) lo[(size_t)((i & 3) + 8 * (i >> 2)) * 256 + 32 * jt] = acc[jt][i];
+            for (int ip = 0; ip < 8; ++ip) { const int i0 = 2 * ip, i1 = i0 + 1, rr0 = (i0 & 3) + 8 * (i0 >> 2);
+                const float recv = __shfl_xor(odd ? acc[jt][i0] : acc[jt][i1], 1);
+                const unsigned w = odd ? pk_bf16(recv, acc[jt][i1]) : pk_bf16(acc[jt][i0], recv);
+                *(unsigned*)(lo16 + (size_t)(odd ? rr0 + 1 : rr0) * 256 + 32 * jt + (r & ~1)) = w; }
         { float ns = 0.f;
 #pragma unroll
             for (int q = 0; q < 8; ++q) { const u32x4v kv = *(const LAS u32x4v*)(lds + 65536 + vrow * 256 + (((8 * hh + q) ^ x) << 4)); const f32x4v w0 = *(const LAS f32x4v*)(wl + 64 * hh + 8 * q), w1 = *(const LAS f32x4v*)(wl + 64 * hh + 8 * q + 4);
@@ -758,19 +885,23 @@
         float c0 = 0.f, c1 = 0.f, m = 0.f;
         const bool do_n = (u & 511) < 4;  const int nk = (u & 511) * 64 + lane;
         float nv = 0.f;
-        for (int cb = 0; cb < ML_NC; cb += 8) {
-            float2 lv[8], bg[8]; float nl[8];
-#pragma unroll
-            for (int j = 0; j < 8; ++j) { lv[j] = *(const float2*)(LST + (size_t)((cb + j) * 4 + h) * 65536 + eh); bg[j] = BG[h * ML_NC + cb + j]; nl[j] = do_n ? NL[(size_t)((cb + j) * 4 + h) * 256 + nk] : 0.f; }
-#pragma unroll
-            for (int j = 0; j < 8; ++j) { const int c = cb + j;
-                *(unsigned*)(CST + (size_t)(c * 4 + h) * 65536 + eh) = pk_bf16(c0, c1);
-                if (eh == 0) MST[h * ML_NC + c] = m;
-                const float mn = fmaxf(bg[j].x + m, bg[j].y), dec = __expf(bg[j].x + m - mn), inj = __expf(bg[j].y - mn);
-                c0 = dec * c0 + inj * lv[j].x; c1 = dec * c1 + inj * lv[j].y;
-                if (do_n) { NST[(size_t)(c * 4 + h) * 256 + nk] = nv; nv = dec * nv + inj * nl[j]; }
-                m = mn; }
-        }
+        unsigned lv[2][8]; float2 bg[2][8]; float nl[2][8];
+#define SC_LOAD(B, cb_) do { _Pragma("unroll") for (int j = 0; j < 8; ++j) { lv[B][j] = *(const unsigned*)((const unsigned short*)LST + (size_t)(((cb_) + j) * 4 + h) * 65536 + eh); bg[B][j] = BG[h * ML_NC + (cb_) + j]; \
+            nl[B][j] = do_n ? NL[(size_t)(((cb_) + j) * 4 + h) * 256 + nk] : 0.f; } } while (0)
+#define SC_PROC(B, cb_) do { _Pragma("unroll") for (int j = 0; j < 8; ++j) { const int c = (cb_) + j; \
+            *(unsigned*)(CST + (size_t)(c * 4 + h) * 65536 + eh) = pk_bf16(c0, c1); \
+            if (eh == 0) MST[h * ML_NC + c] = m; \
+            const float mn = fmaxf(bg[B][j].x + m, bg[B][j].y), dec = __expf(bg[B][j].x + m - mn), inj = __expf(bg[B][j].y - mn); \
+            c0 = dec * c0 + inj * lo_bf(lv[B][j]); c1 = dec * c1 + inj * hi_bf(lv[B][j]); \
+            if (do_n) { NST[(size_t)(c * 4 + h) * 256 + nk] = nv; nv = dec * nv + inj * nl[B][j]; } \
+            m = mn; } } while (0)
+        SC_LOAD(0, 0);
+        for (int cb = 0; cb < ML_NC; cb += 16) {
+            SC_LOAD(1, cb + 8); SC_PROC(0, cb);
+            { const int nx = (cb + 16 < ML_NC) ? cb + 16 : ML_NC - 8; SC_LOAD(0, nx); }
+            SC_PROC(1, cb + 8); }
+#undef SC_LOAD
+#undef SC_PROC
     }
 }
 __device__ __forceinline__ void ml_out(const bf16* __restrict__ Z, const bf16* __restrict__ ZT, const float* __restrict__ G, const float* __restrict__ b_i, const float* __restrict__ b_f, const bf16* __restrict__ CST, const float* __restrict__ NST, const float* __restrict__ MST, const float* __restrict__ gain, bf16* __restrict__ YA, LAS unsigned char* lds) {
@@ -874,8 +1005,11 @@
 #pragma unroll
         for (int e = 0; e < 8; ++e) s[e] = 0.f;
         const bf16* kp = Z + (size_t)(n * 256 + half * 128 + (lane >> 4)) * NZ + Z_BK + h * 128 + (lane & 15) * 8;
-#pragma unroll 8
-        for (int j = 0; j < 32; ++j) { const uint4 w = *(const uint4*)(kp + (size_t)(4 * j) * NZ);
+        uint4 kw[32];
+#pragma unroll
+        for (int j = 0; j < 32; ++j) kw[j] = *(const uint4*)(kp + (size_t)(4 * j) * NZ);
+#pragma unroll
+        for (int j = 0; j < 32; ++j) { const uint4 w = kw[j];
             s[0] += lo_bf(w.x); s[1] += hi_bf(w.x); s[2] += lo_bf(w.y); s[3] += hi_bf(w.y); s[4] += lo_bf(w.z); s[5] += hi_bf(w.z); s[6] += lo_bf(w.w); s[7] += hi_bf(w.w); }
 #pragma unroll
         for (int e = 0; e < 8; ++e) { s[e] += __shfl_xor(s[e], 16); s[e] += __shfl_xor(s[e], 32); }
@@ -889,22 +1023,29 @@
 }
 __device__ __forceinline__ void moba_select(const bf16* __restrict__ Z, const float* __restrict__ KM, unsigned* __restrict__ SEL, float* __restrict__ PLSE, LAS unsigned char* lds) {
     int tid_ = threadIdx.x; asm volatile("" : "+v"(tid_));
-    const int lane = tid_ & 63, wave = __builtin_amdgcn_readfirstlane(tid_ >> 6), r = lane & 31, hh = lane >> 5, gw = blockIdx.x * 8 + wave, nw = gridDim.x * 8;
-    for (int u = gw; u < 2048; u += nw) { const int h = u & 7, t0 = (u >> 3) * 32, qb = t0 >> 8; const size_t t = (size_t)t0 + r;
+    const int tid = tid_, lane = tid & 63, wave = __builtin_amdgcn_readfirstlane(tid >> 6), r = lane & 31, hh = lane >> 5;
+    for (int U = blockIdx.x; U < 256; U += gridDim.x) { const int h = U & 7, qb = U >> 3; const size_t t = (size_t)qb * 256 + 32 * wave + r;
+        asm volatile("s_waitcnt lgkmcnt(0)" ::: "memory"); __builtin_amdgcn_s_barrier();
         f32x16 X;
 #pragma unroll
         for (int i = 0; i < 16; ++i) X[i] = 0.f;
         if (qb > 0) {
+            bf16x8 qf[8];
             const bf16* qp = Z + t * NZ + Z_BQ + h * 128 + 8 * hh;
-            const float* kq = KM + ((size_t)(h * 32 + r) * 2) * 128 + 8 * hh;
-#pragma unroll 2
-            for (int s = 0; s < 8; ++s) { const bf16x8 qf = *(const bf16x8*)(qp + 16 * s);
-                const float4 a0 = *(const float4*)(kq + 16 * s), a1 = *(const float4*)(kq + 16 * s + 4), b0 = *(const float4*)(kq + 128 + 16 * s), b1 = *(const float4*)(kq + 128 + 16 * s + 4);
-                float km[8] = {(a0.x + b0.x) * (1.f / 256.f), (a0.y + b0.y) * (1.f / 256.f), (a0.z + b0.z) * (1.f / 256.f), (a0.w + b0.w) * (1.f / 256.f), (a1.x + b1.x) * (1.f / 256.f), (a1.y + b1.y) * (1.f / 256.f), (a1.z + b1.z) * (1.f / 256.f), (a1.w + b1.w) * (1.f / 256.f)};
-                float hi[8], lo[8];
-#pragma unroll
-                for (int e = 0; e < 8; ++e) { hi[e] = __uint_as_float(__float_as_uint(km[e]) & 0xffff0000u); lo[e] = km[e] - hi[e]; }
-                X = MFMA32(pack8(hi), qf, X); X = MFMA32(pack8(lo), qf, X); }
+#pragma unroll
+            for (int s = 0; s < 8; ++s) qf[s] = *(const bf16x8*)(qp + 16 * s);
+            { int t_ = tid; asm volatile("" : "+v"(t_)); const int es = t_ >> 6, eh = (t_ >> 5) & 1, en = t_ & 31;
+              const float* kq = KM + ((size_t)(h * 32 + en) * 2) * 128 + 16 * es + 8 * eh;
+              const float4 a0 = *(const float4*)(kq), a1 = *(const float4*)(kq + 4), b0 = *(const float4*)(kq + 128), b1 = *(const float4*)(kq + 132);
+              float km[8] = {(a0.x + b0.x) * (1.f / 256.f), (a0.y + b0.y) * (1.f / 256.f), (a0.z + b0.z) * (1.f / 256.f), (a0.w + b0.w) * (1.f / 256.f), (a1.x + b1.x) * (1.f / 256.f), (a1.y + b1.y) * (1.f / 256.f), (a1.z + b1.z) * (1.f / 256.f), (a1.w + b1.w) * (1.f / 256.f)};
+              float hi[8], lo[8];
+#pragma unroll
+              for (int e = 0; e < 8; ++e) { hi[e] = __uint_as_float(__float_as_uint(km[e]) & 0xffff0000u); lo[e] = km[e] - hi[e]; }
+              *(LAS bf16x8*)(lds + t_ * 16) = pack8(hi); *(LAS bf16x8*)(lds + 8192 + t_ * 16) = pack8(lo); }
+            asm volatile("s_waitcnt lgkmcnt(0)" ::: "memory"); __builtin_amdgcn_s_barrier(); asm volatile("" ::: "memory");
+#pragma unroll
+            for (int s = 0; s < 8; ++s) { const bf16x8 ah = *(const LAS bf16x8*)(lds + ((s * 2 + hh) * 32 + r) * 16), al = *(const LAS bf16x8*)(lds + 8192 + ((s * 2 + hh) * 32 + r) * 16);
+                X = MFMA32(ah, qf[s], X); X = MFMA32(al, qf[s], X); }
         }
         float v1 = -INFINITY, v2 = -INFINITY, v3 = -INFINITY; int i1 = 255, i2 = 255, i3 = 255;
 #pragma unroll
@@ -917,6 +1058,7 @@
             if (i2 == 255) pl[1] = -INFINITY;
             if (i3 == 255) pl[2] = -INFINITY; }
     }
+    asm volatile("s_waitcnt lgkmcnt(0)" ::: "memory"); __builtin_amdgcn_s_barrier();
 }
 __device__ __forceinline__ void moba_stage(const bf16* __restrict__ Z, const bf16* __restrict__ ZT, int h, int kb, LAS unsigned char* lds, int tid) {
     asm volatile("" : "+v"(tid));
@@ -969,6 +1111,82 @@
     }
     l += __shfl_xor(l, 32);
     m_out = m; l_out = l;
+}
+__device__ __forceinline__ void moba_tile_full(const bf16* __restrict__ Z, LAS unsigned char* lds, int h, size_t tq, int r, int hh, f32x16 (&acc)[4], float& m_out, float& l_out) {
+    const int kr = kperm(r), kx = kr & 15, vx = r & 15;
+    f32x16 X[8];
+    { bf16x8 qf[8];
+      const bf16* qp = Z + tq * NZ + Z_BQ + h * 128 + 8 * hh;
+#pragma unroll
+      for (int s = 0; s < 8; ++s) qf[s] = *(const bf16x8*)(qp + 16 * s);
+#pragma unroll
+      for (int kt = 0; kt < 8; ++kt) {
+#pragma unroll
+          for (int i = 0; i < 16; ++i) X[kt][i] = 0.f;
+          LAS unsigned char* kb_ = lds + (32 * kt + kr) * 256;
+#pragma unroll
+          for (int s = 0; s < 8; ++s) { const bf16x8 kf = *(const LAS bf16x8*)(kb_ + (((2 * s + hh) ^ kx) << 4)); X[kt] = MFMA32(kf, qf[s], X[kt]); } } }
+    float mx = -1e30f;
+#pragma unroll
+    for (int kt = 0; kt < 8; ++kt)
+#pragma unroll
+        for (int i = 0; i < 16; ++i) mx = fmaxf(mx, X[kt][i]);
+    mx = fmaxf(mx, __shfl_xor(mx, 32));
+    constexpr float C2 = MOBA_SCALE * 1.4426950408889634f; const float m2 = mx * C2; float l = 0.f;
+    bf16x8 pf[8][2];
+#pragma unroll
+    for (int kt = 0; kt < 8; ++kt) { float P[16];
+#pragma unroll
+        for (int i = 0; i < 16; ++i) { const float p = __builtin_amdgcn_exp2f(X[kt][i] * C2 - m2); P[i] = p; l += p; }
+        pf[kt][0] = pack8(P); pf[kt][1] = pack8(P + 8); }
+#pragma unroll
+    for (int dt = 0; dt < 4; ++dt)
+#pragma unroll
+        for (int i = 0; i < 16; ++i) acc[dt][i] = 0.f;
+#pragma unroll
+    for (int kt = 0; kt < 8; ++kt)
+#pragma unroll
+        for (int s2 = 0; s2 < 2; ++s2)
+#pragma unroll
+            for (int dt = 0; dt < 4; ++dt) { const bf16x8 vf = *(const LAS bf16x8*)(lds + 65536 + (32 * dt + r) * 512 + (((4 * kt + 2 * s2 + hh) ^ vx) << 4)); acc[dt] = MFMA32(vf, pf[kt][s2], acc[dt]); }
+    l += __shfl_xor(l, 32);
+    m_out = mx * MOBA_SCALE; l_out = l;
+}
+__device__ __forceinline__ void moba_tile_causal(const bf16x8 (&qf)[8], LAS unsigned char* lds, int r, int hh, int kd, f32x16 (&acc)[4], float& m_out, float& l_out) {
+    const int kr = kperm(r), kx = kr & 15, vx = r & 15;
+    f32x16 X[8];
+#pragma unroll
+    for (int kt = 0; kt < 8; ++kt) { if (kt <= kd) {
+#pragma unroll
+        for (int i = 0; i < 16; ++i) X[kt][i] = 0.f;
+        LAS unsigned char* kb_ = lds + (32 * kt + kr) * 256;
+#pragma unroll
+        for (int s = 0; s < 8; ++s) { const bf16x8 kf = *(const LAS bf16x8*)(kb_ + (((2 * s + hh) ^ kx) << 4)); X[kt] = MFMA32(kf, qf[s], X[kt]); } } }
+    float mx = -1e30f;
+#pragma unroll
+    for (int kt = 0; kt < 8; ++kt) { if (kt <= kd) {
+#pragma unroll
+        for (int i = 0; i < 16; ++i) { float x = X[kt][i]; if (kt == kd && ((i & 7) + 8 * hh + 16 * (i >> 3)) > r) x = -1e30f; X[kt][i] = x; mx = fmaxf(mx, x); } } }
+    mx = fmaxf(mx, __shfl_xor(mx, 32));
+    constexpr float C2 = MOBA_SCALE * 1.4426950408889634f; const float m2 = mx * C2; float l = 0.f;
+    bf16x8 pf[8][2];
+#pragma unroll
+    for (int kt = 0; kt < 8; ++kt) { if (kt <= kd) { float P[16];
+#pragma unroll
+        for (int i = 0; i < 16; ++i) { const float p = (X[kt][i] > -1e29f) ? __builtin_amdgcn_exp2f(X[kt][i] * C2 - m2) : 0.f; P[i] = p; l += p; }
+        pf[kt][0] = pack8(P); pf[kt][1] = pack8(P + 8); } }
+#pragma unroll
+    for (int dt = 0; dt < 4; ++dt)
+#pragma unroll
+        for (int i = 0; i < 16; ++i) acc[dt][i] = 0.f;
+#pragma unroll
+    for (int kt = 0; kt < 8; ++kt) { if (kt <= kd) {
+#pragma unroll
+        for (int s2 = 0; s2 < 2; ++s2)
+#pragma unroll
+            for (int dt = 0; dt < 4; ++dt) { const bf16x8 vf = *(const LAS bf16x8*)(lds + 65536 + (32 * dt + r) * 512 + (((4 * kt + 2 * s2 + hh) ^ vx) << 4)); acc[dt] = MFMA32(vf, pf[kt][s2], acc[dt]); } } }
+    l += __shfl_xor(l, 32);
+    m_out = mx * MOBA_SCALE; l_out = l;
 }
 constexpr int MOBA_SEGS = 9, MOBA_ITEMS_PER_HEAD = 98, MOBA_ITEMS = 8 * MOBA_ITEMS_PER_HEAD;
 __device__ __forceinline__ void moba_gather(const bf16* __restrict__ Z, const bf16* __restrict__ ZT, const unsigned* __restrict__ SEL, bf16* __restrict__ PO, float* __restrict__ PLSE, unsigned* qctr, LAS unsigned char* lds) {
@@ -976,9 +1194,13 @@
     const int tid = tid_, lane = tid & 63, wave = __builtin_amdgcn_readfirstlane(tid >> 6), r = lane & 31, hh = lane >> 5;
     LAS unsigned* cntp = (LAS unsigned*)(lds + LDS_MISC + 2048); LAS unsigned* lst = (LAS unsigned*)(lds + LDS_MISC + 4096);
     LAS unsigned* itp = (LAS unsigned*)(lds + LDS_MISC + 2048 + 64);
+    const unsigned hx = xb_xcc_id() & 7u; LAS unsigned* hsp = (LAS unsigned*)(lds + LDS_MISC + 2048 + 128);
+    if (tid == 0) *hsp = 0u;
     for (;;) {
         __syncthreads();
-        if (tid == 0) *itp = __hip_atomic_fetch_add(qctr, 1u, __ATOMIC_RELAXED, __HIP_MEMORY_SCOPE_AGENT);
+        if (tid == 0) { unsigned hs = *hsp, kk = 0u;
+            while (hs < 8u) { kk = __hip_atomic_fetch_add(qctr + ((hx + hs) & 7u), 1u, __ATOMIC_RELAXED, __HIP_MEMORY_SCOPE_AGENT); if (kk < (unsigned)MOBA_ITEMS_PER_HEAD) break; ++hs; }
+            *hsp = hs; *itp = (hs < 8u) ? (kk * 8u + ((hx + hs) & 7u)) : 0x7fffffffu; }
         asm volatile("s_waitcnt vmcnt(0) lgkmcnt(0)" ::: "memory"); __syncthreads();
         const int it = (int)*itp; if (it >= MOBA_ITEMS) break;
         const int h = it & 7; int k = it >> 3, seg = 0, sa = 1, sb = 2;
@@ -1003,7 +1225,7 @@
                 const bool live = (tb + r) < count; const unsigned ent = lst[live ? tb + r : tb];
                 const size_t tq = ent & 0xffffu; const int slot = (int)(ent >> 16);
                 f32x16 acc[4]; float m, l;
-                moba_tile(Z, lds, h, 8, -1, tq, 0, r, hh, acc, m, l);
+                moba_tile_full(Z, lds, h, tq, r, hh, acc, m, l);
                 const float inv = 1.f / l;
                 if (live) { bf16* po = PO + (((size_t)tq * 8 + h) * 3 + slot) * 128;
 #pragma unroll
@@ -1020,13 +1242,16 @@
 __device__ __forceinline__ void moba_own(const bf16* __restrict__ Z, const bf16* __restrict__ ZT, const bf16* __restrict__ PO, const float* __restrict__ PLSE, bf16* __restrict__ YB, LAS unsigned char* lds) {
     int tid_ = threadIdx.x; asm volatile("" : "+v"(tid_));
     const int tid = tid_, lane = tid & 63, wave = __builtin_amdgcn_readfirstlane(tid >> 6), r = lane & 31, hh = lane >> 5;
-    for (int it = blockIdx.x; it < 256; it += gridDim.x) { const int h = it >> 5, qb = it & 31, kd = wave;
+    for (int it = blockIdx.x; it < 256; it += gridDim.x) { const int h = it & 7, qb = it >> 3, kd = wave < 4 ? wave : 11 - wave;
         __syncthreads();
         moba_stage(Z, ZT, h, qb, lds, tid);
         asm volatile("s_waitcnt lgkmcnt(0)" ::: "memory"); __syncthreads();
         const size_t tq = (size_t)qb * 256 + 32 * kd + r; const int qloc = 32 * kd + r;
         f32x16 acc[4]; float m, l;
-        moba_tile(Z, lds, h, kd + 1, kd, tq, qloc, r, hh, acc, m, l);
+        { bf16x8 qf[8]; const bf16* qp = Z + tq * NZ + Z_BQ + h * 128 + 8 * hh;
+#pragma unroll
+          for (int s = 0; s < 8; ++s) qf[s] = *(const bf16x8*)(qp + 16 * s);
+          moba_tile_causal(qf, lds, r, hh, kd, acc, m, l); (void)qloc; }
         const float* pl = PLSE + (tq * 8 + h) * 3; const float e0 = pl[0], e1 = pl[1], e2 = pl[2];
         const float M = fmaxf(fmaxf(m, e0), fmaxf(e1, e2));
         const float wo = __expf(m - M), w0 = __expf(e0 - M), w1 = __expf(e1 - M), w2 = __expf(e2 - M), inv = 1.f / (l * wo + w0 + w1 + w2);
@@ -1059,7 +1284,8 @@
     __syncthreads();
     const KArgs kp0 = (KArgs)__builtin_amdgcn_kernarg_segment_ptr();
     XcdBarrier bar = xcd_barrier_post((unsigned*)(a.ws + WS_CTL) + CW_BAR + a.li * XCD_BAR_WORDS, MISC + 8);
-    const int G_ = (int)gridDim.x, c_ = (int)blockIdx.x;
+#define G_ ({ int g__ = (int)gridDim.x; asm volatile("" : "+s"(g__)); g__; })
+#define c_ ({ int c__ = (int)blockIdx.x; asm volatile("" : "+s"(c__)); c__; })
 #define IT(f) (KP()->items[it].f)
 #define PH(k) (IT(p_lo) <= (k) && (k) < IT(p_hi))
     if (a.do_pro) { convert_range(kp0, lds, 0, CVT_PRO, c_, G_);
@@ -1085,6 +1311,7 @@
                   if (!(hf & 2) && rem && c_ >= rem && cvt_slot_lo(q) < hi) { KArgs kq = KP(); convert_range(kq, lds, cvt_slot_lo(q), hi, c_ - rem, G_ - rem); } }
                 xcd_barrier(bar); }
             if (PH(5)) {
+                float lav[2][16], luv[2][16];
 #if MIX_MOBA
                 { KArgs kp = KP(); unsigned char* ws = kp->ws; moba_kmean((const bf16*)(ws + WS_Z), (float*)(ws + WS_SCR + SC_KM)); }
 #endif
@@ -1094,10 +1321,20 @@
 #if MIX_LRU
                 { KArgs kp = KP(); unsigned char* ws = kp->ws; unsigned char* lw = ws + WS_W + (size_t)l * LW_STRIDE;
                   lru_pass<1>((const bf16*)(ws + WS_Z), (const bf16*)(lw + LW_LRU), kp->in[10] + (size_t)l * 4096, kp->in[11] + (size_t)l * 1024, kp->in[13] + (size_t)l * 1024, kp->in[15] + (size_t)l * 1024, kp->in[16] + (size_t)l * 1024,
-                              (float2*)(ws + WS_SCR + SC_CARRY), (bf16*)(ws + WS_YC), lds); }
+                              (float2*)(ws + WS_SCR + SC_CARRY), (bf16*)(ws + WS_YC), (float*)(ws + WS_SCR + SC_LA), (float*)(ws + WS_SCR + SC_LU), lds, 256, 512); }
 #endif
-                xcd_barrier(bar); }
+#if MIX_LRU
+                { KArgs kp = KP(); unsigned char* ws = kp->ws; unsigned char* lw = ws + WS_W + (size_t)l * LW_STRIDE;
+                  lru_unit<1>(c_, (const bf16*)(ws + WS_Z), (const bf16*)(lw + LW_LRU), kp->in[10] + (size_t)l * 4096, kp->in[11] + (size_t)l * 1024, kp->in[13] + (size_t)l * 1024, kp->in[15] + (size_t)l * 1024, kp->in[16] + (size_t)l * 1024,
+                              (float2*)(ws + WS_SCR + SC_CARRY), (bf16*)(ws + WS_YC), lav, luv, lds); }
+#endif
+                xcd_barrier(bar);
             if (PH(6)) {
+#if MIX_LRU
+                { KArgs kp = KP(); unsigned char* ws = kp->ws; unsigned char* lw = ws + WS_W + (size_t)l * LW_STRIDE;
+                  lru_unit<2>(c_, (const bf16*)(ws + WS_Z), (const bf16*)(lw + LW_LRU), kp->in[10] + (size_t)l * 4096, kp->in[11] + (size_t)l * 1024, kp->in[13] + (size_t)l * 1024, kp->in[15] + (size_t)l * 1024, kp->in[16] + (size_t)l * 1024,
+                              (float2*)(ws + WS_SCR + SC_CARRY), (bf16*)(ws + WS_YC), lav, luv, lds); }
+#endif
 #if MIX_MOBA
                 { KArgs kp = KP(); unsigned char* ws = kp->ws; unsigned char* sc = ws + WS_SCR; moba_select((const bf16*)(ws + WS_Z), (const float*)(sc + SC_KM), (unsigned*)(sc + SC_SEL), (float*)(sc + SC_PLSE), lds); }
 #endif
@@ -1108,12 +1345,12 @@
 #if MIX_LRU
                 { KArgs kp = KP(); unsigned char* ws = kp->ws; unsigned char* lw = ws + WS_W + (size_t)l * LW_STRIDE;
                   lru_pass<2>((const bf16*)(ws + WS_Z), (const bf16*)(lw + LW_LRU), kp->in[10] + (size_t)l * 4096, kp->in[11] + (size_t)l * 1024, kp->in[13] + (size_t)l * 1024, kp->in[15] + (size_t)l * 1024, kp->in[16] + (size_t)l * 1024,
-                              (float2*)(ws + WS_SCR + SC_CARRY), (bf16*)(ws + WS_YC), lds); }
+                              (float2*)(ws + WS_SCR + SC_CARRY), (bf16*)(ws + WS_YC), (float*)(ws + WS_SCR + SC_LA), (float*)(ws + WS_SCR + SC_LU), lds, 256, 512); }
 #endif
-                xcd_barrier(bar); }
+                xcd_barrier(bar); } }
             if (PH(7)) {
 #if MIX_MOBA
-                { KArgs kp = KP(); unsigned char* ws = kp->ws; unsigned char* sc = ws + WS_SCR; moba_gather((const bf16*)(ws + WS_Z), (const bf16*)(ws + WS_ZT), (const unsigned*)(sc + SC_SEL), (bf16*)(sc + SC_PO), (float*)(sc + SC_PLSE), (unsigned*)(ws + WS_CTL) + CW_Q + it, lds); }
+                { KArgs kp = KP(); unsigned char* ws = kp->ws; unsigned char* sc = ws + WS_SCR; moba_gather((const bf16*)(ws + WS_Z), (const bf16*)(ws + WS_ZT), (const unsigned*)(sc + SC_SEL), (bf16*)(sc + SC_PO), (float*)(sc + SC_PLSE), (unsigned*)(ws + WS_CTL) + CW_Q + it * 8, lds); }
 #endif
 #if MIX_ML
                 { KArgs kp = KP(); unsigned char* sc = kp->ws + WS_SCR;
@@ -1131,8 +1368,8 @@
 #endif
                 xcd_barrier(bar); }
             if (PH(9)) { KArgs kp = KP(); unsigned char* ws = kp->ws; unsigned char* lw = ws + WS_W + (size_t)l * LW_STRIDE;
-                pg8::Gemm g{(const bf16*)(ws + WS_YA), (const bf16*)(lw + LW_UPA), T_SEQ, DM, 1024}; pg8::MergeOrder S; S.init(T_SEQ, DM, G_, c_); S.astride = SZ_Y / 2; S.bstride = SZ_WUP / 2;
-                pg8::EpiMerge E{(bf16*)(ws + WS_MG), (const bf16*)(ws + WS_Z) + Z_GA, DM, NZ, 2048, 0}; pg8::gemm_phase<pg8::EpiMerge, pg8::MergeOrder, true, true>(lds, g, S, E); xcd_barrier(bar); }
+                pg8::Gemm g{(const bf16*)(ws + WS_YA), (const bf16*)(lw + LW_UPA), T_SEQ, DM, 1024}; pg8::MergeOrder S; S.init(T_SEQ, DM, G_, c_); static_assert(SZ_Y / 2 == pg8::MergeOrder::astride && SZ_WUP / 2 == pg8::MergeOrder::bstride, "MergeOrder strides");
+                pg8::EpiMerge E{(bf16*)(ws + WS_MG), (const bf16*)(ws + WS_Z) + Z_GA}; static_assert(DM == 2048 && NZ == 13312, "EpiMerge pitches"); pg8::gemm_phase<pg8::EpiMerge, pg8::MergeOrder, true, true>(lds, g, S, E); xcd_barrier(bar); }
             if (PH(10)) { KArgs kp = KP(); unsigned char* ws = kp->ws; unsigned char* lw = ws + WS_W + (size_t)l * LW_STRIDE;
                 pg8::Gemm g{(const bf16*)(ws + WS_MG), (const bf16*)(lw + LW_OUT), T_SEQ, DM, DM}; pg8::StaticOrder S; S.init(T_SEQ, DM, G_, c_);
                 pg8::EpiResAdd E{(float*)(ws + WS_X), (bf16*)(ws + WS_HN), (float*)(ws + WS_SCR + SC_SSQ), DM, (hf & 2) ? 0.f : 1.0f}; pg8::gemm_phase<pg8::EpiResAdd, pg8::StaticOrder, true, true>(lds, g, S, E); xcd_barrier(bar); }
@@ -1141,6 +1378,8 @@
     if (a.do_fin) phase_final((const bf16*)(a.ws + WS_HN), a.in[25], a.out);
 #undef PH
 #undef IT
+#undef G_
+#undef c_
 }
 extern "C" void kernel_launch(void* const* d_in, const int* in_sizes, int n_in, void* d_out, int out_size, void* d_ws, size_t ws_size, hipStream_t stream) {
     if (n_in != 26 || out_size != T_SEQ * DM || ws_size < WS_END) { fprintf(stderr, "kernel_launch: unexpected problem (n_in %d out %d ws %zu need %zu)\n", n_in, out_size, ws_size, (size_t)WS_END); return; }
```

After: 7.726 ms. 1.03x faster.
